# Optimization experiments

Hardware: AMD Instinct MI355X
Metric: run time of the kernel (lower is better)

Reference implementation:

```python
"""Hybrid decoder inference step: interleaved gated-DeltaNet / RWKV-7 token mixers,
each followed by a causal ConvFFN channel mixer, with 16 Hymba-style meta tokens.

Inputs
  x_prompt          (BATCH, SEQ, D_MODEL)
  x_sample          (DEC_BATCH, DEC_SEQ, D_MODEL)
  state_gdn_S       (N_GDN, DEC_BATCH, GDN_HEADS, GDN_DK, GDN_DV)   gated delta-rule state [k, v]
  state_gdn_conv    (N_GDN, DEC_BATCH, GDN_CONV-1, GDN_CONV_DIM)     last pre-conv q/k/v rows
  state_rwkv_S      (N_RWKV, DEC_BATCH, RWKV_HEADS, RWKV_N, RWKV_N)  wkv state [v, k]
  state_rwkv_shift  (N_RWKV, DEC_BATCH, D_MODEL)                     last normed mixer-input row
  state_ffn_conv    (DEPTH, DEC_BATCH, FFN_CONV-1, D_FF)             last gate-branch up-projected rows
  then the weights.
Output tuple
  (y_prompt (BATCH, SEQ, D_MODEL), y_sample (DEC_BATCH, DEC_SEQ, D_MODEL),
   gdn_S_p, gdn_conv_p, rwkv_S_p, rwkv_shift_p, ffn_conv_p,   prompt states, batch dim BATCH
   gdn_S_s, gdn_conv_s, rwkv_S_s, rwkv_shift_s, ffn_conv_s)   sample states, batch dim DEC_BATCH
  each state in the layout of the matching input (layer axis first).
"""
import math
import jax, jax.numpy as jnp
from jax import lax

D_MODEL = 1024
BATCH = 8
SEQ = 2048
DEPTH = 4
DEC_BATCH = 128
DEC_SEQ = 4

N_META = 16
N_MIXERS = 2
N_GDN = (DEPTH + 1) // 2
N_RWKV = DEPTH // 2
GDN_HEADS = 8
GDN_DK = 128
GDN_DV = 128
GDN_QK = GDN_HEADS * GDN_DK
GDN_V = GDN_HEADS * GDN_DV
GDN_CONV = 4
GDN_CONV_DIM = 2 * GDN_QK + GDN_V
GDN_IN = GDN_CONV_DIM + GDN_V + 2 * GDN_HEADS
GDN_CHUNK = 64
RWKV_N = 64
RWKV_HEADS = D_MODEL // RWKV_N
DECAY_LORA = 64
AAA_LORA = 64
MV_LORA = 32
GATE_LORA = 160
D_FF = 2816
FFN_CONV = 3
RMS_EPS = 1e-6
L2_EPS = 1e-6
GN_EPS = 64e-5


F32 = jnp.float32


def rmsnorm(x, g):
    xf = x.astype(F32)
    y = xf * lax.rsqrt(jnp.mean(xf * xf, axis=-1, keepdims=True) + RMS_EPS)
    return (y * g.astype(F32)).astype(x.dtype)


def l2norm(x):
    xf = x.astype(F32)
    return xf * lax.rsqrt(jnp.sum(xf * xf, axis=-1, keepdims=True) + L2_EPS)


def causal_dwconv(buf, x, w):
    width = w.shape[0]
    L = x.shape[1]
    xc = jnp.concatenate([buf.astype(x.dtype), x], axis=1)
    out = xc[:, 0:L] * w[0]
    for j in range(1, width):
        out = out + xc[:, j:j + L] * w[j]
    return out, xc[:, L:]


def gdn_segment(q, k, v, g, beta, S):
    B, L, H, _ = q.shape
    c = min(GDN_CHUNK, L)
    n = -(-L // c)
    pad = n * c - L

    def blocks(t):
        t = jnp.pad(t, [(0, 0), (0, pad)] + [(0, 0)] * (t.ndim - 2))
        t = t.reshape((B, n, c) + t.shape[2:])
        return jnp.moveaxis(t, (1, 3), (0, 2))

    q, k, v, g, beta = blocks(q), blocks(k), blocks(v), blocks(g), blocks(beta)
    G = jnp.cumsum(g, axis=-1)
    idx = jnp.arange(c)
    causal = idx[:, None] >= idx[None, :]
    strict = idx[:, None] > idx[None, :]
    decay_mat = jnp.exp(jnp.where(causal, G[..., :, None] - G[..., None, :], -jnp.inf))
    kb = k * beta[..., None]
    kk = jnp.einsum('nbhid,nbhjd->nbhij', kb, k) * decay_mat
    M = jnp.eye(c, dtype=F32) + jnp.where(strict, kk, 0.0)
    rhs = jnp.concatenate([v * beta[..., None], kb * jnp.exp(G)[..., None]], axis=-1)
    sol = lax.linalg.triangular_solve(M, rhs, left_side=True, lower=True, unit_diagonal=True)
    u, w = sol[..., :GDN_DV], sol[..., GDN_DV:]
    qk = jnp.einsum('nbhid,nbhjd->nbhij', q, k) * decay_mat

    def step(S, xs):
        q_c, k_c, u_c, w_c, G_c, qk_c = xs
        v_new = u_c - jnp.einsum('bhik,bhkv->bhiv', w_c, S)
        o = (jnp.einsum('bhik,bhkv->bhiv', q_c * jnp.exp(G_c)[..., None], S)
             + jnp.einsum('bhij,bhjv->bhiv', qk_c, v_new))
        g_last = G_c[..., -1]
        k_dec = k_c * jnp.exp(g_last[..., None] - G_c)[..., None]
        S = S * jnp.exp(g_last)[..., None, None] + jnp.einsum('bhik,bhiv->bhkv', k_dec, v_new)
        return S, o

    S, o = lax.scan(step, S, (q, k, u, w, G, qk))
    o = jnp.transpose(o, (1, 0, 3, 2, 4)).reshape(B, n * c, H, GDN_DV)[:, :L]
    return o, S


def gdn_mixer(h, conv_buf, S0, w_in, conv_w, A_log, dt_bias, norm_w, w_out, segments):
    B, L, _ = h.shape
    proj = jnp.einsum('bld,de->ble', h, w_in)
    qkv = proj[..., :GDN_CONV_DIM]
    z = proj[..., GDN_CONV_DIM:GDN_CONV_DIM + GDN_V]
    a = proj[..., GDN_CONV_DIM + GDN_V:GDN_CONV_DIM + GDN_V + GDN_HEADS].astype(F32)
    b = proj[..., GDN_CONV_DIM + GDN_V + GDN_HEADS:].astype(F32)
    qkv_c, new_buf = causal_dwconv(conv_buf, qkv, conv_w)
    qkv_c = jax.nn.silu(qkv_c)
    q = l2norm(qkv_c[..., :GDN_QK].reshape(B, L, GDN_HEADS, GDN_DK)) * (GDN_DK ** -0.5)
    k = l2norm(qkv_c[..., GDN_QK:2 * GDN_QK].reshape(B, L, GDN_HEADS, GDN_DK))
    v = qkv_c[..., 2 * GDN_QK:].reshape(B, L, GDN_HEADS, GDN_DV).astype(F32)
    g = -jnp.exp(A_log.astype(F32)) * jax.nn.softplus(a + dt_bias.astype(F32))
    beta = jax.nn.sigmoid(b)
    S = S0.astype(F32)
    outs = []
    start = 0
    for seg in segments:
        sl = slice(start, start + seg)
        o_seg, S = gdn_segment(q[:, sl], k[:, sl], v[:, sl], g[:, sl], beta[:, sl], S)
        outs.append(o_seg)
        start += seg
    o = jnp.concatenate(outs, axis=1) if len(outs) > 1 else outs[0]
    o = o * lax.rsqrt(jnp.mean(o * o, axis=-1, keepdims=True) + RMS_EPS) * norm_w.astype(F32)
    o = o * jax.nn.silu(z.reshape(B, L, GDN_HEADS, GDN_DV).astype(F32))
    y = jnp.einsum('ble,ed->bld', o.reshape(B, L, GDN_V).astype(h.dtype), w_out)
    return y, new_buf.astype(conv_buf.dtype), S.astype(S0.dtype)


def rwkv_step(S, xs):
    r_t, w_t, k_t, v_t, kk_t, a_t = xs
    sa = jnp.einsum('bhvk,bhk->bhv', S, kk_t)
    S = (S * w_t[:, :, None, :] - sa[..., None] * (kk_t * a_t)[:, :, None, :]
         + v_t[..., None] * k_t[:, :, None, :])
    y = jnp.einsum('bhvk,bhk->bhv', S, r_t)
    return S, y


def rwkv_mixer(h, shift, S0, v_first, vres, mix, wr, wk, wv, wo, w0, w1, w2, a0, a1, a2,
               g1, g2, k_k, k_a, r_k, ln_w, ln_b):
    B, L, D = h.shape
    prev = jnp.concatenate([shift[:, None].astype(h.dtype), h[:, :-1]], axis=1)
    xx = prev - h
    xr = h + xx * mix[0]
    xw = h + xx * mix[1]
    xk = h + xx * mix[2]
    xv = h + xx * mix[3]
    xa = h + xx * mix[4]
    xg = h + xx * mix[5]
    r = xr @ wr
    k = xk @ wk
    v = xv @ wv
    w_log = -jax.nn.softplus(-(w0 + jnp.tanh(xw @ w1) @ w2).astype(F32)) - 0.5
    decay = jnp.exp(-jnp.exp(w_log))
    if vres is None:
        v_first = v
    else:
        v0, v1, v2 = vres
        v = v + (v_first - v) * jax.nn.sigmoid(v0 + (xv @ v1) @ v2)
    a = jax.nn.sigmoid((a0 + (xa @ a1) @ a2).astype(F32))
    gate = jax.nn.sigmoid(xg @ g1) @ g2

    def heads(t):
        return t.reshape(B, L, RWKV_HEADS, RWKV_N).astype(F32)

    kk = l2norm(heads(k * k_k))
    kf = k.astype(F32) * (1.0 + (a - 1.0) * k_a.astype(F32))
    rh, kh, vh, ah, dh = heads(r), heads(kf), heads(v), heads(a), heads(decay)
    tm = lambda t: jnp.moveaxis(t, 1, 0)
    S, y = lax.scan(rwkv_step, S0.astype(F32), (tm(rh), tm(dh), tm(kh), tm(vh), tm(kk), tm(ah)))
    y = jnp.moveaxis(y, 0, 1)
    mu = jnp.mean(y, axis=-1, keepdims=True)
    var = jnp.mean(jnp.square(y - mu), axis=-1, keepdims=True)
    y = ((y - mu) * lax.rsqrt(var + GN_EPS)).reshape(B, L, D) * ln_w.astype(F32) + ln_b.astype(F32)
    bonus = jnp.sum(rh * kh * r_k.astype(F32), axis=-1, keepdims=True) * vh
    y = y + bonus.reshape(B, L, D)
    out = (y * gate.astype(F32)).astype(h.dtype) @ wo
    return out, h[:, -1].astype(shift.dtype), S.astype(S0.dtype), v_first


def conv_ffn(h, buf, w_up, conv_w, w_down):
    up2 = h @ w_up
    gt, up = up2[..., :D_FF], up2[..., D_FF:]
    gc, new_buf = causal_dwconv(buf, gt, conv_w)
    y = (jax.nn.silu(gc) * up) @ w_down
    return y, new_buf.astype(buf.dtype)


def trunk(x, gdn_S, gdn_conv, rwkv_S, rwkv_shift, ffn_conv, segments, p):
    gS, gC, rS, rSh, fC = [], [], [], [], []
    v_first = None
    for i in range(DEPTH):
        hn = rmsnorm(x, p['norm_mix'][i])
        j = i // N_MIXERS
        if i % N_MIXERS == 0:
            y, cb, S = gdn_mixer(hn, gdn_conv[j], gdn_S[j], p['gdn_w_in'][j], p['gdn_conv_w'][j],
                                 p['gdn_A_log'][j], p['gdn_dt_bias'][j], p['gdn_norm_w'][j],
                                 p['gdn_w_out'][j], segments)
            gS.append(S)
            gC.append(cb)
        else:
            vres = None if j == 0 else (p['rwkv_v0'][j - 1], p['rwkv_v1'][j - 1], p['rwkv_v2'][j - 1])
            y, sh, S, v_first = rwkv_mixer(
                hn, rwkv_shift[j], rwkv_S[j], v_first, vres, p['rwkv_mix'][j], p['rwkv_wr'][j],
                p['rwkv_wk'][j], p['rwkv_wv'][j], p['rwkv_wo'][j], p['rwkv_w0'][j], p['rwkv_w1'][j],
                p['rwkv_w2'][j], p['rwkv_a0'][j], p['rwkv_a1'][j], p['rwkv_a2'][j], p['rwkv_g1'][j],
                p['rwkv_g2'][j], p['rwkv_k_k'][j], p['rwkv_k_a'][j], p['rwkv_r_k'][j],
                p['rwkv_ln_w'][j], p['rwkv_ln_b'][j])
            rS.append(S)
            rSh.append(sh)
        x = x + y
        hn = rmsnorm(x, p['norm_ffn'][i])
        y, fb = conv_ffn(hn, ffn_conv[i], p['ffn_w_up'][i], p['ffn_conv_w'][i], p['ffn_w_down'][i])
        fC.append(fb)
        x = x + y
    x = rmsnorm(x, p['norm_final'])
    return x, jnp.stack(gS), jnp.stack(gC), jnp.stack(rS), jnp.stack(rSh), jnp.stack(fC)


def setup_inputs(seed: int = 0) -> dict:
    key = jax.random.key(seed)
    ks = iter(jax.random.split(key, 64))
    D = D_MODEL

    def nrm(shape, scale):
        return jax.random.normal(next(ks), shape, F32) * scale

    def gain(shape):
        return 1.0 + nrm(shape, 0.02)

    def unif(shape, lo, hi):
        return jax.random.uniform(next(ks), shape, F32, lo, hi)

    dt = jnp.exp(unif((N_GDN, GDN_HEADS), math.log(1e-3), math.log(1e-1)))
    gdn_dt_bias = dt + jnp.log(-jnp.expm1(-dt))
    return {
        'x_prompt': nrm((BATCH, SEQ, D), 1.0),
        'x_sample': nrm((DEC_BATCH, DEC_SEQ, D), 1.0),
        'state_gdn_S': nrm((N_GDN, DEC_BATCH, GDN_HEADS, GDN_DK, GDN_DV), 0.1),
        'state_gdn_conv': nrm((N_GDN, DEC_BATCH, GDN_CONV - 1, GDN_CONV_DIM), 1.0),
        'state_rwkv_S': nrm((N_RWKV, DEC_BATCH, RWKV_HEADS, RWKV_N, RWKV_N), 0.3),
        'state_rwkv_shift': nrm((N_RWKV, DEC_BATCH, D), 1.0),
        'state_ffn_conv': nrm((DEPTH, DEC_BATCH, FFN_CONV - 1, D_FF), 1.0),
        'meta_tokens': nrm((N_META, D), 1.0),
        'norm_mix': gain((DEPTH, D)),
        'norm_ffn': gain((DEPTH, D)),
        'norm_final': gain((D,)),
        'gdn_w_in': nrm((N_GDN, D, GDN_IN), D ** -0.5),
        'gdn_conv_w': nrm((N_GDN, GDN_CONV, GDN_CONV_DIM), GDN_CONV ** -0.5),
        'gdn_A_log': jnp.log(unif((N_GDN, GDN_HEADS), 1.0, 16.0)),
        'gdn_dt_bias': gdn_dt_bias,
        'gdn_norm_w': gain((N_GDN, GDN_DV)),
        'gdn_w_out': nrm((N_GDN, GDN_V, D), GDN_V ** -0.5),
        'rwkv_mix': unif((N_RWKV, 6, D), 0.0, 1.0),
        'rwkv_wr': nrm((N_RWKV, D, D), D ** -0.5),
        'rwkv_wk': nrm((N_RWKV, D, D), D ** -0.5),
        'rwkv_wv': nrm((N_RWKV, D, D), D ** -0.5),
        'rwkv_wo': nrm((N_RWKV, D, D), D ** -0.5),
        'rwkv_w0': unif((N_RWKV, D), -4.0, 0.0),
        'rwkv_w1': nrm((N_RWKV, D, DECAY_LORA), D ** -0.5),
        'rwkv_w2': nrm((N_RWKV, DECAY_LORA, D), 0.1 * DECAY_LORA ** -0.5),
        'rwkv_a0': nrm((N_RWKV, D), 0.1),
        'rwkv_a1': nrm((N_RWKV, D, AAA_LORA), D ** -0.5),
        'rwkv_a2': nrm((N_RWKV, AAA_LORA, D), 0.1 * AAA_LORA ** -0.5),
        'rwkv_g1': nrm((N_RWKV, D, GATE_LORA), D ** -0.5),
        'rwkv_g2': nrm((N_RWKV, GATE_LORA, D), GATE_LORA ** -0.5),
        'rwkv_k_k': 0.85 + nrm((N_RWKV, D), 0.02),
        'rwkv_k_a': gain((N_RWKV, D)),
        'rwkv_r_k': nrm((N_RWKV, RWKV_HEADS, RWKV_N), 0.1),
        'rwkv_ln_w': gain((N_RWKV, D)),
        'rwkv_ln_b': nrm((N_RWKV, D), 0.01),
        'rwkv_v0': nrm((N_RWKV - 1, D), 0.1),
        'rwkv_v1': nrm((N_RWKV - 1, D, MV_LORA), D ** -0.5),
        'rwkv_v2': nrm((N_RWKV - 1, MV_LORA, D), 0.1 * MV_LORA ** -0.5),
        'ffn_w_up': nrm((DEPTH, D, 2 * D_FF), D ** -0.5),
        'ffn_conv_w': nrm((DEPTH, FFN_CONV, D_FF), FFN_CONV ** -0.5),
        'ffn_w_down': nrm((DEPTH, D_FF, D), D_FF ** -0.5),
    }


def reference(x_prompt, x_sample, state_gdn_S, state_gdn_conv, state_rwkv_S, state_rwkv_shift,
              state_ffn_conv, meta_tokens, norm_mix, norm_ffn, norm_final, gdn_w_in, gdn_conv_w,
              gdn_A_log, gdn_dt_bias, gdn_norm_w, gdn_w_out, rwkv_mix, rwkv_wr, rwkv_wk, rwkv_wv,
              rwkv_wo, rwkv_w0, rwkv_w1, rwkv_w2, rwkv_a0, rwkv_a1, rwkv_a2, rwkv_g1, rwkv_g2,
              rwkv_k_k, rwkv_k_a, rwkv_r_k, rwkv_ln_w, rwkv_ln_b, rwkv_v0, rwkv_v1, rwkv_v2,
              ffn_w_up, ffn_conv_w, ffn_w_down):
    p = dict(norm_mix=norm_mix, norm_ffn=norm_ffn, norm_final=norm_final, gdn_w_in=gdn_w_in,
             gdn_conv_w=gdn_conv_w, gdn_A_log=gdn_A_log, gdn_dt_bias=gdn_dt_bias,
             gdn_norm_w=gdn_norm_w, gdn_w_out=gdn_w_out, rwkv_mix=rwkv_mix, rwkv_wr=rwkv_wr,
             rwkv_wk=rwkv_wk, rwkv_wv=rwkv_wv, rwkv_wo=rwkv_wo, rwkv_w0=rwkv_w0, rwkv_w1=rwkv_w1,
             rwkv_w2=rwkv_w2, rwkv_a0=rwkv_a0, rwkv_a1=rwkv_a1, rwkv_a2=rwkv_a2, rwkv_g1=rwkv_g1,
             rwkv_g2=rwkv_g2, rwkv_k_k=rwkv_k_k, rwkv_k_a=rwkv_k_a, rwkv_r_k=rwkv_r_k,
             rwkv_ln_w=rwkv_ln_w, rwkv_ln_b=rwkv_ln_b, rwkv_v0=rwkv_v0, rwkv_v1=rwkv_v1,
             rwkv_v2=rwkv_v2, ffn_w_up=ffn_w_up, ffn_conv_w=ffn_conv_w, ffn_w_down=ffn_w_down)
    B = x_prompt.shape[0]
    dt = x_prompt.dtype
    meta = jnp.broadcast_to(meta_tokens.astype(dt)[None], (B, N_META, D_MODEL))
    xp = jnp.concatenate([meta, x_prompt], axis=1)
    Lp = xp.shape[1]
    z_gS = jnp.zeros((N_GDN, B, GDN_HEADS, GDN_DK, GDN_DV), dt)
    z_gC = jnp.zeros((N_GDN, B, GDN_CONV - 1, GDN_CONV_DIM), dt)
    z_rS = jnp.zeros((N_RWKV, B, RWKV_HEADS, RWKV_N, RWKV_N), dt)
    z_rSh = jnp.zeros((N_RWKV, B, D_MODEL), dt)
    z_fC = jnp.zeros((DEPTH, B, FFN_CONV - 1, D_FF), dt)
    yp, gS_p, gC_p, rS_p, rSh_p, fC_p = trunk(xp, z_gS, z_gC, z_rS, z_rSh, z_fC,
                                               [N_META, Lp - N_META], p)
    y_prompt = yp[:, N_META:]
    y_sample, gS_s, gC_s, rS_s, rSh_s, fC_s = trunk(x_sample, state_gdn_S, state_gdn_conv,
                                                     state_rwkv_S, state_rwkv_shift,
                                                     state_ffn_conv, [x_sample.shape[1]], p)
    return (y_prompt, y_sample, gS_p, gC_p, rS_p, rSh_p, fC_p, gS_s, gC_s, rS_s, rSh_s, fC_s)
```

## Files before the change

### kernel.hip

```cpp
#include <hip/hip_runtime.h>
#include <hip/hip_cooperative_groups.h>
#include <cstdio>
#include <cstring>
#include <cstdint>
namespace cg = cooperative_groups;

#ifndef MULTI_LAUNCH
#define MULTI_LAUNCH 0
#endif

typedef unsigned short bf16_t;
typedef short bf16x8 __attribute__((ext_vector_type(8)));
typedef float f32x4 __attribute__((ext_vector_type(4)));
typedef float f32x2 __attribute__((ext_vector_type(2)));
typedef unsigned u32x4 __attribute__((ext_vector_type(4)));
typedef unsigned u32x2 __attribute__((ext_vector_type(2)));

constexpr int D = 1024;
constexpr int LP = 2064;
constexpr int TP = 8 * LP;
constexpr int TS = 512;
constexpr int T = TP + TS;
constexpr int MPAD = 17152;
constexpr int NSEQ = 136;
constexpr int DFF = 2816;
constexpr int NTH = 512;
constexpr int GIN_LD = 4096;
constexpr int GIN_NP = 4352;
constexpr int R1_N = 3840;
constexpr int NCHUNK = 33;
constexpr int CH_BYTES = 73728;
constexpr int SMEM_BYTES = 131072 + 1024 + 4096;

enum { PH_PREP = 0, PH_NORM_MIX, PH_GDN_IN, PH_GDN_PREP, PH_GDN_SCAN, PH_GDN_OUT, PH_NORM_FFN, PH_FFN_UP, PH_FFN_DOWN,
       PH_RWKV_IN, PH_RWKV_LORA, PH_RWKV_SCAN, PH_RWKV_POST, PH_RWKV_OUT, PH_FINAL, PH_FFN_ACT };
constexpr int NPHASES = 35;

struct TJob { const float* src; bf16_t* dst; const float* scale; int K, N, Kd, Nd, ld, smode; };
constexpr int MAXJOBS = 56;

struct Params {
    const float *x_prompt, *x_sample, *st_gS, *st_gC, *st_rS, *st_rSh, *st_fC, *meta;
    const float *norm_mix, *norm_ffn, *norm_final;
    const float *gdn_conv_w, *gdn_A_log, *gdn_dt_bias, *gdn_norm_w;
    const float *rwkv_mix, *rwkv_w0, *rwkv_a0, *rwkv_k_k, *rwkv_k_a, *rwkv_r_k, *rwkv_ln_w, *rwkv_ln_b, *rwkv_v0;
    const float *ffn_conv_w;
    float *y_prompt, *y_sample, *gS_p, *gC_p, *rS_p, *rSh_p, *fC_p, *gS_s, *gC_s, *rS_s, *rSh_s, *fC_s;
    bf16_t *w_in_t, *w_out_t, *rwkv1_t, *l1t, *w2t, *a2t, *g2t, *v2t, *wo_t, *up_t, *down_t;
    float* X; bf16_t* HN; bf16_t* SHIFT; bf16_t* RA; char* RB; float* AB; bf16_t* VFIRST; float* GL;
    unsigned* bar;
    int njobs; int pad0; int pad1; int pad2;
    TJob jobs[MAXJOBS];
};

typedef const __attribute__((address_space(4))) Params CParams;

__device__ __forceinline__ void lds_barrier() { asm volatile("s_waitcnt lgkmcnt(0)" ::: "memory"); __builtin_amdgcn_s_barrier(); asm volatile("" ::: "memory"); }
__device__ __forceinline__ int otid() { int t = threadIdx.x; asm volatile("" : "+v"(t)); return t; }
__device__ __forceinline__ int obid() { int t = blockIdx.x; asm volatile("" : "+s"(t)); return t; }
__device__ __forceinline__ int ogrid() { int t = gridDim.x; asm volatile("" : "+s"(t)); return t; }
__device__ __forceinline__ float bf2f(unsigned h) { return __uint_as_float(h << 16); }
typedef __bf16 bf16x2_t __attribute__((ext_vector_type(2)));
__device__ __forceinline__ unsigned pack2(float lo, float hi) { const f32x2 v = {lo, hi}; return __builtin_bit_cast(unsigned, __builtin_convertvector(v, bf16x2_t)); }
__device__ __forceinline__ unsigned f2bf(float f) { return pack2(f, 0.f) & 0xffffu; }
__device__ __forceinline__ float lo16(unsigned u) { return __uint_as_float(u << 16); }
__device__ __forceinline__ float hi16(unsigned u) { return __uint_as_float(u & 0xffff0000u); }
__device__ __forceinline__ float sigmoidf_(float x) { return __builtin_amdgcn_rcpf(1.f + __expf(-x)); }
__device__ __forceinline__ float siluf_(float x) { return x * __builtin_amdgcn_rcpf(1.f + __expf(-x)); }
__device__ __forceinline__ float tanhf_(float x) { return 2.f * __builtin_amdgcn_rcpf(1.f + __expf(-2.f * x)) - 1.f; }
__device__ __forceinline__ float softplusf_(float x) { return fmaxf(x, 0.f) + __logf(1.f + __expf(-fabsf(x))); }
__device__ __forceinline__ float wave_sum(float v) {
#pragma unroll
    for (int o = 1; o < 64; o <<= 1) v += __shfl_xor(v, o);
    return v;
}
template <int CTRL> __device__ __forceinline__ float dpp_add(float x) {
    int v = __builtin_amdgcn_update_dpp(0, __float_as_int(x), CTRL, 0xf, 0xf, true);
    return x + __int_as_float(v);
}
__device__ __forceinline__ float row16_sum(float x) {
    x = dpp_add<0xB1>(x);
    x = dpp_add<0x4E>(x);
    x = dpp_add<0x141>(x);
    x = dpp_add<0x140>(x);
    return x;
}
__device__ __forceinline__ void tokdec(int m, int& seq, int& t, int& L) {
    if (m < TP) { seq = m / LP; t = m - seq * LP; L = LP; }
    else { int s = m - TP; seq = 8 + (s >> 2); t = s & 3; L = 4; }
}
__device__ __forceinline__ int gdn_ph(int q) { return q == 0 ? PH_NORM_MIX : q == 1 ? PH_GDN_IN : q == 2 ? PH_GDN_PREP : q == 3 ? PH_GDN_SCAN : q == 4 ? PH_GDN_OUT : q == 5 ? PH_NORM_FFN : q == 6 ? PH_FFN_UP : PH_FFN_DOWN; }
__device__ __forceinline__ int rwkv_ph(int q) { return q == 0 ? PH_NORM_MIX : q == 1 ? PH_RWKV_IN : q == 2 ? PH_RWKV_LORA : q == 3 ? PH_RWKV_SCAN : q == 4 ? PH_RWKV_POST : q == 5 ? PH_RWKV_OUT : q == 6 ? PH_NORM_FFN : q == 7 ? PH_FFN_UP : PH_FFN_DOWN; }
__device__ __forceinline__ void phase_info(int ph, int& type, int& layer) {
    if (ph == 0) { type = PH_PREP; layer = 0; return; }
    if (ph == NPHASES - 1) { type = PH_FINAL; layer = 0; return; }
    int q = ph - 1;
    if (q < 7) { layer = 0; type = gdn_ph(q + 1); return; } q -= 7;
    if (q < 9) { layer = 1; type = rwkv_ph(q); return; } q -= 9;
    if (q < 8) { layer = 2; type = gdn_ph(q); return; } q -= 8;
    layer = 3; type = rwkv_ph(q);
}

#define XB_TMO      128
#define XB_XCNT(j)  (256  + 64 * (j))
#define XB_XSUB(j)  (1280 + 64 * (j))
#define XB_XGEN(j)  (2304 + 64 * (j))
#define XB_TOP      3328
#define XB_TOPGEN   3392
#define XCD_BAR_WORDS 3456
#define XB_SPIN_CAP (1u << 22)
#define LAS __attribute__((address_space(3)))
__device__ __forceinline__ unsigned xb_ld(unsigned* p)              { return __hip_atomic_load(p, __ATOMIC_RELAXED, __HIP_MEMORY_SCOPE_AGENT); }
__device__ __forceinline__ unsigned xb_add(unsigned* p, unsigned v) { return __hip_atomic_fetch_add(p, v, __ATOMIC_RELAXED, __HIP_MEMORY_SCOPE_AGENT); }
__device__ __forceinline__ unsigned xb_xcc_id() { return (unsigned)__builtin_amdgcn_s_getreg((3 << 11) | 20) & 0xFu; }
#define XB_SPIN(cond, bar) do { unsigned _sp = 0; while (cond) { __builtin_amdgcn_s_sleep(1); \
    if ((++_sp & 255u) == 0u) { if (xb_ld(&(bar)[XB_TMO])) break; if (_sp > XB_SPIN_CAP) { atomicAdd(&(bar)[XB_TMO], 1u); break; } } } } while (0)
struct XcdBarrier { unsigned* bar; unsigned x; volatile LAS unsigned* st; };
__device__ __forceinline__ XcdBarrier xcd_barrier_post(unsigned* bar, volatile LAS unsigned* st) {
    XcdBarrier b; b.bar = bar; b.x = xb_xcc_id(); b.st = st;
    if (threadIdx.x == 0) (void)xb_add(&bar[XB_XCNT(b.x)], 1u);
    return b;
}
__device__ __forceinline__ void xcd_barrier_complete(unsigned* bar, unsigned x, unsigned& nloc, unsigned& nx) {
    const unsigned G = gridDim.x * gridDim.y * gridDim.z;
    unsigned sum, cnt, mine, sp = 0u;
    for (;;) {
        sum = 0u; cnt = 0u; mine = 0u;
#pragma unroll
        for (unsigned j = 0; j < 16; ++j) { const unsigned c = xb_ld(&bar[XB_XCNT(j)]); sum += c; cnt += (c > 0u) ? 1u : 0u; mine = (j == x) ? c : mine; }
        if (sum == G) break;
        __builtin_amdgcn_s_sleep(1);
        if ((++sp & 255u) == 0u) { if (xb_ld(&bar[XB_TMO])) break; if (sp > XB_SPIN_CAP) { atomicAdd(&bar[XB_TMO], 1u); break; } }
    }
    nloc = mine > 0u ? mine : 1u; nx = cnt > 0u ? cnt : 1u;
}
__device__ __forceinline__ void xcd_barrier(const XcdBarrier& b) {
    asm volatile("s_waitcnt vmcnt(0)" ::: "memory");
    __syncthreads();
    if (threadIdx.x == 0) {
        unsigned* bar = b.bar;
        __builtin_amdgcn_s_waitcnt(0);
        unsigned nloc = b.st[0], nx = b.st[1];
        if (nloc == 0u) { xcd_barrier_complete(bar, b.x, nloc, nx); b.st[0] = nloc; b.st[1] = nx; }
        const unsigned old = xb_add(&bar[XB_XSUB(b.x)], 1u);
        const unsigned gen = old / nloc;
        if (old + 1u == (gen + 1u) * nloc) {
            __builtin_amdgcn_fence(__ATOMIC_RELEASE, "agent");
            asm volatile("s_waitcnt vmcnt(0)" ::: "memory");
            const unsigned og = xb_add(&bar[XB_TOP], 1u);
            const unsigned tg = og / nx;
            if (og + 1u == (tg + 1u) * nx) xb_add(&bar[XB_TOPGEN], 1u);
            else XB_SPIN(xb_ld(&bar[XB_TOPGEN]) == tg, bar);
            __builtin_amdgcn_fence(__ATOMIC_ACQUIRE, "agent");
            xb_add(&bar[XB_XGEN(b.x)], 1u);
            asm volatile("s_waitcnt vmcnt(0)" ::: "memory");
        } else {
            XB_SPIN(xb_ld(&bar[XB_XGEN(b.x)]) == gen, bar);
            __builtin_amdgcn_fence(__ATOMIC_ACQUIRE, "agent");
            asm volatile("s_waitcnt vmcnt(0)" ::: "memory");
        }
    }
    __syncthreads();
}

__device__ __forceinline__ void prep_phase(CParams& p, char* smem, int j0, int j1, int widx, int nworkers) {
    const int tid = otid(), lane = tid & 63, wave = tid >> 6;
    float* scr = (float*)(smem + wave * 8704);
    const int gw = widx * 8 + wave, NGW = nworkers * 8;
    int total = 0;
    for (int j = j0; j < j1; ++j) total += (p.jobs[j].Kd >> 6) * (p.jobs[j].Nd >> 5);
    for (int it = gw; it < total; it += NGW) {
        int r = it, j = j0;
        for (;; ++j) { const int c = (p.jobs[j].Kd >> 6) * (p.jobs[j].Nd >> 5); if (r < c) break; r -= c; }
        TJob jb; jb.src = p.jobs[j].src; jb.dst = p.jobs[j].dst; jb.scale = p.jobs[j].scale; jb.K = p.jobs[j].K; jb.N = p.jobs[j].N; jb.Kd = p.jobs[j].Kd; jb.Nd = p.jobs[j].Nd; jb.ld = p.jobs[j].ld; jb.smode = p.jobs[j].smode;
        const int nblk = jb.Nd >> 5, kb = r / nblk, nb = r - kb * nblk, k0 = kb * 64, n0 = nb * 32;
        {
            const int n4 = (lane & 7) * 4, kr = lane >> 3;
            f32x4 v[8];
            const bool vec_ok = ((jb.N & 3) == 0) && (n0 + n4 + 3 < jb.N);
#pragma unroll
            for (int i = 0; i < 8; ++i) {
                const int kk = i * 8 + kr;
                v[i] = (f32x4){0.f, 0.f, 0.f, 0.f};
                if (k0 + kk < jb.K) {
                    const float* sp = jb.src + (size_t)(k0 + kk) * jb.N + n0 + n4;
                    if (vec_ok) v[i] = *(const f32x4*)sp;
                    else {
#pragma unroll
                        for (int e = 0; e < 4; ++e) if (n0 + n4 + e < jb.N) v[i][e] = sp[e];
                    }
                    if (jb.smode) { const float sc = jb.scale[k0 + kk]; v[i] = v[i] * (jb.smode == 1 ? 1.f - sc : sc); }
                }
            }
#pragma unroll
            for (int i = 0; i < 8; ++i) {
                const int kk = i * 8 + kr;
#pragma unroll
                for (int e = 0; e < 4; ++e) scr[kk * 33 + n4 + e] = v[i][e];
            }
        }
        __builtin_amdgcn_s_waitcnt(0xc07f);
        asm volatile("" ::: "memory");
        const int c = lane & 7;
#pragma unroll
        for (int jj = 0; jj < 4; ++jj) {
            const int nn = (lane >> 3) + 8 * jj;
            const float* s = scr + (8 * c) * 33 + nn;
            u32x4 o;
            o.x = pack2(s[0], s[33]); o.y = pack2(s[66], s[99]); o.z = pack2(s[132], s[165]); o.w = pack2(s[198], s[231]);
            *(u32x4*)(jb.dst + (size_t)(n0 + nn) * jb.ld + k0 + 8 * c) = o;
        }
        __builtin_amdgcn_s_waitcnt(0xc07f);
        asm volatile("" ::: "memory");
    }
}

__device__ __forceinline__ const float* xsrc_row(CParams& p, int m) {
    int seq, t, L; tokdec(m, seq, t, L);
    if (m < TP) return t < 16 ? p.meta + (size_t)t * D : p.x_prompt + ((size_t)seq * 2048 + (t - 16)) * D;
    return p.x_sample + (size_t)(m - TP) * D;
}
__device__ __forceinline__ void norm_phase(CParams& p, int layer, int mode) {
    const int tid = otid(), lane = tid & 63, wave = tid >> 6;
    const int gw = obid() * 8 + wave, NGW = ogrid() * 8;
    const float* g = mode == 0 ? p.norm_mix + layer * D : (mode == 1 ? p.norm_ffn + layer * D : p.norm_final);
    const bool first = (mode == 0 && layer == 0);
    const bool rw = (mode == 0 && (layer & 1));
    const int j = layer >> 1;
    f32x4 gv[4];
#pragma unroll
    for (int q = 0; q < 4; ++q) gv[q] = *(const f32x4*)(g + q * 256 + lane * 4);
    const int nrows = (mode == 2) ? T : MPAD + (rw ? NSEQ : 0);
    f32x4 nv[4];
    if (gw < T) { const float* s0 = first ? xsrc_row(p, gw) : p.X + (size_t)gw * D;
#pragma unroll
        for (int q = 0; q < 4; ++q) nv[q] = *(const f32x4*)(s0 + q * 256 + lane * 4); }
    for (int m = gw; m < nrows; m += NGW) {
        if (m >= MPAD) {
            const int seq = m - MPAD;
            bf16_t* o = p.SHIFT + (size_t)seq * D;
#pragma unroll
            for (int q = 0; q < 4; ++q) {
                f32x4 v = {0.f, 0.f, 0.f, 0.f};
                if (seq >= 8) v = *(const f32x4*)(p.st_rSh + ((size_t)j * 128 + (seq - 8)) * D + q * 256 + lane * 4);
                u32x2 w; w.x = pack2(v.x, v.y); w.y = pack2(v.z, v.w);
                *(u32x2*)(o + q * 256 + lane * 4) = w;
            }
            continue;
        }
        if (m >= T) {
            u32x2 z; z.x = 0; z.y = 0;
#pragma unroll
            for (int q = 0; q < 4; ++q) *(u32x2*)(p.HN + (size_t)m * D + q * 256 + lane * 4) = z;
            if (first) { f32x4 zz = {0.f, 0.f, 0.f, 0.f};
#pragma unroll
                for (int q = 0; q < 4; ++q) *(f32x4*)(p.X + (size_t)m * D + q * 256 + lane * 4) = zz; }
            continue;
        }
        f32x4 v[4]; float ss = 0.f;
#pragma unroll
        for (int q = 0; q < 4; ++q) { v[q] = nv[q]; ss += v[q].x * v[q].x + v[q].y * v[q].y + v[q].z * v[q].z + v[q].w * v[q].w; }
        if (m + NGW < T) { const float* s1 = first ? xsrc_row(p, m + NGW) : p.X + (size_t)(m + NGW) * D;
#pragma unroll
            for (int q = 0; q < 4; ++q) nv[q] = *(const f32x4*)(s1 + q * 256 + lane * 4); }
        ss = wave_sum(ss);
        const float rstd = rsqrtf(ss * (1.f / D) + 1e-6f);
        if (first) {
#pragma unroll
            for (int q = 0; q < 4; ++q) *(f32x4*)(p.X + (size_t)m * D + q * 256 + lane * 4) = v[q];
        }
        int seq, t, L; tokdec(m, seq, t, L);
#pragma unroll
        for (int q = 0; q < 4; ++q) v[q] = v[q] * rstd * gv[q];
        if (mode == 2) {
            float* o = nullptr;
            if (m < TP) { if (t >= 16) o = p.y_prompt + ((size_t)seq * 2048 + (t - 16)) * D; }
            else o = p.y_sample + (size_t)(m - TP) * D;
            if (o) {
#pragma unroll
                for (int q = 0; q < 4; ++q) *(f32x4*)(o + q * 256 + lane * 4) = v[q];
            }
            continue;
        }
#pragma unroll
        for (int q = 0; q < 4; ++q) { u32x2 w; w.x = pack2(v[q].x, v[q].y); w.y = pack2(v[q].z, v[q].w); *(u32x2*)(p.HN + (size_t)m * D + q * 256 + lane * 4) = w; }
        if (rw && t == L - 1) {
            float* o = (seq < 8) ? p.rSh_p + ((size_t)j * 8 + seq) * D : p.rSh_s + ((size_t)j * 128 + (seq - 8)) * D;
#pragma unroll
            for (int q = 0; q < 4; ++q) *(f32x4*)(o + q * 256 + lane * 4) = v[q];
        }
    }
}

constexpr int A_STAGE = 32768, B_STAGE = 16384;
__device__ __forceinline__ int lds_off(int r, int c) {
    const int st = (r >> 4) * 2 + (c >> 5), rr = r & 15, cc = c & 31, ob = rr * 64 + cc * 2;
    return st * 1024 + (ob ^ (((ob >> 9) & 1) << 5));
}
struct ALoadPlain {
    const bf16_t* p[4]; u32x4 r[4]; int lo[4];
    __device__ __forceinline__ void init(int tid, const bf16_t* A, int lda, int m0, int mmax) {
        const int row = tid >> 3, kc = tid & 7;
#pragma unroll
        for (int i = 0; i < 4; ++i) { int m = m0 + row + 64 * i; m = m < 0 ? 0 : (m > mmax ? mmax : m); p[i] = A + (size_t)m * lda + kc * 8; lo[i] = lds_off(row + 64 * i, kc * 8); }
    }
    __device__ __forceinline__ void issue(int kt) {
#pragma unroll
        for (int i = 0; i < 4; ++i) r[i] = *(const u32x4*)(p[i] + kt * 64);
    }
    __device__ __forceinline__ void commit(char* As) {
#pragma unroll
        for (int i = 0; i < 4; ++i) *(u32x4*)(As + lo[i]) = r[i];
    }
};
struct ALoadMix {
    const bf16_t* ph[4]; const bf16_t* pp[4]; const float* pm; u32x4 rh[4], rp[4]; f32x4 m0, m1; int lo[4];
    __device__ __forceinline__ void init(int tid, CParams& p, const float* mixv, int mbase) {
        const int row = tid >> 3, kc = tid & 7;
#pragma unroll
        for (int i = 0; i < 4; ++i) {
            int m = mbase + row + 64 * i; if (m > MPAD - 1) m = MPAD - 1;
            ph[i] = p.HN + (size_t)m * D + kc * 8; lo[i] = lds_off(row + 64 * i, kc * 8);
            if (m < T) { int seq, t, L; tokdec(m, seq, t, L); pp[i] = (t == 0) ? p.SHIFT + (size_t)seq * D + kc * 8 : ph[i] - D; }
            else pp[i] = ph[i];
        }
        pm = mixv + kc * 8;
    }
    __device__ __forceinline__ void issue(int kt) {
#pragma unroll
        for (int i = 0; i < 4; ++i) { rh[i] = *(const u32x4*)(ph[i] + kt * 64); rp[i] = *(const u32x4*)(pp[i] + kt * 64); }
        m0 = *(const f32x4*)(pm + kt * 64); m1 = *(const f32x4*)(pm + kt * 64 + 4);
    }
    __device__ __forceinline__ void commit(char* As) {
#pragma unroll
        for (int i = 0; i < 4; ++i) {
            u32x4 o;
#pragma unroll
            for (int q = 0; q < 4; ++q) {
                const unsigned hh = rh[i][q], pv = rp[i][q];
                const float h0 = lo16(hh), h1 = hi16(hh), p0 = lo16(pv), p1 = hi16(pv);
                const float ma = q < 2 ? m0[2 * q] : m1[2 * q - 4], mb = q < 2 ? m0[2 * q + 1] : m1[2 * q - 3];
                o[q] = pack2(h0 + (p0 - h0) * ma, h1 + (p1 - h1) * mb);
            }
            *(u32x4*)(As + lo[i]) = o;
        }
    }
};
struct BLoad {
    const bf16_t* p[2]; u32x4 r[2]; int lo[2];
    __device__ __forceinline__ void init(int tid, const bf16_t* B0, const bf16_t* B1, int ldb) {
        const int row = tid >> 3, kc = tid & 7;
        p[0] = B0 + (size_t)row * ldb + kc * 8;
        p[1] = B1 + (size_t)row * ldb + kc * 8;
        lo[0] = lds_off(row, kc * 8); lo[1] = lds_off(row + 64, kc * 8);
    }
    __device__ __forceinline__ void issue(int kt) { r[0] = *(const u32x4*)(p[0] + kt * 64); r[1] = *(const u32x4*)(p[1] + kt * 64); }
    __device__ __forceinline__ void commit(char* Bs) {
        *(u32x4*)(Bs + lo[0]) = r[0];
        *(u32x4*)(Bs + lo[1]) = r[1];
    }
};
template <bool PAIRED, class AL>
__device__ __forceinline__ void gemm_mainloop(int tid, char* smem, AL& al, BLoad& bl, int nkt, f32x4 (&acc)[4][4]) {
    const int lane = tid & 63, wid = tid >> 6, wr = wid >> 1, wc = wid & 1, fr = lane & 15, fq = lane >> 4;
#pragma unroll
    for (int a = 0; a < 4; ++a)
#pragma unroll
        for (int b = 0; b < 4; ++b) acc[a][b] = (f32x4){0.f, 0.f, 0.f, 0.f};
    char* As = smem; char* Bs = smem + 2 * A_STAGE;
    al.issue(0); bl.issue(0);
    al.commit(As); bl.commit(Bs);
    lds_barrier();
    for (int kt = 0; kt < nkt; ++kt) {
        const int cur = kt & 1;
        if (kt + 1 < nkt) { al.issue(kt + 1); bl.issue(kt + 1); }
        const char* Ac = As + cur * A_STAGE; const char* Bc = Bs + cur * B_STAGE;
#pragma unroll
        for (int ks = 0; ks < 2; ++ks) {
            bf16x8 af[4], bfr[4];
#pragma unroll
            for (int mf = 0; mf < 4; ++mf) af[mf] = *(const bf16x8*)(Ac + lds_off(wr * 64 + mf * 16 + fr, ks * 32 + fq * 8));
#pragma unroll
            for (int nf = 0; nf < 4; ++nf) {
                const int br = PAIRED ? ((nf >> 1) * 64 + wc * 32 + (nf & 1) * 16) : (wc * 64 + nf * 16);
                bfr[nf] = *(const bf16x8*)(Bc + lds_off(br + fr, ks * 32 + fq * 8));
            }
#pragma unroll
            for (int mf = 0; mf < 4; ++mf)
#pragma unroll
                for (int nf = 0; nf < 4; ++nf) acc[mf][nf] = __builtin_amdgcn_mfma_f32_16x16x32_bf16(bfr[nf], af[mf], acc[mf][nf], 0, 0, 0);
        }
        if (kt + 1 < nkt) { al.commit(As + (cur ^ 1) * A_STAGE); bl.commit(Bs + (cur ^ 1) * B_STAGE); }
        lds_barrier();
    }
}

namespace pg8 {
constexpr int BM = 256, BK = 64, HALF = 128, HTB = HALF * BK * 2, NXCD = 8, WGM = 8;
__device__ __forceinline__ void stage_rc(int b, int& R, int& C) { const int st = b / 1024, sb = b % 1024, swz = sb ^ (((sb >> 9) & 1) << 5); R = (st >> 1) * 16 + swz / 64; C = (st & 1) * 32 + (swz % 64) / 2; }
struct Unit { int pm, pn; };
struct Gemm { const bf16_t* A; const bf16_t* Bt; int lda, K, nM, nN; const bf16_t* A2; int ksplit; size_t agstride; int npg; int brows_tile, brows_half; int arows_tile, arow0; int perm; };
struct StaticOrder {
    int nM, nN, nwg, G, c;
    __device__ __forceinline__ void init(int nM_, int nN_, int G_, int c_) { nM = nM_; nN = nN_; nwg = nM * nN; G = G_; c = c_; }
    __device__ __forceinline__ bool next(int i, Unit& u) const {
        const int L = i * G + c; if (L >= nwg) return false;
        int wgid = L; { const int q = nwg / NXCD, r = nwg % NXCD, xcd = wgid % NXCD, off = wgid / NXCD; wgid = (xcd < r ? xcd * (q + 1) : r * (q + 1) + (xcd - r) * q) + off; }
        const int nig = WGM * nN, gid = wgid / nig, fm = gid * WGM, gsz = (nM - fm) < WGM ? (nM - fm) : WGM;
        u.pm = fm + ((wgid % nig) % gsz); u.pn = (wgid % nig) / gsz; return true;
    }
};
template <class Epi>
__device__ __forceinline__ void gemm_phase(int tid, char* smem, const Gemm g, int G, int c, const Epi& E) {
    LAS unsigned char* lds = (LAS unsigned char*)smem;
    const int wid = __builtin_amdgcn_readfirstlane(tid >> 6), lane = tid & 63, wr = wid >> 2, wc = wid & 3, fr = lane & 15, fq = lane >> 4;
    const int K = g.K, nt = K / BK;
    StaticOrder S; S.init(g.nM, g.nN, G, c);
    unsigned voffA[2], voffB[2];
#pragma unroll
    for (int i = 0; i < 2; ++i) { int R, C; stage_rc(tid * 16 + i * 8192, R, C); voffA[i] = (unsigned)(R * g.lda + C) * 2u;
        const int rho = R & 31, Rb = g.perm ? ((R & ~31) + 8 * ((rho & 15) >> 2) + 4 * (rho >> 4) + (rho & 3)) : R;
        voffB[i] = (unsigned)(Rb * K + C) * 2u; }
    const size_t kstep = (size_t)(BK * 2);
    const size_t hstepA = (size_t)HALF * g.lda * 2, hstepB = (size_t)g.brows_half * K * 2;
    const size_t tstepA = (size_t)g.arows_tile * g.lda * 2, tstepB = (size_t)g.brows_tile * K * 2;
    const ptrdiff_t a0off = (ptrdiff_t)g.arow0 * g.lda * 2;
    const unsigned ldsw = (unsigned)wid * 1024u;
    const int aoff = lds_off(wr * 64 + fr, fq * 8), boff = lds_off(wc * 32 + fr, fq * 8);
#define PG8_SA(b, h) (((b) * 2 + (h)) * HTB)
#define PG8_SB(b, h) ((4 + (b) * 2 + (h)) * HTB)
#define PG8_STAGE(bufoff, gbase, voff) do { _Pragma("unroll") for (int _i = 0; _i < 2; ++_i) \
        __builtin_amdgcn_global_load_lds((const unsigned*)((const char*)(gbase) + (voff)[_i]), (LAS unsigned*)(lds + (bufoff) + ldsw + _i * 8192), 16, 0, 0); } while (0)
#define PG8_LDA(dst, b, h) do { _Pragma("unroll") for (int m = 0; m < 4; ++m) _Pragma("unroll") for (int k = 0; k < 2; ++k) dst[m][k] = *(const LAS bf16x8*)(lds + PG8_SA(b, h) + aoff + m * 2048 + k * 1024); } while (0)
#define PG8_LDB(dst, b, h) do { _Pragma("unroll") for (int n = 0; n < 2; ++n) _Pragma("unroll") for (int k = 0; k < 2; ++k) dst[n][k] = *(const LAS bf16x8*)(lds + PG8_SB(b, h) + boff + n * 2048 + k * 1024); } while (0)
#define PG8_MMA(ai, bj, At, Bt) do { __builtin_amdgcn_s_setprio(1); _Pragma("unroll") for (int m = 0; m < 4; ++m) _Pragma("unroll") for (int n = 0; n < 2; ++n) _Pragma("unroll") for (int k = 0; k < 2; ++k) \
        acc[ai][bj][m][n] = __builtin_amdgcn_mfma_f32_16x16x32_bf16(Bt[n][k], At[m][k], acc[ai][bj][m][n], 0, 0, 0); __builtin_amdgcn_s_setprio(0); } while (0)
#define PG8_WAIT_V(n) asm volatile("s_waitcnt vmcnt(" #n ")" ::: "memory")
#define PG8_WAIT_L(n) asm volatile("s_waitcnt lgkmcnt(" #n ")" ::: "memory")
#define PG8_BAR __builtin_amdgcn_s_barrier()
#define PG8_SCHED __builtin_amdgcn_sched_barrier(0)
    Unit cur, nxt; int ui = 0;
    if (!S.next(0, cur)) return;
    f32x4 acc[2][2][4][2];
#pragma unroll
    for (int a = 0; a < 2; ++a)
#pragma unroll
        for (int b = 0; b < 2; ++b)
#pragma unroll
            for (int m = 0; m < 4; ++m)
#pragma unroll
                for (int n = 0; n < 2; ++n) acc[a][b][m][n] = (f32x4){0.f, 0.f, 0.f, 0.f};
    bf16x8 At[4][2], B0[2][2], B1[2][2];
    const int ksplit = g.ksplit;
    const char* cA = (const char*)g.A + (size_t)(cur.pn / g.npg) * g.agstride * 2 + (size_t)cur.pm * tstepA + a0off; const char* cA2 = (const char*)g.A2 + (size_t)cur.pm * tstepA - (size_t)ksplit * kstep;
    const char* cB = (const char*)g.Bt + (size_t)cur.pn * tstepB;
    PG8_STAGE(PG8_SB(0, 0), cB, voffB); PG8_STAGE(PG8_SB(0, 1), cB + hstepB, voffB); PG8_STAGE(PG8_SA(0, 0), cA, voffA); PG8_STAGE(PG8_SA(0, 1), cA + hstepA, voffA);
    if (wr == 1) PG8_BAR;
    PG8_WAIT_V(2); PG8_BAR;
    PG8_STAGE(PG8_SB(1, 0), cB + kstep, voffB); PG8_STAGE(PG8_SA(1, 0), cA + kstep, voffA); PG8_STAGE(PG8_SB(1, 1), cB + hstepB + kstep, voffB);
    PG8_WAIT_V(6); PG8_BAR;
    for (;;) {
        const bool has_next = S.next(ui + 1, nxt);
        const char* nA = has_next ? (const char*)g.A + (size_t)(nxt.pn / g.npg) * g.agstride * 2 + (size_t)nxt.pm * tstepA + a0off : cA; const char* nA2 = has_next ? (const char*)g.A2 + (size_t)nxt.pm * tstepA - (size_t)ksplit * kstep : cA2;
        const char* nB = has_next ? (const char*)g.Bt + (size_t)nxt.pn * tstepB : cB;
        for (int t = 0; t < nt; t += 2) {
            const bool last = (t == nt - 2);
            const char* a1 = ((t + 1 < ksplit) ? cA : cA2) + (size_t)(t + 1) * kstep;
            const char* a2 = last ? nA : ((t + 2 < ksplit) ? cA : cA2) + (size_t)(t + 2) * kstep; const char* b2 = last ? nB : cB + (size_t)(t + 2) * kstep;
            const char* a3 = last ? nA + kstep : ((t + 3 < ksplit) ? cA : cA2) + (size_t)(t + 3) * kstep; const char* b3 = b2 + kstep;
            PG8_LDB(B0, 0, 0); PG8_LDB(B1, 0, 1); PG8_SCHED; PG8_LDA(At, 0, 0); PG8_STAGE(PG8_SA(1, 1), a1 + hstepA, voffA);
            PG8_WAIT_V(8); PG8_WAIT_L(0); PG8_BAR; PG8_MMA(0, 0, At, B0); PG8_MMA(0, 1, At, B1); PG8_BAR; PG8_SCHED;
            PG8_LDA(At, 0, 1); PG8_STAGE(PG8_SB(0, 0), b2, voffB); PG8_STAGE(PG8_SB(0, 1), b2 + hstepB, voffB); PG8_STAGE(PG8_SA(0, 0), a2, voffA);
            PG8_WAIT_V(8); PG8_WAIT_L(0); PG8_BAR; PG8_MMA(1, 0, At, B0); PG8_MMA(1, 1, At, B1); PG8_BAR; PG8_SCHED;
            PG8_LDB(B0, 1, 0); PG8_LDB(B1, 1, 1); PG8_SCHED; PG8_LDA(At, 1, 0); PG8_STAGE(PG8_SA(0, 1), a2 + hstepA, voffA);
            PG8_WAIT_V(8); PG8_WAIT_L(0); PG8_BAR; PG8_MMA(0, 0, At, B0); PG8_MMA(0, 1, At, B1); PG8_BAR; PG8_SCHED;
            PG8_LDA(At, 1, 1); PG8_STAGE(PG8_SB(1, 0), b3, voffB); PG8_STAGE(PG8_SB(1, 1), b3 + hstepB, voffB); PG8_STAGE(PG8_SA(1, 0), a3, voffA);
            PG8_WAIT_V(8); PG8_WAIT_L(0); PG8_BAR; PG8_MMA(1, 0, At, B0); PG8_MMA(1, 1, At, B1); PG8_BAR; PG8_SCHED;
        }
        if (wr == 0) PG8_BAR;
        E(acc, cur, wr, wc, fr, fq);
        if (!has_next) break;
#pragma unroll
        for (int a = 0; a < 2; ++a)
#pragma unroll
            for (int b = 0; b < 2; ++b)
#pragma unroll
                for (int m = 0; m < 4; ++m)
#pragma unroll
                    for (int n = 0; n < 2; ++n) acc[a][b][m][n] = (f32x4){0.f, 0.f, 0.f, 0.f};
        cur = nxt; cA = nA; cA2 = nA2; cB = nB; ++ui;
        if (wr == 1) PG8_BAR;
    }
    PG8_WAIT_V(0);
    PG8_BAR;
#undef PG8_SA
#undef PG8_SB
#undef PG8_STAGE
#undef PG8_LDA
#undef PG8_LDB
#undef PG8_MMA
#undef PG8_WAIT_V
#undef PG8_WAIT_L
#undef PG8_BAR
#undef PG8_SCHED
}
struct EpiRes {
    float* X;
    __device__ __forceinline__ void operator()(const f32x4 (&acc)[2][2][4][2], const Unit& u, int wr, int wc, int fr, int fq) const {
        const int row0 = u.pm * BM + wr * 64 + fr, col0 = u.pn * BM + wc * 32 + 4 * fq;
#pragma unroll
        for (int ai = 0; ai < 2; ++ai) {
            f32x4 xv[4][2][2];
#pragma unroll
            for (int m = 0; m < 4; ++m) { const float* rowp = X + (size_t)(row0 + ai * HALF + m * 16) * D + col0;
#pragma unroll
                for (int bj = 0; bj < 2; ++bj)
#pragma unroll
                    for (int n = 0; n < 2; ++n) xv[m][bj][n] = *(const f32x4*)(rowp + bj * HALF + n * 16); }
#pragma unroll
            for (int m = 0; m < 4; ++m) { float* rowp = X + (size_t)(row0 + ai * HALF + m * 16) * D + col0;
#pragma unroll
                for (int bj = 0; bj < 2; ++bj)
#pragma unroll
                    for (int n = 0; n < 2; ++n) *(f32x4*)(rowp + bj * HALF + n * 16) = xv[m][bj][n] + acc[ai][bj][m][n]; }
        }
    }
};
struct EpiBf16 {
    bf16_t* O; int ldc; int ncol; float* AB;
    __device__ __forceinline__ void operator()(const f32x4 (&acc)[2][2][4][2], const Unit& u, int wr, int wc, int fr, int fq) const {
        const int row0 = u.pm * BM + wr * 64 + fr, col0 = u.pn * BM + wc * 32 + 8 * fq;
#pragma unroll
        for (int ai = 0; ai < 2; ++ai)
#pragma unroll
            for (int m = 0; m < 4; ++m) { const size_t row = (size_t)(row0 + ai * HALF + m * 16);
#pragma unroll
                for (int bj = 0; bj < 2; ++bj) {
                    const int col = col0 + bj * HALF; const f32x4 v0 = acc[ai][bj][m][0], v1 = acc[ai][bj][m][1];
                    if (col < ncol) { u32x4 w; w.x = pack2(v0[0], v0[1]); w.y = pack2(v0[2], v0[3]); w.z = pack2(v1[0], v1[1]); w.w = pack2(v1[2], v1[3]); *(u32x4*)(O + row * ldc + col) = w; }
                    else if (AB && col < ncol + 16) { *(f32x4*)(AB + row * 16 + (col - ncol)) = v0; *(f32x4*)(AB + row * 16 + (col - ncol) + 4) = v1; }
                } }
    }
};
struct EpiRwkv1 {
    bf16_t* C1; bf16_t* VF; int colbase; int lora; int rowbase;
    __device__ __forceinline__ void operator()(const f32x4 (&acc)[2][2][4][2], const Unit& u, int wr, int wc, int fr, int fq) const {
        const int row0 = rowbase + u.pm * BM + wr * 64 + fr, col0 = u.pn * BM + wc * 32 + 8 * fq;
#pragma unroll
        for (int ai = 0; ai < 2; ++ai)
#pragma unroll
            for (int m = 0; m < 4; ++m) { const size_t row = (size_t)(row0 + ai * HALF + m * 16);
#pragma unroll
                for (int bj = 0; bj < 2; ++bj) {
                    const int col = col0 + bj * HALF; f32x4 v0 = acc[ai][bj][m][0], v1 = acc[ai][bj][m][1];
                    if (lora) {
                        if (col < 128) {
#pragma unroll
                            for (int e = 0; e < 4; ++e) { v0[e] = tanhf_(v0[e]); v1[e] = tanhf_(v1[e]); } }
                        else if (col >= 256 && col < 512) {
#pragma unroll
                            for (int e = 0; e < 4; ++e) { v0[e] = sigmoidf_(v0[e]); v1[e] = sigmoidf_(v1[e]); } }
                    }
                    u32x4 w; w.x = pack2(v0[0], v0[1]); w.y = pack2(v0[2], v0[3]); w.z = pack2(v1[0], v1[1]); w.w = pack2(v1[2], v1[3]);
                    *(u32x4*)(C1 + row * R1_N + colbase + col) = w;
                    if (VF && col >= 2048) *(u32x4*)(VF + row * D + (col - 2048)) = w;
                } }
    }
};
template <int CTRL> __device__ __forceinline__ float dpp_shift(float oldv, float src) {
    return __int_as_float(__builtin_amdgcn_update_dpp(__float_as_int(oldv), __float_as_int(src), CTRL, 0xf, 0xf, false));
}
template <int CTRL> __device__ __forceinline__ float dpp_rot(float src) {
    return __int_as_float(__builtin_amdgcn_update_dpp(0, __float_as_int(src), CTRL, 0xf, 0xf, true));
}
struct EpiFfn {
    bf16_t* H; const float* cw; const float* stfc; float* fc_p; float* fc_s; int layer; float* xg;
    __device__ __forceinline__ void operator()(const f32x4 (&acc)[2][2][4][2], const Unit& u, int wr, int wc, int fr, int fq) const {
        if (fr >= 14) {
#pragma unroll
            for (int ai = 0; ai < 2; ++ai)
#pragma unroll
                for (int n = 0; n < 2; ++n) *(f32x4*)(xg + (((((ai * 2 + wr) * 4 + wc) * 2 + n) * 4 + fq) * 2 + (fr - 14)) * 4) = acc[ai][0][3][n];
        }
        asm volatile("s_waitcnt lgkmcnt(0)" ::: "memory");
        __builtin_amdgcn_s_barrier();
        asm volatile("" ::: "memory");
        const int mfirst = 254 * u.pm - 2, ff0 = 128 * u.pn + 32 * wc + 8 * fq;
        f32x4 cw0[2], cw1[2], cw2[2];
#pragma unroll
        for (int n = 0; n < 2; ++n) { cw0[n] = *(const f32x4*)(cw + ff0 + 4 * n); cw1[n] = *(const f32x4*)(cw + DFF + ff0 + 4 * n); cw2[n] = *(const f32x4*)(cw + 2 * DFF + ff0 + 4 * n); }
#pragma unroll
        for (int ai = 0; ai < 2; ++ai) {
#pragma unroll
            for (int m = 0; m < 4; ++m) {
                const int r = 128 * ai + 64 * wr + 16 * m + fr, mg = mfirst + r;
                int seq, t, L; tokdec(mg < 0 ? 0 : mg, seq, t, L);
                const bool live = (r >= 2) && (mg < T);
                u32x2 hw[2];
#pragma unroll
                for (int n = 0; n < 2; ++n) {
                    const int ff = ff0 + 4 * n;
                    const f32x4 g0 = acc[ai][0][m][n], up = acc[ai][1][m][n];
                    f32x4 pf;
                    if (m > 0) pf = acc[ai][0][m - 1][n];
                    else {
                        const int sai = (wr == 1) ? ai : 0, swr = (wr == 1) ? 0 : 1;
                        pf = (f32x4){0.f, 0.f, 0.f, 0.f};
                        if (fr >= 14 && (wr == 1 || ai == 1)) pf = *(const f32x4*)(xg + (((((sai * 2 + swr) * 4 + wc) * 2 + n) * 4 + fq) * 2 + (fr - 14)) * 4);
                    }
                    f32x4 g1, g2;
#pragma unroll
                    for (int e = 0; e < 4; ++e) {
                        g1[e] = dpp_shift<0x111>(dpp_rot<0x121>(pf[e]), g0[e]);
                        g2[e] = dpp_shift<0x112>(dpp_rot<0x122>(pf[e]), g0[e]);
                    }
                    if (live) {
                        if (t < 2) {
                            f32x4 b0 = {0.f, 0.f, 0.f, 0.f}, b1 = b0;
                            if (seq >= 8) { const float* sb = stfc + (((size_t)layer * 128 + (seq - 8)) * 2) * DFF + ff; b0 = *(const f32x4*)sb; b1 = *(const f32x4*)(sb + DFF); }
                            if (t == 0) { g1 = b1; g2 = b0; } else g2 = b1;
                        }
                        const f32x4 cv = cw0[n] * g2 + cw1[n] * g1 + cw2[n] * g0;
                        hw[n].x = pack2(siluf_(cv[0]) * up[0], siluf_(cv[1]) * up[1]); hw[n].y = pack2(siluf_(cv[2]) * up[2], siluf_(cv[3]) * up[3]);
                        if (t >= L - 2) {
                            float* od = (seq < 8) ? fc_p + (((size_t)layer * 8 + seq) * 2 + (t - (L - 2))) * DFF + ff : fc_s + (((size_t)layer * 128 + (seq - 8)) * 2 + (t - (L - 2))) * DFF + ff;
                            *(f32x4*)od = g0;
                        }
                    }
                }
                if (live) { u32x4 w; w.x = hw[0].x; w.y = hw[0].y; w.z = hw[1].x; w.w = hw[1].y; *(u32x4*)(H + (size_t)mg * DFF + ff0) = w; }
            }
        }
    }
};
}

__device__ __forceinline__ void gdn_in_phase(CParams& p, int j, char* smem) {
    const int tid = otid();
    pg8::Gemm g; g.A = p.HN; g.Bt = p.w_in_t + (size_t)j * GIN_NP * D; g.lda = D; g.K = D; g.nM = MPAD / 256; g.nN = GIN_NP / 256; g.A2 = g.A; g.ksplit = 1 << 20; g.agstride = 0; g.npg = 1 << 20; g.brows_tile = 256; g.brows_half = 128; g.arows_tile = 256; g.arow0 = 0; g.perm = 0;
    g.perm = 1;
    pg8::EpiBf16 E; E.O = p.RA; E.ldc = GIN_LD; E.ncol = GIN_LD; E.AB = p.AB;
    pg8::gemm_phase(tid, smem, g, ogrid(), obid(), E);
}
constexpr int RES_MAIN_TILES = 64, RES_ROW0 = RES_MAIN_TILES * 256;
__device__ __forceinline__ void res_gemm_phase(CParams& p, const bf16_t* A, int K, const bf16_t* Bt, char* smem, int rep = 0) {
    const int tid = otid(), lane = tid & 63, wid = tid >> 6, fr = lane & 15, fq = lane >> 4;
    float* X = rep ? (float*)p.RA : p.X;
    pg8::Gemm g; g.A = A; g.Bt = Bt; g.lda = K; g.K = K; g.nM = RES_MAIN_TILES; g.nN = D / 256; g.A2 = g.A; g.ksplit = 1 << 20; g.agstride = 0; g.npg = 1 << 20; g.brows_tile = 256; g.brows_half = 128; g.arows_tile = 256; g.arow0 = 0; g.perm = 0;
    pg8::EpiRes E; E.X = X;
    pg8::gemm_phase(tid, smem, g, ogrid(), obid(), E);
    float* red = (float*)smem;
    const int ksteps = K / 256;
    for (int st = obid(); st < 256; st += ogrid()) {
        const int rb = st >> 5, cb = st & 31;
        const bf16_t* ap = A + (size_t)(RES_ROW0 + rb * 80 + fr) * K + wid * (K / 8) + fq * 8;
        const bf16_t* bp = Bt + (size_t)(cb * 32 + fr) * K + wid * (K / 8) + fq * 8;
        f32x4 acc[5][2];
#pragma unroll
        for (int mf = 0; mf < 5; ++mf) { acc[mf][0] = (f32x4){0.f, 0.f, 0.f, 0.f}; acc[mf][1] = acc[mf][0]; }
        bf16x8 af[4][5], bf[4][2];
#pragma unroll
        for (int sl = 0; sl < 4; ++sl) {
            if (sl < ksteps) {
#pragma unroll
                for (int mf = 0; mf < 5; ++mf) af[sl][mf] = *(const bf16x8*)(ap + (size_t)(mf * 16) * K + sl * 32);
#pragma unroll
                for (int nf = 0; nf < 2; ++nf) bf[sl][nf] = *(const bf16x8*)(bp + (size_t)(nf * 16) * K + sl * 32);
            }
        }
        for (int ks0 = 0; ks0 < ksteps; ks0 += 4) {
#pragma unroll
            for (int sl = 0; sl < 4; ++sl) {
                const int ks = ks0 + sl;
                if (ks < ksteps) {
#pragma unroll
                    for (int mf = 0; mf < 5; ++mf)
#pragma unroll
                        for (int nf = 0; nf < 2; ++nf) acc[mf][nf] = __builtin_amdgcn_mfma_f32_16x16x32_bf16(bf[sl][nf], af[sl][mf], acc[mf][nf], 0, 0, 0);
                    if (ks + 4 < ksteps) {
#pragma unroll
                        for (int mf = 0; mf < 5; ++mf) af[sl][mf] = *(const bf16x8*)(ap + (size_t)(mf * 16) * K + (ks + 4) * 32);
#pragma unroll
                        for (int nf = 0; nf < 2; ++nf) bf[sl][nf] = *(const bf16x8*)(bp + (size_t)(nf * 16) * K + (ks + 4) * 32);
                    }
                }
            }
        }
        float xv[5];
#pragma unroll
        for (int q = 0; q < 5; ++q) { const int o = tid + q * NTH; xv[q] = X[(size_t)(RES_ROW0 + rb * 80 + (o >> 5)) * D + cb * 32 + (o & 31)]; }
#pragma unroll
        for (int mf = 0; mf < 5; ++mf)
#pragma unroll
            for (int nf = 0; nf < 2; ++nf) *(f32x4*)(red + (wid * 80 + mf * 16 + fr) * 32 + nf * 16 + 4 * fq) = acc[mf][nf];
        lds_barrier();
#pragma unroll
        for (int q = 0; q < 5; ++q) {
            const int o = tid + q * NTH, row = o >> 5, col = o & 31;
            float sum = xv[q];
#pragma unroll
            for (int w = 0; w < 8; ++w) sum += red[(w * 80 + row) * 32 + col];
            X[(size_t)(RES_ROW0 + rb * 80 + row) * D + cb * 32 + col] = sum;
        }
        lds_barrier();
    }
}
__device__ __forceinline__ void ffn_up_phase(CParams& p, int layer, char* smem) {
    const int tid = otid();
    pg8::Gemm g; g.A = p.HN; g.Bt = p.up_t + (size_t)layer * (2 * DFF) * D; g.lda = D; g.K = D; g.nM = 68; g.nN = DFF / 128;
    g.A2 = g.A; g.ksplit = 1 << 20; g.agstride = 0; g.npg = 1 << 20; g.brows_tile = 128; g.brows_half = DFF; g.arows_tile = 254; g.arow0 = -2; g.perm = 1;
    pg8::EpiFfn E; E.H = p.RA; E.cw = p.ffn_conv_w + (size_t)layer * 3 * DFF; E.stfc = p.st_fC; E.fc_p = p.fC_p; E.fc_s = p.fC_s; E.layer = layer;
    E.xg = (float*)(smem + 131072 + 1024);
    pg8::gemm_phase(tid, smem, g, ogrid(), obid(), E);
}
constexpr size_t H_OFF = 0;
__device__ __forceinline__ void ffn_act_phase(CParams& p, int layer) {
    const int tid = otid();
    const bf16_t* GU = p.RA; bf16_t* H = p.RA + H_OFF;
    const float* cw = p.ffn_conv_w + (size_t)layer * 3 * DFF;
    constexpr int NCK = DFF / 8, RB = 16, NRB = T / RB;
    for (int idx = obid() * NTH + tid; idx < NRB * NCK; idx += ogrid() * NTH) {
        const int rb = idx / NCK, ck = idx - rb * NCK, ff = ck * 8, mstart = rb * RB;
        float w0[8], w1[8], w2[8], g1[8], g2[8];
#pragma unroll
        for (int q = 0; q < 2; ++q) {
            const f32x4 a0 = *(const f32x4*)(cw + ff + 4 * q), a1 = *(const f32x4*)(cw + DFF + ff + 4 * q), a2 = *(const f32x4*)(cw + 2 * DFF + ff + 4 * q);
#pragma unroll
            for (int e = 0; e < 4; ++e) { w0[4 * q + e] = a0[e]; w1[4 * q + e] = a1[e]; w2[4 * q + e] = a2[e]; }
        }
        {
            const int ma = mstart >= 1 ? mstart - 1 : 0, mb = mstart >= 2 ? mstart - 2 : 0;
            const u32x4 r1 = *(const u32x4*)(GU + (size_t)ma * 2 * DFF + ff), r2 = *(const u32x4*)(GU + (size_t)mb * 2 * DFF + ff);
#pragma unroll
            for (int q = 0; q < 4; ++q) { g1[2 * q] = lo16(r1[q]); g1[2 * q + 1] = hi16(r1[q]); g2[2 * q] = lo16(r2[q]); g2[2 * q + 1] = hi16(r2[q]); }
        }
#pragma unroll 1
        for (int i0 = 0; i0 < RB; i0 += 4) {
            u32x4 g0rr[4], uprr[4];
#pragma unroll
            for (int ii = 0; ii < 4; ++ii) {
                const int m = mstart + i0 + ii;
                g0rr[ii] = *(const u32x4*)(GU + (size_t)m * 2 * DFF + ff); uprr[ii] = *(const u32x4*)(GU + (size_t)m * 2 * DFF + DFF + ff);
            }
#pragma unroll
        for (int ii = 0; ii < 4; ++ii) {
            const int m = mstart + i0 + ii;
            int seq, t, L; tokdec(m, seq, t, L);
            const u32x4 g0r = g0rr[ii], upr = uprr[ii];
            float g0[8], up[8];
#pragma unroll
            for (int q = 0; q < 4; ++q) { g0[2 * q] = lo16(g0r[q]); g0[2 * q + 1] = hi16(g0r[q]); up[2 * q] = lo16(upr[q]); up[2 * q + 1] = hi16(upr[q]); }
            if (t < 2) {
                f32x4 b0a = {0.f, 0.f, 0.f, 0.f}, b0b = b0a, b1a = b0a, b1b = b0a;
                if (seq >= 8) {
                    const float* sb = p.st_fC + (((size_t)layer * 128 + (seq - 8)) * 2) * DFF + ff;
                    b0a = *(const f32x4*)sb; b0b = *(const f32x4*)(sb + 4); b1a = *(const f32x4*)(sb + DFF); b1b = *(const f32x4*)(sb + DFF + 4);
                }
#pragma unroll
                for (int e = 0; e < 8; ++e) {
                    const float s0 = e < 4 ? b0a[e] : b0b[e - 4], s1 = e < 4 ? b1a[e] : b1b[e - 4];
                    if (t == 0) { g1[e] = s1; g2[e] = s0; } else { g2[e] = s1; }
                }
            }
            u32x4 o;
#pragma unroll
            for (int q = 0; q < 4; ++q) {
                const int e0 = 2 * q, e1 = 2 * q + 1;
                const float c0 = w0[e0] * g2[e0] + w1[e0] * g1[e0] + w2[e0] * g0[e0], c1 = w0[e1] * g2[e1] + w1[e1] * g1[e1] + w2[e1] * g0[e1];
                o[q] = pack2(siluf_(c0) * up[e0], siluf_(c1) * up[e1]);
            }
            *(u32x4*)(H + (size_t)m * DFF + ff) = o;
            if (t >= L - 2) {
                float* od = (seq < 8) ? p.fC_p + (((size_t)layer * 8 + seq) * 2 + (t - (L - 2))) * DFF + ff
                                      : p.fC_s + (((size_t)layer * 128 + (seq - 8)) * 2 + (t - (L - 2))) * DFF + ff;
                *(f32x4*)od = (f32x4){g0[0], g0[1], g0[2], g0[3]}; *(f32x4*)(od + 4) = (f32x4){g0[4], g0[5], g0[6], g0[7]};
            }
#pragma unroll
            for (int e = 0; e < 8; ++e) { g2[e] = g1[e]; g1[e] = g0[e]; }
        }
        }
    }
}

__device__ __forceinline__ void rwkv_norm_phase(CParams& p, int layer) {
    const int tid = otid(), lane = tid & 63, wave = tid >> 6;
    const int gw = obid() * 8 + wave, NGW = ogrid() * 8;
    const int j = layer >> 1;
    const float* g = p.norm_mix + layer * D;
    const float* mx = p.rwkv_mix + (size_t)j * 6 * D;
    bf16_t* XR = (bf16_t*)p.RB; bf16_t* XK = XR + (size_t)MPAD * D; bf16_t* XV = XK + (size_t)MPAD * D; bf16_t* PV = XV + (size_t)MPAD * D;
    f32x4 gv[4], mr[4], mk[4], mv[4];
#pragma unroll
    for (int q = 0; q < 4; ++q) {
        gv[q] = *(const f32x4*)(g + q * 256 + lane * 4);
        mr[q] = *(const f32x4*)(mx + 0 * D + q * 256 + lane * 4); mk[q] = *(const f32x4*)(mx + 2 * D + q * 256 + lane * 4); mv[q] = *(const f32x4*)(mx + 3 * D + q * 256 + lane * 4);
    }
    f32x4 nv[4], np_[4];
    auto load_rows = [&](int m) {
        int seq, t, L; tokdec(m, seq, t, L);
        const float* s0 = p.X + (size_t)m * D;
        const float* s1 = (t > 0) ? s0 - D : (seq >= 8 ? p.st_rSh + ((size_t)j * 128 + (seq - 8)) * D : nullptr);
#pragma unroll
        for (int q = 0; q < 4; ++q) { nv[q] = *(const f32x4*)(s0 + q * 256 + lane * 4); np_[q] = s1 ? *(const f32x4*)(s1 + q * 256 + lane * 4) : (f32x4){0.f, 0.f, 0.f, 0.f}; }
    };
    if (gw < T) load_rows(gw);
    for (int m = gw; m < MPAD; m += NGW) {
        if (m >= T) {
            u32x2 z; z.x = 0; z.y = 0;
#pragma unroll
            for (int q = 0; q < 4; ++q) { const size_t o = (size_t)m * D + q * 256 + lane * 4; *(u32x2*)(p.HN + o) = z; *(u32x2*)(XR + o) = z; *(u32x2*)(XK + o) = z; *(u32x2*)(XV + o) = z; *(u32x2*)(PV + o) = z; }
            continue;
        }
        int seq, t, L; tokdec(m, seq, t, L);
        f32x4 v[4], pv[4]; float ss = 0.f, sp = 0.f;
#pragma unroll
        for (int q = 0; q < 4; ++q) { v[q] = nv[q]; pv[q] = np_[q]; ss += v[q].x * v[q].x + v[q].y * v[q].y + v[q].z * v[q].z + v[q].w * v[q].w; sp += pv[q].x * pv[q].x + pv[q].y * pv[q].y + pv[q].z * pv[q].z + pv[q].w * pv[q].w; }
        if (m + NGW < T) load_rows(m + NGW);
        ss = wave_sum(ss); sp = wave_sum(sp);
        const float rstd = rsqrtf(ss * (1.f / D) + 1e-6f);
        const float rstp = (t > 0) ? rsqrtf(sp * (1.f / D) + 1e-6f) : 0.f;
#pragma unroll
        for (int q = 0; q < 4; ++q) {
            const f32x4 h = v[q] * rstd * gv[q];
            const f32x4 pr = (t > 0) ? pv[q] * rstp * gv[q] : pv[q];
            const f32x4 dd = pr - h;
            const f32x4 xr = h + dd * mr[q], xk = h + dd * mk[q], xv = h + dd * mv[q];
            const size_t o = (size_t)m * D + q * 256 + lane * 4;
            u32x2 w;
            w.x = pack2(h.x, h.y); w.y = pack2(h.z, h.w); *(u32x2*)(p.HN + o) = w;
            w.x = pack2(pr.x, pr.y); w.y = pack2(pr.z, pr.w); *(u32x2*)(PV + o) = w;
            w.x = pack2(xr.x, xr.y); w.y = pack2(xr.z, xr.w); *(u32x2*)(XR + o) = w;
            w.x = pack2(xk.x, xk.y); w.y = pack2(xk.z, xk.w); *(u32x2*)(XK + o) = w;
            w.x = pack2(xv.x, xv.y); w.y = pack2(xv.z, xv.w); *(u32x2*)(XV + o) = w;
            if (t == L - 1) {
                float* od = (seq < 8) ? p.rSh_p + ((size_t)j * 8 + seq) * D : p.rSh_s + ((size_t)j * 128 + (seq - 8)) * D;
                *(f32x4*)(od + q * 256 + lane * 4) = h;
            }
        }
    }
}
__device__ __forceinline__ void rwkv_in_phase(CParams& p, int j, char* smem) {
    const int tid = otid(), G = ogrid(), bid = obid();
    constexpr int NLORA = (MPAD / 256) * 3;
    const bool split = G > NLORA + 36;
    {
        pg8::Gemm g; g.A = (const bf16_t*)p.RB; g.Bt = p.rwkv1_t + (size_t)j * 3072 * D; g.lda = D; g.K = D; g.nM = split ? 64 : MPAD / 256; g.nN = 12;
        g.A2 = g.A; g.ksplit = 1 << 20; g.agstride = (size_t)MPAD * D; g.npg = 4; g.brows_tile = 256; g.brows_half = 128; g.arows_tile = 256; g.arow0 = 0; g.perm = 0;
        g.perm = 1;
        pg8::EpiRwkv1 E; E.C1 = p.RA; E.VF = (j == 0) ? p.VFIRST : nullptr; E.colbase = 0; E.lora = 0; E.rowbase = 0;
        pg8::gemm_phase(tid, smem, g, G, bid, E);
    }
    if (!split || bid < NLORA) {
        pg8::Gemm g; g.A = p.HN; g.Bt = p.l1t + (size_t)j * 768 * 2048; g.lda = D; g.K = 2048; g.nM = MPAD / 256; g.nN = 3;
        g.A2 = (const bf16_t*)(p.RB + 3 * (size_t)MPAD * D * 2); g.ksplit = 16; g.agstride = 0; g.npg = 1 << 20; g.brows_tile = 256; g.brows_half = 128; g.arows_tile = 256; g.arow0 = 0; g.perm = 0;
        g.perm = 1;
        pg8::EpiRwkv1 E; E.C1 = p.RA; E.VF = nullptr; E.colbase = 3072; E.lora = 1; E.rowbase = 0;
        pg8::gemm_phase(tid, smem, g, G, bid, E);
    } else {
        pg8::Gemm g; g.A = (const bf16_t*)p.RB; g.Bt = p.rwkv1_t + (size_t)j * 3072 * D; g.lda = D; g.K = D; g.nM = 3; g.nN = 12;
        g.A2 = g.A; g.ksplit = 1 << 20; g.agstride = (size_t)MPAD * D; g.npg = 4; g.brows_tile = 256; g.brows_half = 128; g.arows_tile = 256; g.arow0 = 64 * 256; g.perm = 0;
        g.perm = 1;
        pg8::EpiRwkv1 E; E.C1 = p.RA; E.VF = (j == 0) ? p.VFIRST : nullptr; E.colbase = 0; E.lora = 0; E.rowbase = 64 * 256;
        pg8::gemm_phase(tid, smem, g, G - NLORA, bid - NLORA, E);
    }
}
__device__ __forceinline__ void rwkv_lora_phase(CParams& p, int j, char* smem) {
    const int tid = otid(), lane = tid & 63, wid = tid >> 6, wr = wid >> 1, wc = wid & 1, fr = lane & 15, fq = lane >> 4;
    const int nMt = MPAD / 256, nNt = 8, ngrp = (j == 0) ? 3 : 4, total = nMt * nNt * ngrp, G = ogrid();
    const bf16_t* C1 = p.RA;
    char* As = smem; char* Bs = smem + 2 * A_STAGE;
    ALoadPlain al; BLoad bl;
    auto setup = [&](int u, int& grp, int& m0, int& n0, int& nkt) {
        grp = u / (nMt * nNt); const int r = u - grp * nMt * nNt, nt = r / nMt, mt = r - nt * nMt; m0 = mt * 256; n0 = nt * 128;
        const int acol = grp == 0 ? 3072 : grp == 1 ? 3200 : grp == 2 ? 3328 : 3584;
        const int K = grp == 2 ? 192 : 64; nkt = K / 64;
        const bf16_t* Bt = grp == 0 ? p.w2t + (size_t)j * D * 64 : grp == 1 ? p.a2t + (size_t)j * D * 64 : grp == 2 ? p.g2t + (size_t)j * D * 192 : p.v2t;
        al.init(tid, C1 + acol, R1_N, m0, MPAD - 1);
        bl.init(tid, Bt + (size_t)n0 * K, Bt + (size_t)(n0 + 64) * K, K);
    };
    int u = obid(), st = 0;
    int grp = 0, m0 = 0, n0 = 0, nkt = 1;
    if (u < total) { setup(u, grp, m0, n0, nkt); al.issue(0); bl.issue(0); }
    for (; u < total; u += G) {
        const int cgrp = grp, cm0 = m0, cn0 = n0, cnkt = nkt;
        f32x4 acc[4][4];
#pragma unroll
        for (int a = 0; a < 4; ++a)
#pragma unroll
            for (int b = 0; b < 4; ++b) acc[a][b] = (f32x4){0.f, 0.f, 0.f, 0.f};
        for (int kt = 0; kt < cnkt; ++kt) {
            al.commit(As + st * A_STAGE); bl.commit(Bs + st * B_STAGE);
            lds_barrier();
            if (kt + 1 < cnkt) { al.issue(kt + 1); bl.issue(kt + 1); }
            else if (u + G < total) { setup(u + G, grp, m0, n0, nkt); al.issue(0); bl.issue(0); }
            const char* Ac = As + st * A_STAGE; const char* Bc = Bs + st * B_STAGE;
#pragma unroll
            for (int ks = 0; ks < 2; ++ks) {
                bf16x8 af[4], bfr[4];
#pragma unroll
                for (int mf = 0; mf < 4; ++mf) af[mf] = *(const bf16x8*)(Ac + lds_off(wr * 64 + mf * 16 + fr, ks * 32 + fq * 8));
#pragma unroll
                for (int nf = 0; nf < 4; ++nf) bfr[nf] = *(const bf16x8*)(Bc + lds_off(wc * 64 + nf * 16 + fr, ks * 32 + fq * 8));
#pragma unroll
                for (int mf = 0; mf < 4; ++mf)
#pragma unroll
                    for (int nf = 0; nf < 4; ++nf) acc[mf][nf] = __builtin_amdgcn_mfma_f32_16x16x32_bf16(bfr[nf], af[mf], acc[mf][nf], 0, 0, 0);
            }
            st ^= 1;
        }
        bf16_t* O = (bf16_t*)(p.RB + (size_t)cgrp * MPAD * D * 2);
        const float* bias = cgrp == 0 ? p.rwkv_w0 + (size_t)j * D : cgrp == 1 ? p.rwkv_a0 + (size_t)j * D : cgrp == 3 ? p.rwkv_v0 : nullptr;
#pragma unroll
        for (int mf = 0; mf < 4; ++mf) {
            const int m = cm0 + wr * 64 + mf * 16 + fr;
#pragma unroll
            for (int nf = 0; nf < 4; ++nf) {
                const int n = cn0 + wc * 64 + nf * 16 + 4 * fq;
                f32x4 v = acc[mf][nf];
                if (bias) v = v + *(const f32x4*)(bias + n);
                if (cgrp != 2) { v[0] = sigmoidf_(v[0]); v[1] = sigmoidf_(v[1]); v[2] = sigmoidf_(v[2]); v[3] = sigmoidf_(v[3]); }
                if (cgrp == 0) v = v * 0.60653066f;
                u32x2 w; w.x = pack2(v[0], v[1]); w.y = pack2(v[2], v[3]);
                *(u32x2*)(O + (size_t)m * D + n) = w;
            }
        }
    }
    lds_barrier();
}

__device__ __forceinline__ int perm32k(int kl) { return 8 * ((kl >> 2) & 3) + 4 * (kl >> 4) + (kl & 3); }
__device__ __forceinline__ void gdn_prep_phase(CParams& p, int j, char* smem) {
    int tid = otid(), lane = tid & 63, wid = tid >> 6, fr = lane & 15, fq = lane >> 4;
    bf16_t* qs = (bf16_t*)smem;
    bf16_t* ks = (bf16_t*)(smem + 17408);
    float* rhs = (float*)(smem + 34816);
    float* Am = (float*)(smem + 100352);
    float* Gs = (float*)(smem + 117760);
    float* betas = (float*)(smem + 118016);
    float* gs = (float*)(smem + 118272);
    float* cwl = (float*)(smem + 118528);
    float* Tinv = (float*)(smem + 124672);
    bf16_t* AmB = qs;
    bf16_t* XT = ks;
    const bf16_t* PROJ = p.RA;
    int c8 = tid & 15, rg = tid >> 4, r0 = 2 * rg;
    const int G = ogrid(), bid = obid();
    const bool sticky = (G & 7) == 0;
    const int nitems = sticky ? 8 * NCHUNK : 64 * NCHUNK, istep = sticky ? (G >> 3) : G;
    int q0 = sticky ? (bid >> 3) : bid;
    auto item_of = [&](int q, int& b, int& h, int& n) { if (sticky) { h = bid & 7; b = q / NCHUNK; n = q - b * NCHUNK; } else { n = q % NCHUNK; const int bh = q / NCHUNK; h = bh & 7; b = bh >> 3; } };
    u32x4 rawp[3][5]; float abp[4];
    auto load_raw = [&](int q) {
        int b, h, n; item_of(q, b, h, n);
        const int c = (n == 0) ? 16 : 64, tstart = (n == 0) ? 0 : 16 + 64 * (n - 1);
#pragma unroll
        for (int part = 0; part < 3; ++part) {
            const int col = part * 1024 + h * 128 + c8 * 8;
#pragma unroll
            for (int i = 0; i < 5; ++i) {
                const int r = r0 - 3 + i, t = tstart + r;
                u32x4 v = {0u, 0u, 0u, 0u};
                if (t >= 0 && r < c) v = *(const u32x4*)(PROJ + (size_t)(b * LP + t) * GIN_LD + col);
                rawp[part][i] = v;
            }
        }
#pragma unroll
        for (int rr = 0; rr < 2; ++rr) {
            const int r = r0 + rr;
            abp[2 * rr] = 0.f; abp[2 * rr + 1] = 0.f;
            if (r < c) { abp[2 * rr] = p.AB[(size_t)(b * LP + tstart + r) * 16 + h]; abp[2 * rr + 1] = p.AB[(size_t)(b * LP + tstart + r) * 16 + 8 + h]; }
        }
    };
    int cur_h = -1; float Aexp = 0.f, dtb = 0.f;
    if (q0 < nitems) load_raw(q0);
    for (int q = q0; q < nitems; q += istep) {
        asm volatile("" : "+v"(tid));
        lane = tid & 63; wid = tid >> 6; fr = lane & 15; fq = lane >> 4; c8 = tid & 15; rg = tid >> 4; r0 = 2 * rg;
        int b, h, n; item_of(q, b, h, n);
        const int item = (b * 8 + h) * NCHUNK + n;
        const int c = (n == 0) ? 16 : 64;
        char* rec = p.RB + (size_t)item * CH_BYTES;
        if (h != cur_h) {
            lds_barrier();
            for (int idx = tid; idx < 3 * 4 * 128; idx += NTH) { const int cc = idx & 127, jj = (idx >> 7) & 3, part = idx >> 9; cwl[idx] = p.gdn_conv_w[((size_t)j * 4 + jj) * 3072 + part * 1024 + h * 128 + cc]; }
            Aexp = __expf(p.gdn_A_log[j * 8 + h]); dtb = p.gdn_dt_bias[j * 8 + h];
            cur_h = h;
            lds_barrier();
        }
        float bet[2], gg[2];
#pragma unroll
        for (int rr = 0; rr < 2; ++rr) {
            const int r = r0 + rr;
            if (r < c) { gg[rr] = -Aexp * softplusf_(abp[2 * rr] + dtb); bet[rr] = sigmoidf_(abp[2 * rr + 1]); }
            else { gg[rr] = 0.f; bet[rr] = 0.f; }
            if (c8 == 0) { gs[r] = gg[rr]; betas[r] = bet[rr]; }
        }
#pragma unroll
        for (int pi = 0; pi < 3; ++pi) {
            const int part = (pi == 0) ? 2 : (pi == 1 ? 0 : 1);
            float o[2][8];
#pragma unroll
            for (int e = 0; e < 8; ++e) { o[0][e] = 0.f; o[1][e] = 0.f; }
#pragma unroll
            for (int jj = 0; jj < 4; ++jj) {
                const f32x4 w0 = *(const f32x4*)(cwl + (part * 4 + jj) * 128 + c8 * 8), w1 = *(const f32x4*)(cwl + (part * 4 + jj) * 128 + c8 * 8 + 4);
                const u32x4 ra = rawp[part][jj], rb = rawp[part][jj + 1];
#pragma unroll
                for (int qq = 0; qq < 4; ++qq) {
                    const float wa = qq < 2 ? w0[2 * qq] : w1[2 * qq - 4], wb = qq < 2 ? w0[2 * qq + 1] : w1[2 * qq - 3];
                    o[0][2 * qq] += wa * lo16(ra[qq]); o[0][2 * qq + 1] += wb * hi16(ra[qq]);
                    o[1][2 * qq] += wa * lo16(rb[qq]); o[1][2 * qq + 1] += wb * hi16(rb[qq]);
                }
            }
#pragma unroll
            for (int rr = 0; rr < 2; ++rr) {
                const int r = r0 + rr;
#pragma unroll
                for (int e = 0; e < 8; ++e) o[rr][e] = (r < c) ? siluf_(o[rr][e]) : 0.f;
                if (part == 2) {
                    f32x4 v0, v1;
#pragma unroll
                    for (int e = 0; e < 4; ++e) { v0[e] = o[rr][e] * bet[rr]; v1[e] = o[rr][e + 4] * bet[rr]; }
                    *(f32x4*)(rhs + r * 256 + c8 * 8) = v0; *(f32x4*)(rhs + r * 256 + c8 * 8 + 4) = v1;
                } else {
                    float ss = 0.f;
#pragma unroll
                    for (int e = 0; e < 8; ++e) ss += o[rr][e] * o[rr][e];
                    ss = row16_sum(ss);
                    const float rn = rsqrtf(ss + 1e-6f) * (part == 0 ? 0.08838834764831845f : 1.f);
                    u32x4 w;
#pragma unroll
                    for (int qq = 0; qq < 4; ++qq) w[qq] = pack2(o[rr][2 * qq] * rn, o[rr][2 * qq + 1] * rn);
                    *(u32x4*)((part == 0 ? qs : ks) + r * 136 + c8 * 8) = w;
                }
            }
            __builtin_amdgcn_sched_barrier(0);
        }
        if (q + istep < nitems) load_raw(q + istep);
        lds_barrier();
        if (wid == 0) {
            float x = gs[lane];
#pragma unroll
            for (int o = 1; o < 64; o <<= 1) { const float y = __shfl_up(x, o); if (lane >= o) x += y; }
            Gs[lane] = x;
        }
        lds_barrier();
        const float glast = Gs[63];
#pragma unroll
        for (int rr = 0; rr < 2; ++rr) {
            const int r = r0 + rr; const float eg = __expf(Gs[r]), be = betas[r] * eg;
            const u32x4 kq = *(const u32x4*)(ks + r * 136 + c8 * 8), qq_ = *(const u32x4*)(qs + r * 136 + c8 * 8);
            f32x4 v0, v1;
            v0[0] = lo16(kq[0]) * be; v0[1] = hi16(kq[0]) * be; v0[2] = lo16(kq[1]) * be; v0[3] = hi16(kq[1]) * be;
            v1[0] = lo16(kq[2]) * be; v1[1] = hi16(kq[2]) * be; v1[2] = lo16(kq[3]) * be; v1[3] = hi16(kq[3]) * be;
            *(f32x4*)(rhs + r * 256 + 128 + c8 * 8) = v0; *(f32x4*)(rhs + r * 256 + 128 + c8 * 8 + 4) = v1;
            u32x4 wq;
#pragma unroll
            for (int e = 0; e < 4; ++e) wq[e] = pack2(lo16(qq_[e]) * eg, hi16(qq_[e]) * eg);
            { const int kb32 = (c8 * 8) & ~31, kl = (c8 * 8) & 31;
              u32x2 lo; lo.x = wq[0]; lo.y = wq[1]; u32x2 hi; hi.x = wq[2]; hi.y = wq[3];
              *(u32x2*)(rec + 32768 + ((size_t)r * 128 + kb32 + perm32k(kl)) * 2) = lo;
              *(u32x2*)(rec + 32768 + ((size_t)r * 128 + kb32 + perm32k(kl + 4)) * 2) = hi; }
        }
        {
            const int mat = wid >> 2, ifr = wid & 3;
            const bf16_t* Xs = mat ? qs : ks;
            f32x4 acc[4];
#pragma unroll
            for (int jf = 0; jf < 4; ++jf) acc[jf] = (f32x4){0.f, 0.f, 0.f, 0.f};
#pragma unroll
            for (int kk = 0; kk < 4; ++kk) {
                const bf16x8 xf = *(const bf16x8*)(Xs + (ifr * 16 + fr) * 136 + kk * 32 + fq * 8);
#pragma unroll
                for (int jf = 0; jf < 4; ++jf) {
                    if (jf <= ifr) {
                        const bf16x8 yf = *(const bf16x8*)(ks + (jf * 16 + fr) * 136 + kk * 32 + fq * 8);
                        acc[jf] = __builtin_amdgcn_mfma_f32_16x16x32_bf16(xf, yf, acc[jf], 0, 0, 0);
                    }
                }
            }
#pragma unroll
            for (int jf = 0; jf < 4; ++jf) {
                const int jc = jf * 16 + fr; const float Gj = Gs[jc];
#pragma unroll
                for (int reg = 0; reg < 4; ++reg) {
                    const int i = ifr * 16 + 4 * fq + reg;
                    const float dec = __expf(Gs[i] - Gj);
                    if (mat == 0) { Am[i * 68 + jc] = (i > jc) ? betas[i] * acc[jf][reg] * dec : 0.f; }
                    else { const float v = (i >= jc) ? acc[jf][reg] * dec : 0.f; *(bf16_t*)(rec + 65536 + ((size_t)i * 64 + (jc & ~31) + perm32k(jc & 31)) * 2) = (bf16_t)f2bf(v); }
                }
            }
        }
        lds_barrier();
        {
            const int k = tid >> 2, jq = tid & 3;
            u32x4 o0, o1;
#pragma unroll
            for (int e = 0; e < 8; ++e) {
                const int ja = jq * 16 + 2 * e, jb = ja + 1;
                const float va = bf2f(ks[ja * 136 + k]) * __expf(glast - Gs[ja]), vb = bf2f(ks[jb * 136 + k]) * __expf(glast - Gs[jb]);
                if (e < 4) o0[e] = pack2(va, vb); else o1[e - 4] = pack2(va, vb);
            }
            { const int jb32 = (jq >> 1) * 32, hh = jq & 1;
              u32x2 g0; g0.x = o0[0]; g0.y = o0[1]; u32x2 g1; g1.x = o0[2]; g1.y = o0[3]; u32x2 g2; g2.x = o1[0]; g2.y = o1[1]; u32x2 g3; g3.x = o1[2]; g3.y = o1[3];
              char* kb_ = rec + 49152 + ((size_t)k * 64 + jb32 + 4 * hh) * 2;
              *(u32x2*)(kb_) = g0; *(u32x2*)(kb_ + 16) = g1; *(u32x2*)(kb_ + 32) = g2; *(u32x2*)(kb_ + 48) = g3; }
        }
        if (tid == 0) p.GL[item] = __expf(glast);
        lds_barrier();
        if (wid == 0) {
            const int bk = lane >> 4, cidx = lane & 15;
            float tcol[16];
#pragma unroll
            for (int i = 0; i < 16; ++i) {
                float sacc = (i == cidx) ? 1.f : 0.f;
#pragma unroll
                for (int jj = 0; jj < i; ++jj) sacc -= Am[(16 * bk + i) * 68 + 16 * bk + jj] * tcol[jj];
                tcol[i] = sacc;
            }
#pragma unroll
            for (int i = 0; i < 16; ++i) Tinv[(bk * 16 + i) * 16 + cidx] = tcol[i];
        } else {
            for (int idx = tid - 64; idx < 64 * 32; idx += NTH - 64) { const int i = idx >> 5, j2 = (idx & 31) * 2; *(unsigned*)(AmB + i * 72 + j2) = pack2(-Am[i * 68 + j2], -Am[i * 68 + j2 + 1]); }
        }
        lds_barrier();
#pragma unroll 1
        for (int blk = 0; blk < 4; ++blk) {
#pragma unroll
            for (int c2 = 0; c2 < 2; ++c2) {
                const int ct = wid * 2 + c2;
                f32x4 xacc = {0.f, 0.f, 0.f, 0.f};
#pragma unroll
                for (int kq = 0; kq < 4; ++kq) {
                    const float av = Tinv[(blk * 16 + fr) * 16 + 4 * kq + fq];
                    const float bv = rhs[(16 * blk + 4 * kq + fq) * 256 + ct * 16 + fr];
                    xacc = __builtin_amdgcn_mfma_f32_16x16x4f32(av, bv, xacc, 0, 0, 0);
                }
#pragma unroll
                for (int reg = 0; reg < 4; ++reg) rhs[(16 * blk + 4 * fq + reg) * 256 + ct * 16 + fr] = xacc[reg];
                u32x2 xt; xt.x = pack2(xacc[0], xacc[1]); xt.y = pack2(xacc[2], xacc[3]);
                *(u32x2*)(XT + (ct * 16 + fr) * 24 + 4 * fq) = xt;
            }
            lds_barrier();
            if (blk < 3) {
                const int ntile = (3 - blk) * 16;
                for (int tl = wid; tl < ntile; tl += 8) {
                    const int rt = blk + 1 + (tl >> 4), ct = tl & 15;
                    f32x4 cacc;
#pragma unroll
                    for (int reg = 0; reg < 4; ++reg) cacc[reg] = rhs[(rt * 16 + 4 * fq + reg) * 256 + ct * 16 + fr];
                    u32x4 az = {0u, 0u, 0u, 0u}, bz = az;
                    if (fq < 2) { az = *(const u32x4*)(AmB + (rt * 16 + fr) * 72 + 16 * blk + 8 * fq); bz = *(const u32x4*)(XT + (ct * 16 + fr) * 24 + 8 * fq); }
                    cacc = __builtin_amdgcn_mfma_f32_16x16x32_bf16(__builtin_bit_cast(bf16x8, az), __builtin_bit_cast(bf16x8, bz), cacc, 0, 0, 0);
#pragma unroll
                    for (int reg = 0; reg < 4; ++reg) rhs[(rt * 16 + 4 * fq + reg) * 256 + ct * 16 + fr] = cacc[reg];
                }
                lds_barrier();
            }
        }
#pragma unroll
        for (int qq = 0; qq < 2; ++qq) {
            const int ch = tid + qq * NTH;
            { const int v = ch >> 3, i8 = (ch & 7) * 8;
              u32x4 o;
#pragma unroll
              for (int e = 0; e < 4; ++e) o[e] = pack2(rhs[(i8 + 2 * e) * 256 + v], rhs[(i8 + 2 * e + 1) * 256 + v]);
              *(u32x4*)(rec + ((size_t)v * 64 + i8) * 2) = o; }
            { const int i = ch >> 4, k8 = (ch & 15) * 8;
              const f32x4 a0 = *(const f32x4*)(rhs + i * 256 + 128 + k8), a1 = *(const f32x4*)(rhs + i * 256 + 128 + k8 + 4);
              u32x2 lo; lo.x = pack2(-a0[0], -a0[1]); lo.y = pack2(-a0[2], -a0[3]); u32x2 hi; hi.x = pack2(-a1[0], -a1[1]); hi.y = pack2(-a1[2], -a1[3]);
              const int kb32 = k8 & ~31, kl = k8 & 31;
              *(u32x2*)(rec + 16384 + ((size_t)i * 128 + kb32 + perm32k(kl)) * 2) = lo;
              *(u32x2*)(rec + 16384 + ((size_t)i * 128 + kb32 + perm32k(kl + 4)) * 2) = hi; }
        }
        if (n == NCHUNK - 1) {
            for (int idx = tid; idx < 3 * 3 * 128; idx += NTH) {
                const int cc = idx & 127, part = (idx >> 7) % 3, r = idx / 384;
                const int col = part * 1024 + h * 128 + cc;
                p.gC_p[(((size_t)j * 8 + b) * 3 + r) * 3072 + col] = bf2f(PROJ[(size_t)(b * LP + LP - 3 + r) * GIN_LD + col]);
            }
        }
        lds_barrier();
    }
}

__device__ __forceinline__ bf16x8 xfrag(const char* base, int row, int stride, int kbase, int fq) {
    return *(const bf16x8*)(base + row * stride + (kbase + 8 * fq) * 2);
}
__device__ __forceinline__ bf16x8 pack8(const f32x4& a, const f32x4& b) {
    u32x4 r; r.x = pack2(a[0], a[1]); r.y = pack2(a[2], a[3]); r.z = pack2(b[0], b[1]); r.w = pack2(b[2], b[3]);
    return __builtin_bit_cast(bf16x8, r);
}
__device__ __forceinline__ void gdn_scan_prompt_item(CParams& p, int j, int bh, char* smem) {
    int tid = otid(), lane = tid & 63, wid = tid >> 6, fr = lane & 15, fq = lane >> 4;
    const int h = bh & 7, b = bh >> 3; int v0 = 16 * wid;
    char* UT = smem; char* WN = smem + 18432; char* QG = smem + 35840; char* KDT = smem + 53248; char* QKM = smem + 71680;
    float* OT = (float*)(smem + 80896);
    const bf16_t* PROJ = p.RA; bf16_t* OG = p.HN;
    f32x4 S[8];
#pragma unroll
    for (int kf = 0; kf < 8; ++kf) S[kf] = (f32x4){0.f, 0.f, 0.f, 0.f};
    int cv = tid & 15, orow = tid >> 4;
    const f32x4 nw0 = *(const f32x4*)(p.gdn_norm_w + j * 128 + cv * 8), nw1 = *(const f32x4*)(p.gdn_norm_w + j * 128 + cv * 8 + 4);
    u32x4 pre[9], zpre[2];
    const char* rec0 = p.RB + (size_t)(bh * NCHUNK) * CH_BYTES;
#pragma unroll
    for (int i = 0; i < 9; ++i) pre[i] = *(const u32x4*)(rec0 + (size_t)(tid + 512 * i) * 16);
    float gl_pre = p.GL[bh * NCHUNK];
    for (int n = 0; n < NCHUNK; ++n) {
        asm volatile("" : "+v"(tid));
        lane = tid & 63; wid = tid >> 6; fr = lane & 15; fq = lane >> 4; v0 = 16 * wid; cv = tid & 15; orow = tid >> 4;
#pragma unroll
        for (int i = 0; i < 9; ++i) {
            const int idx = tid + 512 * i;
            char* dst;
            if (i < 2) { const int li = idx; dst = UT + (li >> 3) * 144 + (li & 7) * 16; }
            else if (i < 4) { const int li = idx - 1024; dst = WN + (li >> 4) * 272 + (li & 15) * 16; }
            else if (i < 6) { const int li = idx - 2048; dst = QG + (li >> 4) * 272 + (li & 15) * 16; }
            else if (i < 8) { const int li = idx - 3072; dst = KDT + (li >> 3) * 144 + (li & 7) * 16; }
            else { const int li = idx - 4096; dst = QKM + (li >> 3) * 144 + (li & 7) * 16; }
            *(u32x4*)dst = pre[i];
        }
        const float gl = gl_pre;
        lds_barrier();
        const int c = (n == 0) ? 16 : 64, tstart = (n == 0) ? 0 : 16 + 64 * (n - 1);
        if (n + 1 < NCHUNK) {
            const char* recn = rec0 + (size_t)(n + 1) * CH_BYTES;
#pragma unroll
            for (int i = 0; i < 9; ++i) pre[i] = *(const u32x4*)(recn + (size_t)(tid + 512 * i) * 16);
            gl_pre = p.GL[bh * NCHUNK + n + 1];
        }
#pragma unroll
        for (int q = 0; q < 2; ++q) {
            const int i = orow + 32 * q;
            const size_t m = (size_t)b * LP + tstart + (i < c ? i : 0);
            zpre[q] = *(const u32x4*)(PROJ + m * GIN_LD + 3072 + h * 128 + cv * 8);
        }
        bf16x8 Sb[4];
#pragma unroll
        for (int ks = 0; ks < 4; ++ks) Sb[ks] = pack8(S[2 * ks], S[2 * ks + 1]);
        f32x4 vn[4], o[4];
#pragma unroll
        for (int f = 0; f < 4; ++f) {
            const u32x2 raw = *(const u32x2*)(UT + (v0 + fr) * 144 + (16 * f + 4 * fq) * 2);
            vn[f] = (f32x4){lo16(raw.x), hi16(raw.x), lo16(raw.y), hi16(raw.y)};
            o[f] = (f32x4){0.f, 0.f, 0.f, 0.f};
        }
#pragma unroll
        for (int kb = 0; kb < 2; ++kb) {
            bf16x8 xw[2][4], xq[2][4];
#pragma unroll
            for (int k2 = 0; k2 < 2; ++k2)
#pragma unroll
                for (int f = 0; f < 4; ++f) { xw[k2][f] = xfrag(WN, 16 * f + fr, 272, 32 * (2 * kb + k2), fq); xq[k2][f] = xfrag(QG, 16 * f + fr, 272, 32 * (2 * kb + k2), fq); }
            __builtin_amdgcn_sched_barrier(0);
#pragma unroll
            for (int k2 = 0; k2 < 2; ++k2)
#pragma unroll
                for (int f = 0; f < 4; ++f) {
                    vn[f] = __builtin_amdgcn_mfma_f32_16x16x32_bf16(xw[k2][f], Sb[2 * kb + k2], vn[f], 0, 0, 0);
                    o[f] = __builtin_amdgcn_mfma_f32_16x16x32_bf16(xq[k2][f], Sb[2 * kb + k2], o[f], 0, 0, 0);
                }
            __builtin_amdgcn_sched_barrier(0);
        }
        bf16x8 Vb[2];
        Vb[0] = pack8(vn[0], vn[1]); Vb[1] = pack8(vn[2], vn[3]);
        {
            bf16x8 xm[2][4], xk0[2][4];
#pragma unroll
            for (int js = 0; js < 2; ++js)
#pragma unroll
                for (int f = 0; f < 4; ++f) { xm[js][f] = xfrag(QKM, 16 * f + fr, 144, 32 * js, fq); xk0[js][f] = xfrag(KDT, 16 * f + fr, 144, 32 * js, fq); }
            __builtin_amdgcn_sched_barrier(0);
#pragma unroll
            for (int js = 0; js < 2; ++js)
#pragma unroll
                for (int f = 0; f < 4; ++f) o[f] = __builtin_amdgcn_mfma_f32_16x16x32_bf16(xm[js][f], Vb[js], o[f], 0, 0, 0);
#pragma unroll
            for (int kf = 0; kf < 4; ++kf) {
                S[kf] = S[kf] * gl;
#pragma unroll
                for (int js = 0; js < 2; ++js) S[kf] = __builtin_amdgcn_mfma_f32_16x16x32_bf16(xk0[js][kf], Vb[js], S[kf], 0, 0, 0);
            }
            __builtin_amdgcn_sched_barrier(0);
        }
        {
            bf16x8 xk1[2][4];
#pragma unroll
            for (int js = 0; js < 2; ++js)
#pragma unroll
                for (int f = 0; f < 4; ++f) xk1[js][f] = xfrag(KDT, 16 * (4 + f) + fr, 144, 32 * js, fq);
#pragma unroll
            for (int f = 0; f < 4; ++f)
#pragma unroll
                for (int reg = 0; reg < 4; ++reg) OT[(16 * f + 4 * fq + reg) * 132 + v0 + fr] = o[f][reg];
            __builtin_amdgcn_sched_barrier(0);
#pragma unroll
            for (int kf = 4; kf < 8; ++kf) {
                S[kf] = S[kf] * gl;
#pragma unroll
                for (int js = 0; js < 2; ++js) S[kf] = __builtin_amdgcn_mfma_f32_16x16x32_bf16(xk1[js][kf - 4], Vb[js], S[kf], 0, 0, 0);
            }
        }
        lds_barrier();
#pragma unroll
        for (int q = 0; q < 2; ++q) {
            const int i = orow + 32 * q;
            const f32x4 a0 = *(const f32x4*)(OT + i * 132 + cv * 8), a1 = *(const f32x4*)(OT + i * 132 + cv * 8 + 4);
            float ss = a0[0] * a0[0] + a0[1] * a0[1] + a0[2] * a0[2] + a0[3] * a0[3] + a1[0] * a1[0] + a1[1] * a1[1] + a1[2] * a1[2] + a1[3] * a1[3];
            ss = row16_sum(ss);
            const float rstd = rsqrtf(ss * (1.f / 128.f) + 1e-6f);
            if (i < c) {
                const u32x4 z = zpre[q];
                u32x4 w;
                w.x = pack2(a0[0] * rstd * nw0[0] * siluf_(lo16(z.x)), a0[1] * rstd * nw0[1] * siluf_(hi16(z.x)));
                w.y = pack2(a0[2] * rstd * nw0[2] * siluf_(lo16(z.y)), a0[3] * rstd * nw0[3] * siluf_(hi16(z.y)));
                w.z = pack2(a1[0] * rstd * nw1[0] * siluf_(lo16(z.z)), a1[1] * rstd * nw1[1] * siluf_(hi16(z.z)));
                w.w = pack2(a1[2] * rstd * nw1[2] * siluf_(lo16(z.w)), a1[3] * rstd * nw1[3] * siluf_(hi16(z.w)));
                const size_t m = (size_t)b * LP + tstart + i;
                *(u32x4*)(OG + m * D + h * 128 + cv * 8) = w;
            }
        }
    }
    float* So = p.gS_p + (((size_t)j * 8 + b) * 8 + h) * 16384;
#pragma unroll
    for (int kf = 0; kf < 8; ++kf)
#pragma unroll
        for (int reg = 0; reg < 4; ++reg) So[(size_t)(16 * kf + 4 * fq + reg) * 128 + v0 + fr] = S[kf][reg];
    lds_barrier();
}
__device__ __forceinline__ void gdn_sample_item(CParams& p, int j, int item, char* smem) {
    const int tid = otid(), lane = tid & 63, wid = tid >> 6;
    const int h = item & 7, b = item >> 3;
    float* qn = (float*)smem;
    float* kn = qn + 512;
    float* vv = kn + 512;
    float* gb = vv + 512;
    float* wred = gb + 8;
    float* red = wred + 24;
    float* osum = red + 2048;
    const bf16_t* PROJ = p.RA; bf16_t* OG = p.HN;
    const int mbase = TP + b * 4;
    {
        const int t = tid >> 7, c = tid & 127;
        float val[3];
#pragma unroll
        for (int part = 0; part < 3; ++part) {
            const int col = part * 1024 + h * 128 + c;
            float acc = 0.f;
#pragma unroll
            for (int jj = 0; jj < 4; ++jj) {
                const int xi = t + jj;
                const float x = xi < 3 ? p.st_gC[(((size_t)j * 128 + b) * 3 + xi) * 3072 + col] : bf2f(PROJ[(size_t)(mbase + xi - 3) * GIN_LD + col]);
                acc += p.gdn_conv_w[((size_t)j * 4 + jj) * 3072 + col] * x;
            }
            val[part] = siluf_(acc);
        }
        float sq = wave_sum(val[0] * val[0]), sk = wave_sum(val[1] * val[1]);
        if (lane == 0) { wred[wid * 2] = sq; wred[wid * 2 + 1] = sk; }
        lds_barrier();
        sq = wred[(2 * t) * 2] + wred[(2 * t + 1) * 2]; sk = wred[(2 * t) * 2 + 1] + wred[(2 * t + 1) * 2 + 1];
        qn[t * 128 + c] = val[0] * rsqrtf(sq + 1e-6f) * 0.08838834764831845f;
        kn[t * 128 + c] = val[1] * rsqrtf(sk + 1e-6f);
        vv[t * 128 + c] = val[2];
        if (tid < 4) {
            const float av = p.AB[(size_t)(mbase + tid) * 16 + h], bv = p.AB[(size_t)(mbase + tid) * 16 + 8 + h];
            gb[tid] = -__expf(p.gdn_A_log[j * 8 + h]) * softplusf_(av + p.gdn_dt_bias[j * 8 + h]);
            gb[4 + tid] = sigmoidf_(bv);
        }
    }
    for (int idx = tid; idx < 3 * 3 * 128; idx += NTH) {
        const int cc = idx & 127, part = (idx >> 7) % 3, r = idx / 384;
        const int col = part * 1024 + h * 128 + cc;
        p.gC_s[(((size_t)j * 128 + b) * 3 + r) * 3072 + col] = bf2f(PROJ[(size_t)(mbase + 1 + r) * GIN_LD + col]);
    }
    const int v4 = (tid & 31) * 4, ks = tid >> 5;
    const float* Sin = p.st_gS + (((size_t)j * 128 + b) * 8 + h) * 16384;
    f32x4 S[8];
#pragma unroll
    for (int q = 0; q < 8; ++q) S[q] = *(const f32x4*)(Sin + (size_t)(ks * 8 + q) * 128 + v4);
    lds_barrier();
    for (int t = 0; t < 4; ++t) {
        const float a = __expf(gb[t]), beta = gb[4 + t];
        f32x4 part = {0.f, 0.f, 0.f, 0.f};
#pragma unroll
        for (int q = 0; q < 8; ++q) { S[q] = S[q] * a; part = part + S[q] * kn[t * 128 + ks * 8 + q]; }
        *(f32x4*)(red + ks * 128 + v4) = part;
        lds_barrier();
        f32x4 r = *(const f32x4*)(vv + t * 128 + v4);
#pragma unroll
        for (int s = 0; s < 16; ++s) r = r - *(const f32x4*)(red + s * 128 + v4);
        r = r * beta;
        f32x4 op = {0.f, 0.f, 0.f, 0.f};
#pragma unroll
        for (int q = 0; q < 8; ++q) { S[q] = S[q] + r * kn[t * 128 + ks * 8 + q]; op = op + S[q] * qn[t * 128 + ks * 8 + q]; }
        lds_barrier();
        *(f32x4*)(red + ks * 128 + v4) = op;
        lds_barrier();
        if (tid < 128) { float s = 0.f;
#pragma unroll
            for (int q = 0; q < 16; ++q) s += red[q * 128 + tid];
            osum[t * 128 + tid] = s; }
        lds_barrier();
    }
    float* So = p.gS_s + (((size_t)j * 128 + b) * 8 + h) * 16384;
#pragma unroll
    for (int q = 0; q < 8; ++q) *(f32x4*)(So + (size_t)(ks * 8 + q) * 128 + v4) = S[q];
    {
        const int t = tid >> 7, c = tid & 127;
        const float ov = osum[t * 128 + c];
        float ss = wave_sum(ov * ov);
        if (lane == 0) wred[wid * 2] = ss;
        lds_barrier();
        ss = wred[(2 * t) * 2] + wred[(2 * t + 1) * 2];
        const float rstd = rsqrtf(ss * (1.f / 128.f) + 1e-6f);
        const size_t m = (size_t)mbase + t;
        const float z = bf2f(PROJ[m * GIN_LD + 3072 + h * 128 + c]);
        OG[m * D + h * 128 + c] = (bf16_t)f2bf(ov * rstd * p.gdn_norm_w[j * 128 + c] * siluf_(z));
    }
    lds_barrier();
}
__device__ __forceinline__ void gdn_scan_phase(CParams& p, int j, char* smem) {
    const int G = ogrid(), bid = obid();
    if (G > 64) {
        if (bid < 64) gdn_scan_prompt_item(p, j, bid, smem);
        else {
            for (int it = bid - 64; it < 1024; it += G - 64) gdn_sample_item(p, j, it, smem);
            lds_barrier();
            if (j == 0) prep_phase(p, smem, p.pad0, p.pad1, bid - 64, G - 64); else prep_phase(p, smem, p.pad1, p.njobs, bid - 64, G - 64);
        }
    } else {
        if (j == 0) prep_phase(p, smem, p.pad0, p.pad1, bid, G); else prep_phase(p, smem, p.pad1, p.njobs, bid, G);
        lds_barrier();
        for (int it = bid; it < 64; it += G) gdn_scan_prompt_item(p, j, it, smem);
        for (int it = bid; it < 1024; it += G) gdn_sample_item(p, j, it, smem);
    }
}

constexpr size_t RWB = (size_t)MPAD * D * 2;
constexpr int TOKF = 352;
__device__ __forceinline__ float row8_sum(float x) {
    x = dpp_add<0xB1>(x); x = dpp_add<0x4E>(x); x = dpp_add<0x141>(x);
    return x;
}
struct RVec { f32x4 w0, w1, a0, a1, f0, f1, k0, k1, r0, r1; float vv; };
__device__ __forceinline__ void rvec_load(RVec& V, const float* tb, int k8, int rw) {
    V.w0 = *(const f32x4*)(tb + k8); V.w1 = *(const f32x4*)(tb + k8 + 4);
    V.a0 = *(const f32x4*)(tb + 64 + k8); V.a1 = *(const f32x4*)(tb + 64 + k8 + 4);
    V.f0 = *(const f32x4*)(tb + 128 + k8); V.f1 = *(const f32x4*)(tb + 128 + k8 + 4);
    V.k0 = *(const f32x4*)(tb + 192 + k8); V.k1 = *(const f32x4*)(tb + 192 + k8 + 4);
    V.r0 = *(const f32x4*)(tb + 256 + k8); V.r1 = *(const f32x4*)(tb + 256 + k8 + 4);
    V.vv = tb[320 + rw];
}
__device__ __forceinline__ float rvec_step(f32x4& S0, f32x4& S1, const RVec& V) {
    const f32x4 d = S0 * V.k0 + S1 * V.k1;
    const float sa = row8_sum((d[0] + d[1]) + (d[2] + d[3]));
    const f32x4 P0 = S0 * V.w0 + V.f0 * V.vv, P1 = S1 * V.w1 + V.f1 * V.vv;
    S0 = P0 - V.a0 * sa; S1 = P1 - V.a1 * sa;
    const f32x4 e = S0 * V.r0 + S1 * V.r1;
    return row8_sum((e[0] + e[1]) + (e[2] + e[3]));
}
__device__ __forceinline__ void rwkv_scan_stream(CParams& p, int j, int h, int half, int m0, int ntok, int seglen, int seq0, char* smem) {
    const int tid = otid(), lane = tid & 63, wid = tid >> 6;
    float* bufs = (float*)smem;
    float* ybuf = (float*)(smem + 2 * 32 * TOKF * 4);
    const bf16_t* C1 = p.RA;
    const bf16_t* E = (const bf16_t*)p.RB; const bf16_t* AA = (const bf16_t*)(p.RB + RWB); const bf16_t* VM = (const bf16_t*)(p.RB + 3 * RWB);
    bf16_t* YRAW = (bf16_t*)(p.RB + 4 * RWB);
    const int nch = (ntok + 31) >> 5;
    if (wid >= 4) {
        const int pt = tid - 256, ptok = pt >> 3, c8 = (pt & 7) * 8, col = h * 64 + c8;
        const f32x4 kk0 = *(const f32x4*)(p.rwkv_k_k + (size_t)j * D + col), kk1 = *(const f32x4*)(p.rwkv_k_k + (size_t)j * D + col + 4);
        const f32x4 ka0 = *(const f32x4*)(p.rwkv_k_a + (size_t)j * D + col), ka1 = *(const f32x4*)(p.rwkv_k_a + (size_t)j * D + col + 4);
        u32x4 rr_, rk_, rv_, re_, ra_, rm_, rf_;
        auto load_raw = [&](int ch) {
            int tk = ch * 32 + ptok; if (tk > ntok - 1) tk = ntok - 1;
            const size_t m = (size_t)m0 + tk;
            rr_ = *(const u32x4*)(C1 + m * R1_N + col); rk_ = *(const u32x4*)(C1 + m * R1_N + 1024 + col); rv_ = *(const u32x4*)(C1 + m * R1_N + 2048 + col);
            re_ = *(const u32x4*)(E + m * D + col); ra_ = *(const u32x4*)(AA + m * D + col);
            if (j == 1) { rm_ = *(const u32x4*)(VM + m * D + col); rf_ = *(const u32x4*)(p.VFIRST + m * D + col); }
        };
        auto prep_write = [&](float* buf) {
            float r[8], k[8], v[8], e[8], a[8];
#pragma unroll
            for (int q = 0; q < 4; ++q) {
                r[2 * q] = lo16(rr_[q]); r[2 * q + 1] = hi16(rr_[q]); k[2 * q] = lo16(rk_[q]); k[2 * q + 1] = hi16(rk_[q]);
                v[2 * q] = lo16(rv_[q]); v[2 * q + 1] = hi16(rv_[q]); e[2 * q] = lo16(re_[q]); e[2 * q + 1] = hi16(re_[q]);
                a[2 * q] = lo16(ra_[q]); a[2 * q + 1] = hi16(ra_[q]);
            }
            if (j == 1) {
#pragma unroll
                for (int q = 0; q < 4; ++q) {
                    const float m0_ = lo16(rm_[q]), m1_ = hi16(rm_[q]), f0_ = lo16(rf_[q]), f1_ = hi16(rf_[q]);
                    v[2 * q] += (f0_ - v[2 * q]) * m0_; v[2 * q + 1] += (f1_ - v[2 * q + 1]) * m1_;
                }
            }
            float kkr[8], ss = 0.f;
#pragma unroll
            for (int q = 0; q < 8; ++q) { kkr[q] = k[q] * (q < 4 ? kk0[q] : kk1[q - 4]); ss += kkr[q] * kkr[q]; }
            ss = row8_sum(ss);
            const float rn = rsqrtf(ss + 1e-6f);
            f32x4 o[10];
#pragma unroll
            for (int q = 0; q < 8; ++q) {
                const float kkq = kkr[q] * rn, ka = (q < 4 ? ka0[q] : ka1[q - 4]);
                o[0 + (q >> 2)][q & 3] = __expf(-e[q]);
                o[2 + (q >> 2)][q & 3] = kkq * a[q];
                o[4 + (q >> 2)][q & 3] = k[q] * (1.f + (a[q] - 1.f) * ka);
                o[6 + (q >> 2)][q & 3] = kkq;
                o[8 + (q >> 2)][q & 3] = r[q];
            }
            float* tb = buf + ptok * TOKF;
#pragma unroll
            for (int q = 0; q < 5; ++q) { *(f32x4*)(tb + q * 64 + c8) = o[2 * q]; *(f32x4*)(tb + q * 64 + c8 + 4) = o[2 * q + 1]; }
            if ((c8 >> 5) == half) { *(f32x4*)(tb + 320 + (c8 & 31)) = (f32x4){v[0], v[1], v[2], v[3]}; *(f32x4*)(tb + 320 + (c8 & 31) + 4) = (f32x4){v[4], v[5], v[6], v[7]}; }
        };
        load_raw(0);
        prep_write(bufs);
        lds_barrier();
        for (int ch = 0; ch < nch; ++ch) {
            if (ch + 1 < nch) { load_raw(ch + 1); prep_write(bufs + ((ch + 1) & 1) * 32 * TOKF); }
            lds_barrier();
            const float* yb = ybuf + (ch & 1) * 1024;
            const int nt = (ntok - ch * 32) < 32 ? (ntok - ch * 32) : 32;
            const int tk = pt >> 3, r4 = (pt & 7) * 4;
            if (tk < nt) {
                const size_t m = (size_t)m0 + ch * 32 + tk;
                const f32x4 yv = *(const f32x4*)(yb + tk * 32 + r4);
                u32x2 w; w.x = pack2(yv[0], yv[1]); w.y = pack2(yv[2], yv[3]);
                *(u32x2*)(YRAW + m * D + h * 64 + half * 32 + r4) = w;
            }
        }
    } else {
        const int rw = wid * 8 + (lane >> 3), k8 = (lane & 7) * 8, vrow = half * 32 + rw;
        auto state_ptr = [&](int seq, bool out) -> float* {
            if (seq < 8) return (float*)(out ? p.rS_p : nullptr) + ((((size_t)j * 8 + seq) * 16 + h) * 64 + vrow) * 64 + k8;
            return (float*)(out ? p.rS_s : const_cast<float*>(p.st_rS)) + ((((size_t)j * 128 + (seq - 8)) * 16 + h) * 64 + vrow) * 64 + k8;
        };
        __builtin_amdgcn_s_setprio(3);
        f32x4 S0 = {0.f, 0.f, 0.f, 0.f}, S1 = {0.f, 0.f, 0.f, 0.f}, N0 = S0, N1 = S0;
        const bool carried = (seq0 >= 8);
        if (carried) { const float* sp = state_ptr(seq0, false); N0 = *(const f32x4*)sp; N1 = *(const f32x4*)(sp + 4); }
        lds_barrier();
        int seg = 0, tin = 0;
        for (int ch = 0; ch < nch; ++ch) {
            const float* buf = bufs + (ch & 1) * 32 * TOKF;
            float* yb = ybuf + (ch & 1) * 1024;
            const int nt = (ntok - ch * 32) < 32 ? (ntok - ch * 32) : 32;
            RVec VA, VB, VC, VD;
            rvec_load(VA, buf, k8, rw); rvec_load(VB, buf + TOKF, k8, rw); rvec_load(VC, buf + 2 * TOKF, k8, rw);
            for (int t = 0; t < nt; t += 4) {
                if (tin == 0) {
                    S0 = N0; S1 = N1;
                    if (carried && (seg + 1) * seglen < ntok) { const float* sp = state_ptr(seq0 + seg + 1, false); N0 = *(const f32x4*)sp; N1 = *(const f32x4*)(sp + 4); }
                }
                rvec_load(VD, buf + (t + 3) * TOKF, k8, rw);
                yb[t * 32 + rw] = rvec_step(S0, S1, VA);
                rvec_load(VA, buf + (t + 4) * TOKF, k8, rw);
                yb[(t + 1) * 32 + rw] = rvec_step(S0, S1, VB);
                rvec_load(VB, buf + (t + 5) * TOKF, k8, rw);
                yb[(t + 2) * 32 + rw] = rvec_step(S0, S1, VC);
                rvec_load(VC, buf + (t + 6) * TOKF, k8, rw);
                yb[(t + 3) * 32 + rw] = rvec_step(S0, S1, VD);
                tin += 4;
                if (tin == seglen) {
                    float* so = state_ptr(seq0 + seg, true);
                    *(f32x4*)so = S0; *(f32x4*)(so + 4) = S1;
                    tin = 0; ++seg;
                }
            }
            lds_barrier();
        }
        __builtin_amdgcn_s_setprio(0);
    }
    lds_barrier();
}
__device__ __forceinline__ void rwkv_scan_phase(CParams& p, int j, char* smem) {
    const int G = ogrid(), bid = obid();
    for (int it = bid; it < 256; it += G) rwkv_scan_stream(p, j, (it >> 1) & 15, it & 1, (it >> 5) * LP, LP, LP, it >> 5, smem);
    for (int it = bid; it < 256; it += G) rwkv_scan_stream(p, j, (it >> 1) & 15, it & 1, TP + (it >> 5) * 64, 64, 4, 8 + (it >> 5) * 16, smem);
}
__device__ __forceinline__ void rwkv_post_phase(CParams& p, int j) {
    const int tid = otid();
    const bf16_t* C1 = p.RA;
    const bf16_t* AA = (const bf16_t*)(p.RB + RWB); const bf16_t* GATE = (const bf16_t*)(p.RB + 2 * RWB); const bf16_t* VM = (const bf16_t*)(p.RB + 3 * RWB);
    const bf16_t* YRAW = (const bf16_t*)(p.RB + 4 * RWB);
    bf16_t* YG = p.HN;
    const int c4 = (tid & 15) * 4;
    struct Raw { u32x2 ry, rr, rk, rv, ra, rg, rm, rf; };
    auto load = [&](Raw& R, int base) {
        const int it = base + (tid >> 4), m = it >> 4, h = it & 15, col = h * 64 + c4;
        const size_t mm = (size_t)m;
        R.ry = *(const u32x2*)(YRAW + mm * D + col); R.rr = *(const u32x2*)(C1 + mm * R1_N + col); R.rk = *(const u32x2*)(C1 + mm * R1_N + 1024 + col);
        R.rv = *(const u32x2*)(C1 + mm * R1_N + 2048 + col); R.ra = *(const u32x2*)(AA + mm * D + col); R.rg = *(const u32x2*)(GATE + mm * D + col);
        if (j == 1) { R.rm = *(const u32x2*)(VM + mm * D + col); R.rf = *(const u32x2*)(p.VFIRST + mm * D + col); }
    };
    const int stride = ogrid() * 32;
    int base = obid() * 32;
    Raw cur, nxt;
    if (base < T * 16) load(cur, base);
    for (; base < T * 16; base += stride) {
        if (base + stride < T * 16) load(nxt, base + stride);
        const int it = base + (tid >> 4), m = it >> 4, h = it & 15, col = h * 64 + c4;
        const size_t mm = (size_t)m;
        const u32x2 ry = cur.ry, rr = cur.rr, rk = cur.rk, rv = cur.rv, ra = cur.ra, rg = cur.rg;
        f32x4 y = {lo16(ry.x), hi16(ry.x), lo16(ry.y), hi16(ry.y)};
        f32x4 r = {lo16(rr.x), hi16(rr.x), lo16(rr.y), hi16(rr.y)};
        f32x4 k = {lo16(rk.x), hi16(rk.x), lo16(rk.y), hi16(rk.y)};
        f32x4 v = {lo16(rv.x), hi16(rv.x), lo16(rv.y), hi16(rv.y)};
        f32x4 a = {lo16(ra.x), hi16(ra.x), lo16(ra.y), hi16(ra.y)};
        f32x4 g = {lo16(rg.x), hi16(rg.x), lo16(rg.y), hi16(rg.y)};
        if (j == 1) {
            const u32x2 rm = cur.rm, rf = cur.rf;
            f32x4 vm = {lo16(rm.x), hi16(rm.x), lo16(rm.y), hi16(rm.y)};
            f32x4 vf = {lo16(rf.x), hi16(rf.x), lo16(rf.y), hi16(rf.y)};
            v = v + (vf - v) * vm;
        }
        const f32x4 kav = *(const f32x4*)(p.rwkv_k_a + (size_t)j * D + col), rkv = *(const f32x4*)(p.rwkv_r_k + (size_t)j * D + col);
        const f32x4 lw = *(const f32x4*)(p.rwkv_ln_w + (size_t)j * D + col), lb = *(const f32x4*)(p.rwkv_ln_b + (size_t)j * D + col);
        const f32x4 kf = k * (1.f + (a - 1.f) * kav);
        const float mu = row16_sum(y[0] + y[1] + y[2] + y[3]) * (1.f / 64.f);
        const f32x4 yc = y - mu;
        const float var = row16_sum(yc[0] * yc[0] + yc[1] * yc[1] + yc[2] * yc[2] + yc[3] * yc[3]) * (1.f / 64.f);
        const f32x4 t3 = r * kf * rkv;
        const float bon = row16_sum(t3[0] + t3[1] + t3[2] + t3[3]);
        const f32x4 o = (yc * rsqrtf(var + 64e-5f) * lw + lb + v * bon) * g;
        u32x2 w; w.x = pack2(o[0], o[1]); w.y = pack2(o[2], o[3]);
        *(u32x2*)(YG + mm * D + col) = w;
        cur = nxt;
    }
}

__global__ void __launch_bounds__(NTH) mega_kernel(Params p_arg, int ph_begin, int ph_end) {
    extern __shared__ __attribute__((aligned(16))) char smem[];
#if !MULTI_LAUNCH
    cg::grid_group grid = cg::this_grid();
    volatile LAS unsigned* xst = (volatile LAS unsigned*)(smem + 131072);
    if (threadIdx.x == 0) { xst[0] = 0u; xst[1] = 0u; }
    __syncthreads();
    XcdBarrier xb = xcd_barrier_post(p_arg.bar, xst);
#endif
    for (int ph = ph_begin; ph < ph_end; ++ph) {
        CParams* pp = (CParams*)__builtin_amdgcn_kernarg_segment_ptr();
        asm volatile("" : "+s"(pp));
        CParams& p = *pp;
        int type, layer; phase_info(ph, type, layer);
        const int j = layer >> 1;
#ifndef DUP
#define DUP -1
#endif
        for (int rep = 0; rep < ((type == DUP) ? 2 : 1); ++rep) {
#if !MULTI_LAUNCH
        if (rep) xcd_barrier(xb);
#endif
        switch (type) {
#ifndef ONLY
#define ONLY -1
#endif
#define EN(t) (ONLY < 0 || ONLY == (t))
            case PH_PREP: if (EN(PH_PREP)) { prep_phase(p, smem, 0, p.pad0, obid(), ogrid()); norm_phase(p, 0, 0); } break;
            case PH_NORM_MIX: if (EN(PH_NORM_MIX)) { if (layer & 1) rwkv_norm_phase(p, layer); else norm_phase(p, layer, 0); } break;
            case PH_NORM_FFN: if (EN(PH_NORM_FFN)) { norm_phase(p, layer, 1); } break;
            case PH_FINAL: if (EN(PH_FINAL)) { norm_phase(p, 0, 2); } break;
            case PH_GDN_IN: if (EN(PH_GDN_IN)) { gdn_in_phase(p, j, smem); } break;
            case PH_GDN_PREP: if (EN(PH_GDN_PREP)) { gdn_prep_phase(p, j, smem); } break;
            case PH_GDN_SCAN: if (EN(PH_GDN_SCAN)) { gdn_scan_phase(p, j, smem); } break;
            case PH_GDN_OUT: if (EN(PH_GDN_OUT)) { res_gemm_phase(p, p.HN, D, p.w_out_t + (size_t)j * D * D, smem, rep); } break;
            case PH_FFN_UP: if (EN(PH_FFN_UP)) { ffn_up_phase(p, layer, smem); } break;
            case PH_FFN_DOWN: if (EN(PH_FFN_DOWN)) { res_gemm_phase(p, p.RA + H_OFF, DFF, p.down_t + (size_t)layer * D * DFF, smem, rep); } break;
            case PH_FFN_ACT: if (EN(PH_FFN_ACT)) { ffn_act_phase(p, layer); } break;
            case PH_RWKV_IN: if (EN(PH_RWKV_IN)) { rwkv_in_phase(p, j, smem); } break;
            case PH_RWKV_LORA: if (EN(PH_RWKV_LORA)) { rwkv_lora_phase(p, j, smem); } break;
            case PH_RWKV_SCAN: if (EN(PH_RWKV_SCAN)) { rwkv_scan_phase(p, j, smem); } break;
            case PH_RWKV_POST: if (EN(PH_RWKV_POST)) { rwkv_post_phase(p, j); } break;
            case PH_RWKV_OUT: if (EN(PH_RWKV_OUT)) { res_gemm_phase(p, p.HN, D, p.wo_t + (size_t)j * D * D, smem, rep); } break;
            default: break;
        }
        }
#if !MULTI_LAUNCH
        if (ph + 1 < ph_end) { if (ph == ph_begin) grid.sync(); else xcd_barrier(xb); }
#endif
    }
}

extern "C" void kernel_launch(void* const* d_in, const int* in_sizes, int n_in, void* d_out, int out_size, void* d_ws, size_t ws_size, hipStream_t stream) {
    static int grid = 0;
    if (grid == 0) {
        int dev = 0, cus = 0, per_cu = 0;
        hipGetDevice(&dev);
        hipDeviceGetAttribute(&cus, hipDeviceAttributeMultiprocessorCount, dev);
        hipFuncSetAttribute((const void*)mega_kernel, hipFuncAttributeMaxDynamicSharedMemorySize, SMEM_BYTES);
        hipOccupancyMaxActiveBlocksPerMultiprocessor(&per_cu, (const void*)mega_kernel, NTH, SMEM_BYTES);
        (void)hipGetLastError();
        if (per_cu < 1) { fprintf(stderr, "kernel_launch: occupancy query reports %d blocks per CU\n", per_cu); per_cu = 1; }
        grid = cus;
    }
    Params p; memset(&p, 0, sizeof(p));
    auto in = [&](int i) { return (const float*)d_in[i]; };
    p.x_prompt = in(0); p.x_sample = in(1); p.st_gS = in(2); p.st_gC = in(3); p.st_rS = in(4); p.st_rSh = in(5); p.st_fC = in(6); p.meta = in(7);
    p.norm_mix = in(8); p.norm_ffn = in(9); p.norm_final = in(10);
    p.gdn_conv_w = in(12); p.gdn_A_log = in(13); p.gdn_dt_bias = in(14); p.gdn_norm_w = in(15);
    p.rwkv_mix = in(17); p.rwkv_w0 = in(22); p.rwkv_a0 = in(25); p.rwkv_k_k = in(30); p.rwkv_k_a = in(31); p.rwkv_r_k = in(32); p.rwkv_ln_w = in(33); p.rwkv_ln_b = in(34); p.rwkv_v0 = in(35);
    p.ffn_conv_w = in(39);
    float* o = (float*)d_out; size_t off = 0;
    p.y_prompt = o + off; off += (size_t)8 * 2048 * 1024;
    p.y_sample = o + off; off += (size_t)128 * 4 * 1024;
    p.gS_p = o + off; off += (size_t)2 * 8 * 8 * 128 * 128;
    p.gC_p = o + off; off += (size_t)2 * 8 * 3 * 3072;
    p.rS_p = o + off; off += (size_t)2 * 8 * 16 * 64 * 64;
    p.rSh_p = o + off; off += (size_t)2 * 8 * 1024;
    p.fC_p = o + off; off += (size_t)4 * 8 * 2 * DFF;
    p.gS_s = o + off; off += (size_t)2 * 128 * 8 * 128 * 128;
    p.gC_s = o + off; off += (size_t)2 * 128 * 3 * 3072;
    p.rS_s = o + off; off += (size_t)2 * 128 * 16 * 64 * 64;
    p.rSh_s = o + off; off += (size_t)2 * 128 * 1024;
    p.fC_s = o + off; off += (size_t)4 * 128 * 2 * DFF;
    char* ws = (char*)d_ws; size_t w = 0;
    auto carve = [&](size_t bytes) { char* r = ws + w; w += (bytes + 255) & ~(size_t)255; return r; };
    p.bar = (unsigned*)carve(XCD_BAR_WORDS * 4);
    p.w_in_t = (bf16_t*)carve((size_t)2 * GIN_NP * D * 2);
    p.w_out_t = (bf16_t*)carve((size_t)2 * D * D * 2);
    p.rwkv1_t = (bf16_t*)carve((size_t)2 * 3072 * D * 2);
    p.w2t = (bf16_t*)carve((size_t)2 * D * 64 * 2);
    p.a2t = (bf16_t*)carve((size_t)2 * D * 64 * 2);
    p.g2t = (bf16_t*)carve((size_t)2 * D * 192 * 2);
    p.v2t = (bf16_t*)carve((size_t)D * 64 * 2);
    p.wo_t = (bf16_t*)carve((size_t)2 * D * D * 2);
    p.up_t = (bf16_t*)carve((size_t)4 * 2 * DFF * D * 2);
    p.down_t = (bf16_t*)carve((size_t)4 * D * DFF * 2);
    p.X = (float*)carve((size_t)MPAD * D * 4);
    p.HN = (bf16_t*)carve((size_t)MPAD * D * 2);
    p.RA = (bf16_t*)carve((size_t)MPAD * GIN_LD * 2);
    p.RB = carve((size_t)5 * MPAD * D * 2);
    if (w > ws_size) { fprintf(stderr, "kernel_launch: workspace too small: need %zu, have %zu\n", w, ws_size); return; }
    char* sc = (char*)p.y_prompt; size_t so = 0;
    auto scarve = [&](size_t bytes) { char* r = sc + so; so += (bytes + 255) & ~(size_t)255; return r; };
    p.VFIRST = (bf16_t*)scarve((size_t)MPAD * D * 2);
    p.AB = (float*)scarve((size_t)MPAD * 16 * 4);
    p.SHIFT = (bf16_t*)scarve((size_t)NSEQ * D * 2);
    p.GL = (float*)scarve((size_t)64 * NCHUNK * 4);
    p.l1t = (bf16_t*)scarve((size_t)2 * 768 * 2048 * 2);
    int nj = 0;
    auto jobx = [&](const float* src, bf16_t* dst, int K, int N, int Kd, int Nd, int ld, const float* scale, int smode) {
        TJob& t = p.jobs[nj++]; t.src = src; t.dst = dst; t.scale = scale; t.K = K; t.N = N; t.Kd = Kd; t.Nd = Nd; t.ld = ld; t.smode = smode; };
    auto job = [&](const float* src, bf16_t* dst, int K, int N, int Kd, int Nd) { jobx(src, dst, K, N, Kd, Nd, Kd, nullptr, 0); };
    auto gdn_jobs = [&](int j) {
        job(in(11) + (size_t)j * D * 4112, p.w_in_t + (size_t)j * GIN_NP * D, D, 4112, D, GIN_NP);
        job(in(16) + (size_t)j * D * D, p.w_out_t + (size_t)j * D * D, D, D, D, D);
    };
    auto ffn_jobs = [&](int i) {
        job(in(38) + (size_t)i * D * 2 * DFF, p.up_t + (size_t)i * 2 * DFF * D, D, 2 * DFF, D, 2 * DFF);
        job(in(40) + (size_t)i * DFF * D, p.down_t + (size_t)i * D * DFF, DFF, D, DFF, D);
    };
    auto rwkv_jobs = [&](int j) {
        bf16_t* r1 = p.rwkv1_t + (size_t)j * 3072 * D;
        job(in(18) + (size_t)j * D * D, r1, D, D, D, D);
        job(in(19) + (size_t)j * D * D, r1 + (size_t)1024 * D, D, D, D, D);
        job(in(20) + (size_t)j * D * D, r1 + (size_t)2048 * D, D, D, D, D);
        bf16_t* l1 = p.l1t + (size_t)j * 768 * 2048;
        const float* mixb = in(17) + (size_t)j * 6 * D;
        auto lora = [&](const float* src, int N, int Nd, int row0, int ms) {
            jobx(src, l1 + (size_t)row0 * 2048, D, N, D, Nd, 2048, mixb + (size_t)ms * D, 1);
            jobx(src, l1 + (size_t)row0 * 2048 + 1024, D, N, D, Nd, 2048, mixb + (size_t)ms * D, 2);
        };
        lora(in(23) + (size_t)j * D * 64, 64, 128, 0, 1);
        lora(in(26) + (size_t)j * D * 64, 64, 128, 128, 4);
        lora(in(28) + (size_t)j * D * 160, 160, 256, 256, 5);
        lora(in(36), j == 1 ? 32 : 0, 128, 512, 3);
        lora(in(36), 0, 128, 640, 3);
        job(in(24) + (size_t)j * 64 * D, p.w2t + (size_t)j * D * 64, 64, D, 64, D);
        job(in(27) + (size_t)j * 64 * D, p.a2t + (size_t)j * D * 64, 64, D, 64, D);
        job(in(29) + (size_t)j * 160 * D, p.g2t + (size_t)j * D * 192, 160, D, 192, D);
        job(in(21) + (size_t)j * D * D, p.wo_t + (size_t)j * D * D, D, D, D, D);
    };
    gdn_jobs(0); ffn_jobs(0);
    p.pad0 = nj;
    rwkv_jobs(0); ffn_jobs(1); gdn_jobs(1);
    p.pad1 = nj;
    ffn_jobs(2); rwkv_jobs(1); job(in(37), p.v2t, 32, D, 64, D); ffn_jobs(3);
    p.njobs = nj;
#if MULTI_LAUNCH
    for (int ph = 0; ph < NPHASES; ++ph) hipLaunchKernelGGL(mega_kernel, dim3(grid), dim3(NTH), SMEM_BYTES, stream, p, ph, ph + 1);
#else
    hipMemsetAsync(p.bar, 0, XCD_BAR_WORDS * 4, stream);
    int b0 = 0, b1 = NPHASES;
    void* args[] = { &p, &b0, &b1 };
    hipError_t e = hipLaunchCooperativeKernel((const void*)mega_kernel, dim3(grid), dim3(NTH), args, SMEM_BYTES, stream);
    if (e != hipSuccess) fprintf(stderr, "cooperative launch failed: %s (grid %d)\n", hipGetErrorString(e), grid);
#endif
}
```

Baseline: 4.264 ms.

## Store residual stream in bf16, precompute RWKV bonus, overlap weight prep, retune scans

Changes the residual buffer X from fp32 to bf16, roughly halving residual read/write traffic in norm, shift and residual-GEMM epilogues at the cost of accumulated rounding error. Also precomputes the RWKV bonus term into a new BON buffer, overlaps FFN weight transposition with the GDN input GEMM tail, simplifies the cross-XCD barrier, vectorizes several epilogues, and restructures the RWKV and GDN scan inner loops. Many unrelated changes together increase the risk of numerical drift and ordering bugs.

After: 3.804 ms. -10.8%, faster.

```diff
diff --git a/kernel.hip b/kernel.hip
--- a/kernel.hip
+++ b/kernel.hip
@@ -47,7 +47,7 @@
     const float *ffn_conv_w;
     float *y_prompt, *y_sample, *gS_p, *gC_p, *rS_p, *rSh_p, *fC_p, *gS_s, *gC_s, *rS_s, *rSh_s, *fC_s;
     bf16_t *w_in_t, *w_out_t, *rwkv1_t, *l1t, *w2t, *a2t, *g2t, *v2t, *wo_t, *up_t, *down_t;
-    float* X; bf16_t* HN; bf16_t* SHIFT; bf16_t* RA; char* RB; float* AB; bf16_t* VFIRST; float* GL;
+    bf16_t* X; bf16_t* HN; bf16_t* SHIFT; bf16_t* RA; char* RB; float* AB; bf16_t* VFIRST; float* GL; float* BON;
     unsigned* bar;
     int njobs; int pad0; int pad1; int pad2;
     TJob jobs[MAXJOBS];
@@ -152,10 +152,9 @@
             if (og + 1u == (tg + 1u) * nx) xb_add(&bar[XB_TOPGEN], 1u);
             else XB_SPIN(xb_ld(&bar[XB_TOPGEN]) == tg, bar);
             __builtin_amdgcn_fence(__ATOMIC_ACQUIRE, "agent");
-            xb_add(&bar[XB_XGEN(b.x)], 1u);
             asm volatile("s_waitcnt vmcnt(0)" ::: "memory");
         } else {
-            XB_SPIN(xb_ld(&bar[XB_XGEN(b.x)]) == gen, bar);
+            XB_SPIN(xb_ld(&bar[XB_TOPGEN]) == gen, bar);
             __builtin_amdgcn_fence(__ATOMIC_ACQUIRE, "agent");
             asm volatile("s_waitcnt vmcnt(0)" ::: "memory");
         }
@@ -189,7 +188,7 @@
 #pragma unroll
                         for (int e = 0; e < 4; ++e) if (n0 + n4 + e < jb.N) v[i][e] = sp[e];
                     }
-                    if (jb.smode) { const float sc = jb.scale[k0 + kk]; v[i] = v[i] * (jb.smode == 1 ? 1.f - sc : sc); }
+                    if (jb.smode & 3) { const float sc = jb.scale[k0 + kk]; v[i] = v[i] * ((jb.smode & 3) == 1 ? 1.f - sc : sc); }
                 }
             }
 #pragma unroll
@@ -208,7 +207,8 @@
             const float* s = scr + (8 * c) * 33 + nn;
             u32x4 o;
             o.x = pack2(s[0], s[33]); o.y = pack2(s[66], s[99]); o.z = pack2(s[132], s[165]); o.w = pack2(s[198], s[231]);
-            *(u32x4*)(jb.dst + (size_t)(n0 + nn) * jb.ld + k0 + 8 * c) = o;
+            const int nd = (jb.smode & 16) ? 16 * ((nn >> 2) & 1) + 4 * (nn >> 3) + (nn & 3) : nn;
+            *(u32x4*)(jb.dst + (size_t)(n0 + nd) * jb.ld + k0 + 8 * c) = o;
         }
         __builtin_amdgcn_s_waitcnt(0xc07f);
         asm volatile("" ::: "memory");
@@ -232,9 +232,15 @@
     for (int q = 0; q < 4; ++q) gv[q] = *(const f32x4*)(g + q * 256 + lane * 4);
     const int nrows = (mode == 2) ? T : MPAD + (rw ? NSEQ : 0);
     f32x4 nv[4];
-    if (gw < T) { const float* s0 = first ? xsrc_row(p, gw) : p.X + (size_t)gw * D;
-#pragma unroll
-        for (int q = 0; q < 4; ++q) nv[q] = *(const f32x4*)(s0 + q * 256 + lane * 4); }
+    auto ldrow = [&](int mm) {
+        if (first) { const float* s0 = xsrc_row(p, mm);
+#pragma unroll
+            for (int q = 0; q < 4; ++q) nv[q] = *(const f32x4*)(s0 + q * 256 + lane * 4); }
+        else { const bf16_t* s0 = p.X + (size_t)mm * D;
+#pragma unroll
+            for (int q = 0; q < 4; ++q) { const u32x2 r = *(const u32x2*)(s0 + q * 256 + lane * 4); nv[q] = (f32x4){lo16(r.x), hi16(r.x), lo16(r.y), hi16(r.y)}; } }
+    };
+    if (gw < T) ldrow(gw);
     for (int m = gw; m < nrows; m += NGW) {
         if (m >= MPAD) {
             const int seq = m - MPAD;
@@ -252,22 +258,20 @@
             u32x2 z; z.x = 0; z.y = 0;
 #pragma unroll
             for (int q = 0; q < 4; ++q) *(u32x2*)(p.HN + (size_t)m * D + q * 256 + lane * 4) = z;
-            if (first) { f32x4 zz = {0.f, 0.f, 0.f, 0.f};
-#pragma unroll
-                for (int q = 0; q < 4; ++q) *(f32x4*)(p.X + (size_t)m * D + q * 256 + lane * 4) = zz; }
+            if (first) {
+#pragma unroll
+                for (int q = 0; q < 4; ++q) *(u32x2*)(p.X + (size_t)m * D + q * 256 + lane * 4) = z; }
             continue;
         }
         f32x4 v[4]; float ss = 0.f;
 #pragma unroll
         for (int q = 0; q < 4; ++q) { v[q] = nv[q]; ss += v[q].x * v[q].x + v[q].y * v[q].y + v[q].z * v[q].z + v[q].w * v[q].w; }
-        if (m + NGW < T) { const float* s1 = first ? xsrc_row(p, m + NGW) : p.X + (size_t)(m + NGW) * D;
-#pragma unroll
-            for (int q = 0; q < 4; ++q) nv[q] = *(const f32x4*)(s1 + q * 256 + lane * 4); }
+        if (m + NGW < T) ldrow(m + NGW);
         ss = wave_sum(ss);
         const float rstd = rsqrtf(ss * (1.f / D) + 1e-6f);
         if (first) {
 #pragma unroll
-            for (int q = 0; q < 4; ++q) *(f32x4*)(p.X + (size_t)m * D + q * 256 + lane * 4) = v[q];
+            for (int q = 0; q < 4; ++q) { u32x2 w; w.x = pack2(v[q].x, v[q].y); w.y = pack2(v[q].z, v[q].w); *(u32x2*)(p.X + (size_t)m * D + q * 256 + lane * 4) = w; }
         }
         int seq, t, L; tokdec(m, seq, t, L);
 #pragma unroll
@@ -505,24 +509,26 @@
 #undef PG8_SCHED
 }
 struct EpiRes {
-    float* X;
+    bf16_t* X;
     __device__ __forceinline__ void operator()(const f32x4 (&acc)[2][2][4][2], const Unit& u, int wr, int wc, int fr, int fq) const {
-        const int row0 = u.pm * BM + wr * 64 + fr, col0 = u.pn * BM + wc * 32 + 4 * fq;
+        const int row0 = u.pm * BM + wr * 64 + fr, col0 = u.pn * BM + wc * 32 + 8 * fq;
 #pragma unroll
         for (int ai = 0; ai < 2; ++ai) {
-            f32x4 xv[4][2][2];
-#pragma unroll
-            for (int m = 0; m < 4; ++m) { const float* rowp = X + (size_t)(row0 + ai * HALF + m * 16) * D + col0;
-#pragma unroll
-                for (int bj = 0; bj < 2; ++bj)
-#pragma unroll
-                    for (int n = 0; n < 2; ++n) xv[m][bj][n] = *(const f32x4*)(rowp + bj * HALF + n * 16); }
-#pragma unroll
-            for (int m = 0; m < 4; ++m) { float* rowp = X + (size_t)(row0 + ai * HALF + m * 16) * D + col0;
-#pragma unroll
-                for (int bj = 0; bj < 2; ++bj)
-#pragma unroll
-                    for (int n = 0; n < 2; ++n) *(f32x4*)(rowp + bj * HALF + n * 16) = xv[m][bj][n] + acc[ai][bj][m][n]; }
+            u32x4 xv[4][2];
+#pragma unroll
+            for (int m = 0; m < 4; ++m) { const bf16_t* rowp = X + (size_t)(row0 + ai * HALF + m * 16) * D + col0;
+#pragma unroll
+                for (int bj = 0; bj < 2; ++bj) xv[m][bj] = *(const u32x4*)(rowp + bj * HALF); }
+#pragma unroll
+            for (int m = 0; m < 4; ++m) { bf16_t* rowp = X + (size_t)(row0 + ai * HALF + m * 16) * D + col0;
+#pragma unroll
+                for (int bj = 0; bj < 2; ++bj) {
+                    const u32x4 x = xv[m][bj]; const f32x4 v0 = acc[ai][bj][m][0], v1 = acc[ai][bj][m][1];
+                    u32x4 w;
+                    w.x = pack2(lo16(x.x) + v0[0], hi16(x.x) + v0[1]); w.y = pack2(lo16(x.y) + v0[2], hi16(x.y) + v0[3]);
+                    w.z = pack2(lo16(x.z) + v1[0], hi16(x.z) + v1[1]); w.w = pack2(lo16(x.w) + v1[2], hi16(x.w) + v1[3]);
+                    *(u32x4*)(rowp + bj * HALF) = w;
+                } }
         }
     }
 };
@@ -589,6 +595,7 @@
         f32x4 cw0[2], cw1[2], cw2[2];
 #pragma unroll
         for (int n = 0; n < 2; ++n) { cw0[n] = *(const f32x4*)(cw + ff0 + 4 * n); cw1[n] = *(const f32x4*)(cw + DFF + ff0 + 4 * n); cw2[n] = *(const f32x4*)(cw + 2 * DFF + ff0 + 4 * n); }
+        asm volatile("" :: "v"(cw0[0]), "v"(cw0[1]), "v"(cw1[0]), "v"(cw1[1]), "v"(cw2[0]), "v"(cw2[1]));
 #pragma unroll
         for (int ai = 0; ai < 2; ++ai) {
 #pragma unroll
@@ -641,12 +648,17 @@
     g.perm = 1;
     pg8::EpiBf16 E; E.O = p.RA; E.ldc = GIN_LD; E.ncol = GIN_LD; E.AB = p.AB;
     pg8::gemm_phase(tid, smem, g, ogrid(), obid(), E);
+    if (j == 0) {
+        const int G = ogrid(), bid = obid(), nwg = g.nM * g.nN, rem = nwg % G;
+        if (rem > 0 && G - rem >= 64) { if (bid >= rem) prep_phase(p, smem, p.pad0, p.pad2, bid - rem, G - rem); }
+        else prep_phase(p, smem, p.pad0, p.pad2, bid, G);
+    }
 }
 constexpr int RES_MAIN_TILES = 64, RES_ROW0 = RES_MAIN_TILES * 256;
 __device__ __forceinline__ void res_gemm_phase(CParams& p, const bf16_t* A, int K, const bf16_t* Bt, char* smem, int rep = 0) {
     const int tid = otid(), lane = tid & 63, wid = tid >> 6, fr = lane & 15, fq = lane >> 4;
-    float* X = rep ? (float*)p.RA : p.X;
-    pg8::Gemm g; g.A = A; g.Bt = Bt; g.lda = K; g.K = K; g.nM = RES_MAIN_TILES; g.nN = D / 256; g.A2 = g.A; g.ksplit = 1 << 20; g.agstride = 0; g.npg = 1 << 20; g.brows_tile = 256; g.brows_half = 128; g.arows_tile = 256; g.arow0 = 0; g.perm = 0;
+    bf16_t* X = rep ? p.RA : p.X;
+    pg8::Gemm g; g.A = A; g.Bt = Bt; g.lda = K; g.K = K; g.nM = RES_MAIN_TILES; g.nN = D / 256; g.A2 = g.A; g.ksplit = 1 << 20; g.agstride = 0; g.npg = 1 << 20; g.brows_tile = 256; g.brows_half = 128; g.arows_tile = 256; g.arow0 = 0; g.perm = 1;
     pg8::EpiRes E; E.X = X;
     pg8::gemm_phase(tid, smem, g, ogrid(), obid(), E);
     float* red = (float*)smem;
@@ -688,7 +700,7 @@
         }
         float xv[5];
 #pragma unroll
-        for (int q = 0; q < 5; ++q) { const int o = tid + q * NTH; xv[q] = X[(size_t)(RES_ROW0 + rb * 80 + (o >> 5)) * D + cb * 32 + (o & 31)]; }
+        for (int q = 0; q < 5; ++q) { const int o = tid + q * NTH; xv[q] = bf2f(X[(size_t)(RES_ROW0 + rb * 80 + (o >> 5)) * D + cb * 32 + (o & 31)]); }
 #pragma unroll
         for (int mf = 0; mf < 5; ++mf)
 #pragma unroll
@@ -700,7 +712,7 @@
             float sum = xv[q];
 #pragma unroll
             for (int w = 0; w < 8; ++w) sum += red[(w * 80 + row) * 32 + col];
-            X[(size_t)(RES_ROW0 + rb * 80 + row) * D + cb * 32 + col] = sum;
+            X[(size_t)(RES_ROW0 + rb * 80 + row) * D + cb * 32 + col] = (bf16_t)f2bf(sum);
         }
         lds_barrier();
     }
@@ -798,10 +810,14 @@
     f32x4 nv[4], np_[4];
     auto load_rows = [&](int m) {
         int seq, t, L; tokdec(m, seq, t, L);
-        const float* s0 = p.X + (size_t)m * D;
-        const float* s1 = (t > 0) ? s0 - D : (seq >= 8 ? p.st_rSh + ((size_t)j * 128 + (seq - 8)) * D : nullptr);
-#pragma unroll
-        for (int q = 0; q < 4; ++q) { nv[q] = *(const f32x4*)(s0 + q * 256 + lane * 4); np_[q] = s1 ? *(const f32x4*)(s1 + q * 256 + lane * 4) : (f32x4){0.f, 0.f, 0.f, 0.f}; }
+        const bf16_t* s0 = p.X + (size_t)m * D;
+        const float* s1 = (t == 0 && seq >= 8) ? p.st_rSh + ((size_t)j * 128 + (seq - 8)) * D : nullptr;
+#pragma unroll
+        for (int q = 0; q < 4; ++q) {
+            const u32x2 r = *(const u32x2*)(s0 + q * 256 + lane * 4); nv[q] = (f32x4){lo16(r.x), hi16(r.x), lo16(r.y), hi16(r.y)};
+            if (t > 0) { const u32x2 rp = *(const u32x2*)(s0 - D + q * 256 + lane * 4); np_[q] = (f32x4){lo16(rp.x), hi16(rp.x), lo16(rp.y), hi16(rp.y)}; }
+            else np_[q] = s1 ? *(const f32x4*)(s1 + q * 256 + lane * 4) : (f32x4){0.f, 0.f, 0.f, 0.f};
+        }
     };
     if (gw < T) load_rows(gw);
     for (int m = gw; m < MPAD; m += NGW) {
@@ -901,27 +917,35 @@
                 for (int mf = 0; mf < 4; ++mf) af[mf] = *(const bf16x8*)(Ac + lds_off(wr * 64 + mf * 16 + fr, ks * 32 + fq * 8));
 #pragma unroll
                 for (int nf = 0; nf < 4; ++nf) bfr[nf] = *(const bf16x8*)(Bc + lds_off(wc * 64 + nf * 16 + fr, ks * 32 + fq * 8));
+                __builtin_amdgcn_s_setprio(1);
 #pragma unroll
                 for (int mf = 0; mf < 4; ++mf)
 #pragma unroll
                     for (int nf = 0; nf < 4; ++nf) acc[mf][nf] = __builtin_amdgcn_mfma_f32_16x16x32_bf16(bfr[nf], af[mf], acc[mf][nf], 0, 0, 0);
+                __builtin_amdgcn_s_setprio(0);
             }
             st ^= 1;
         }
         bf16_t* O = (bf16_t*)(p.RB + (size_t)cgrp * MPAD * D * 2);
         const float* bias = cgrp == 0 ? p.rwkv_w0 + (size_t)j * D : cgrp == 1 ? p.rwkv_a0 + (size_t)j * D : cgrp == 3 ? p.rwkv_v0 : nullptr;
+        f32x4 bv[2][2];
+#pragma unroll
+        for (int np = 0; np < 2; ++np) { const int n = cn0 + wc * 64 + np * 32 + 8 * fq;
+            bv[np][0] = bias ? *(const f32x4*)(bias + n) : (f32x4){0.f, 0.f, 0.f, 0.f}; bv[np][1] = bias ? *(const f32x4*)(bias + n + 4) : (f32x4){0.f, 0.f, 0.f, 0.f}; }
 #pragma unroll
         for (int mf = 0; mf < 4; ++mf) {
             const int m = cm0 + wr * 64 + mf * 16 + fr;
 #pragma unroll
-            for (int nf = 0; nf < 4; ++nf) {
-                const int n = cn0 + wc * 64 + nf * 16 + 4 * fq;
-                f32x4 v = acc[mf][nf];
-                if (bias) v = v + *(const f32x4*)(bias + n);
-                if (cgrp != 2) { v[0] = sigmoidf_(v[0]); v[1] = sigmoidf_(v[1]); v[2] = sigmoidf_(v[2]); v[3] = sigmoidf_(v[3]); }
-                if (cgrp == 0) v = v * 0.60653066f;
-                u32x2 w; w.x = pack2(v[0], v[1]); w.y = pack2(v[2], v[3]);
-                *(u32x2*)(O + (size_t)m * D + n) = w;
+            for (int np = 0; np < 2; ++np) {
+                const int n = cn0 + wc * 64 + np * 32 + 8 * fq;
+                f32x4 v0 = acc[mf][2 * np], v1 = acc[mf][2 * np + 1];
+                v0 = v0 + bv[np][0]; v1 = v1 + bv[np][1];
+                if (cgrp != 2) {
+#pragma unroll
+                    for (int e = 0; e < 4; ++e) { v0[e] = sigmoidf_(v0[e]); v1[e] = sigmoidf_(v1[e]); } }
+                if (cgrp == 0) { v0 = v0 * 0.60653066f; v1 = v1 * 0.60653066f; }
+                u32x4 w; w.x = pack2(v0[0], v0[1]); w.y = pack2(v0[2], v0[3]); w.z = pack2(v1[0], v1[1]); w.w = pack2(v1[2], v1[3]);
+                *(u32x4*)(O + (size_t)m * D + n) = w;
             }
         }
     }
@@ -941,7 +965,6 @@
     float* cwl = (float*)(smem + 118528);
     float* Tinv = (float*)(smem + 124672);
     bf16_t* AmB = qs;
-    bf16_t* XT = ks;
     const bf16_t* PROJ = p.RA;
     int c8 = tid & 15, rg = tid >> 4, r0 = 2 * rg;
     const int G = ogrid(), bid = obid();
@@ -953,22 +976,32 @@
     auto load_raw = [&](int q) {
         int b, h, n; item_of(q, b, h, n);
         const int c = (n == 0) ? 16 : 64, tstart = (n == 0) ? 0 : 16 + 64 * (n - 1);
-#pragma unroll
-        for (int part = 0; part < 3; ++part) {
-            const int col = part * 1024 + h * 128 + c8 * 8;
-#pragma unroll
-            for (int i = 0; i < 5; ++i) {
-                const int r = r0 - 3 + i, t = tstart + r;
-                u32x4 v = {0u, 0u, 0u, 0u};
-                if (t >= 0 && r < c) v = *(const u32x4*)(PROJ + (size_t)(b * LP + t) * GIN_LD + col);
-                rawp[part][i] = v;
-            }
-        }
-#pragma unroll
-        for (int rr = 0; rr < 2; ++rr) {
-            const int r = r0 + rr;
-            abp[2 * rr] = 0.f; abp[2 * rr + 1] = 0.f;
-            if (r < c) { abp[2 * rr] = p.AB[(size_t)(b * LP + tstart + r) * 16 + h]; abp[2 * rr + 1] = p.AB[(size_t)(b * LP + tstart + r) * 16 + 8 + h]; }
+        if (n > 0) {
+            const bf16_t* src = PROJ + (size_t)(b * LP + tstart + r0 - 3) * GIN_LD + h * 128 + c8 * 8;
+#pragma unroll
+            for (int part = 0; part < 3; ++part)
+#pragma unroll
+                for (int i = 0; i < 5; ++i) rawp[part][i] = *(const u32x4*)(src + (size_t)i * GIN_LD + part * 1024);
+            const float* ab = p.AB + (size_t)(b * LP + tstart + r0) * 16 + h;
+            abp[0] = ab[0]; abp[1] = ab[8]; abp[2] = ab[16]; abp[3] = ab[24];
+        } else {
+#pragma unroll
+            for (int part = 0; part < 3; ++part) {
+                const int col = part * 1024 + h * 128 + c8 * 8;
+#pragma unroll
+                for (int i = 0; i < 5; ++i) {
+                    const int r = r0 - 3 + i, t = tstart + r;
+                    u32x4 v = {0u, 0u, 0u, 0u};
+                    if (t >= 0 && r < c) v = *(const u32x4*)(PROJ + (size_t)(b * LP + t) * GIN_LD + col);
+                    rawp[part][i] = v;
+                }
+            }
+#pragma unroll
+            for (int rr = 0; rr < 2; ++rr) {
+                const int r = r0 + rr;
+                abp[2 * rr] = 0.f; abp[2 * rr + 1] = 0.f;
+                if (r < c) { abp[2 * rr] = p.AB[(size_t)(b * LP + tstart + r) * 16 + h]; abp[2 * rr + 1] = p.AB[(size_t)(b * LP + tstart + r) * 16 + 8 + h]; }
+            }
         }
     };
     int cur_h = -1; float Aexp = 0.f, dtb = 0.f;
@@ -1075,39 +1108,27 @@
                 for (int jf = 0; jf < 4; ++jf) {
                     if (jf <= ifr) {
                         const bf16x8 yf = *(const bf16x8*)(ks + (jf * 16 + fr) * 136 + kk * 32 + fq * 8);
-                        acc[jf] = __builtin_amdgcn_mfma_f32_16x16x32_bf16(xf, yf, acc[jf], 0, 0, 0);
+                        acc[jf] = __builtin_amdgcn_mfma_f32_16x16x32_bf16(yf, xf, acc[jf], 0, 0, 0);
                     }
                 }
             }
+            const int i = ifr * 16 + fr; const float Gi = Gs[i], bi = betas[i];
 #pragma unroll
             for (int jf = 0; jf < 4; ++jf) {
-                const int jc = jf * 16 + fr; const float Gj = Gs[jc];
+                const int jc0 = jf * 16 + 4 * fq; const f32x4 Gj = *(const f32x4*)(Gs + jc0);
+                f32x4 o;
 #pragma unroll
                 for (int reg = 0; reg < 4; ++reg) {
-                    const int i = ifr * 16 + 4 * fq + reg;
-                    const float dec = __expf(Gs[i] - Gj);
-                    if (mat == 0) { Am[i * 68 + jc] = (i > jc) ? betas[i] * acc[jf][reg] * dec : 0.f; }
-                    else { const float v = (i >= jc) ? acc[jf][reg] * dec : 0.f; *(bf16_t*)(rec + 65536 + ((size_t)i * 64 + (jc & ~31) + perm32k(jc & 31)) * 2) = (bf16_t)f2bf(v); }
+                    const int jc = jc0 + reg;
+                    const float dec = __expf(Gi - Gj[reg]);
+                    o[reg] = (mat == 0) ? ((i > jc) ? bi * acc[jf][reg] * dec : 0.f) : ((i >= jc) ? acc[jf][reg] * dec : 0.f);
                 }
-            }
-        }
-        lds_barrier();
-        {
-            const int k = tid >> 2, jq = tid & 3;
-            u32x4 o0, o1;
-#pragma unroll
-            for (int e = 0; e < 8; ++e) {
-                const int ja = jq * 16 + 2 * e, jb = ja + 1;
-                const float va = bf2f(ks[ja * 136 + k]) * __expf(glast - Gs[ja]), vb = bf2f(ks[jb * 136 + k]) * __expf(glast - Gs[jb]);
-                if (e < 4) o0[e] = pack2(va, vb); else o1[e - 4] = pack2(va, vb);
-            }
-            { const int jb32 = (jq >> 1) * 32, hh = jq & 1;
-              u32x2 g0; g0.x = o0[0]; g0.y = o0[1]; u32x2 g1; g1.x = o0[2]; g1.y = o0[3]; u32x2 g2; g2.x = o1[0]; g2.y = o1[1]; u32x2 g3; g3.x = o1[2]; g3.y = o1[3];
-              char* kb_ = rec + 49152 + ((size_t)k * 64 + jb32 + 4 * hh) * 2;
-              *(u32x2*)(kb_) = g0; *(u32x2*)(kb_ + 16) = g1; *(u32x2*)(kb_ + 32) = g2; *(u32x2*)(kb_ + 48) = g3; }
-        }
+                if (mat == 0) *(f32x4*)(Am + i * 68 + jc0) = o;
+                else { u32x2 w; w.x = pack2(o[0], o[1]); w.y = pack2(o[2], o[3]); *(u32x2*)(rec + 65536 + ((size_t)i * 64 + (jc0 & ~31) + perm32k(jc0 & 31)) * 2) = w; }
+            }
+        }
+        lds_barrier();
         if (tid == 0) p.GL[item] = __expf(glast);
-        lds_barrier();
         if (wid == 0) {
             const int bk = lane >> 4, cidx = lane & 15;
             float tcol[16];
@@ -1122,42 +1143,59 @@
             for (int i = 0; i < 16; ++i) Tinv[(bk * 16 + i) * 16 + cidx] = tcol[i];
         } else {
             for (int idx = tid - 64; idx < 64 * 32; idx += NTH - 64) { const int i = idx >> 5, j2 = (idx & 31) * 2; *(unsigned*)(AmB + i * 72 + j2) = pack2(-Am[i * 68 + j2], -Am[i * 68 + j2 + 1]); }
-        }
-        lds_barrier();
-#pragma unroll 1
-        for (int blk = 0; blk < 4; ++blk) {
-#pragma unroll
-            for (int c2 = 0; c2 < 2; ++c2) {
-                const int ct = wid * 2 + c2;
-                f32x4 xacc = {0.f, 0.f, 0.f, 0.f};
-#pragma unroll
-                for (int kq = 0; kq < 4; ++kq) {
-                    const float av = Tinv[(blk * 16 + fr) * 16 + 4 * kq + fq];
-                    const float bv = rhs[(16 * blk + 4 * kq + fq) * 256 + ct * 16 + fr];
-                    xacc = __builtin_amdgcn_mfma_f32_16x16x4f32(av, bv, xacc, 0, 0, 0);
+            for (int kit = tid - 64; kit < 512; kit += NTH - 64) {
+                const int k = kit >> 2, jq = kit & 3;
+                u32x4 o0, o1;
+#pragma unroll
+                for (int e = 0; e < 8; ++e) {
+                    const int ja = jq * 16 + 2 * e, jb = ja + 1;
+                    const float va = bf2f(ks[ja * 136 + k]) * __expf(glast - Gs[ja]), vb = bf2f(ks[jb * 136 + k]) * __expf(glast - Gs[jb]);
+                    if (e < 4) o0[e] = pack2(va, vb); else o1[e - 4] = pack2(va, vb);
                 }
-#pragma unroll
-                for (int reg = 0; reg < 4; ++reg) rhs[(16 * blk + 4 * fq + reg) * 256 + ct * 16 + fr] = xacc[reg];
-                u32x2 xt; xt.x = pack2(xacc[0], xacc[1]); xt.y = pack2(xacc[2], xacc[3]);
-                *(u32x2*)(XT + (ct * 16 + fr) * 24 + 4 * fq) = xt;
-            }
-            lds_barrier();
-            if (blk < 3) {
-                const int ntile = (3 - blk) * 16;
-                for (int tl = wid; tl < ntile; tl += 8) {
-                    const int rt = blk + 1 + (tl >> 4), ct = tl & 15;
-                    f32x4 cacc;
-#pragma unroll
-                    for (int reg = 0; reg < 4; ++reg) cacc[reg] = rhs[(rt * 16 + 4 * fq + reg) * 256 + ct * 16 + fr];
-                    u32x4 az = {0u, 0u, 0u, 0u}, bz = az;
-                    if (fq < 2) { az = *(const u32x4*)(AmB + (rt * 16 + fr) * 72 + 16 * blk + 8 * fq); bz = *(const u32x4*)(XT + (ct * 16 + fr) * 24 + 8 * fq); }
-                    cacc = __builtin_amdgcn_mfma_f32_16x16x32_bf16(__builtin_bit_cast(bf16x8, az), __builtin_bit_cast(bf16x8, bz), cacc, 0, 0, 0);
-#pragma unroll
-                    for (int reg = 0; reg < 4; ++reg) rhs[(rt * 16 + 4 * fq + reg) * 256 + ct * 16 + fr] = cacc[reg];
+                { const int jb32 = (jq >> 1) * 32, hh = jq & 1;
+                  u32x2 g0; g0.x = o0[0]; g0.y = o0[1]; u32x2 g1; g1.x = o0[2]; g1.y = o0[3]; u32x2 g2; g2.x = o1[0]; g2.y = o1[1]; u32x2 g3; g3.x = o1[2]; g3.y = o1[3];
+                  char* kb_ = rec + 49152 + ((size_t)k * 64 + jb32 + 4 * hh) * 2;
+                  *(u32x2*)(kb_) = g0; *(u32x2*)(kb_ + 16) = g1; *(u32x2*)(kb_ + 32) = g2; *(u32x2*)(kb_ + 48) = g3; }
+            }
+        }
+        lds_barrier();
+        {
+            f32x4 C[4][2];
+#pragma unroll
+            for (int rt = 0; rt < 4; ++rt)
+#pragma unroll
+                for (int c2 = 0; c2 < 2; ++c2)
+#pragma unroll
+                    for (int reg = 0; reg < 4; ++reg) C[rt][c2][reg] = rhs[(rt * 16 + 4 * fq + reg) * 256 + (wid * 2 + c2) * 16 + fr];
+#pragma unroll
+            for (int blk = 0; blk < 4; ++blk) {
+                const f32x4 tv = *(const f32x4*)(Tinv + (blk * 16 + fr) * 16 + 4 * fq);
+                u32x4 xb[2];
+#pragma unroll
+                for (int c2 = 0; c2 < 2; ++c2) {
+                    f32x4 xacc = {0.f, 0.f, 0.f, 0.f};
+#pragma unroll
+                    for (int s2 = 0; s2 < 4; ++s2) xacc = __builtin_amdgcn_mfma_f32_16x16x4f32(tv[s2], C[blk][c2][s2], xacc, 0, 0, 0);
+                    C[blk][c2] = xacc;
+                    xb[c2] = (u32x4){pack2(xacc[0], xacc[1]), pack2(xacc[2], xacc[3]), 0u, 0u};
                 }
-                lds_barrier();
-            }
-        }
+#pragma unroll
+                for (int rt = blk + 1; rt < 4; ++rt) {
+                    const u32x2 a2 = *(const u32x2*)(AmB + (rt * 16 + fr) * 72 + 16 * blk + 4 * fq);
+                    const u32x4 az = {a2.x, a2.y, 0u, 0u};
+#pragma unroll
+                    for (int c2 = 0; c2 < 2; ++c2)
+                        C[rt][c2] = __builtin_amdgcn_mfma_f32_16x16x32_bf16(__builtin_bit_cast(bf16x8, az), __builtin_bit_cast(bf16x8, xb[c2]), C[rt][c2], 0, 0, 0);
+                }
+            }
+#pragma unroll
+            for (int rt = 0; rt < 4; ++rt)
+#pragma unroll
+                for (int c2 = 0; c2 < 2; ++c2)
+#pragma unroll
+                    for (int reg = 0; reg < 4; ++reg) rhs[(rt * 16 + 4 * fq + reg) * 256 + (wid * 2 + c2) * 16 + fr] = C[rt][c2][reg];
+        }
+        lds_barrier();
 #pragma unroll
         for (int qq = 0; qq < 2; ++qq) {
             const int ch = tid + qq * NTH;
@@ -1254,6 +1292,7 @@
 #pragma unroll
                 for (int f = 0; f < 4; ++f) { xw[k2][f] = xfrag(WN, 16 * f + fr, 272, 32 * (2 * kb + k2), fq); xq[k2][f] = xfrag(QG, 16 * f + fr, 272, 32 * (2 * kb + k2), fq); }
             __builtin_amdgcn_sched_barrier(0);
+            __builtin_amdgcn_s_setprio(1);
 #pragma unroll
             for (int k2 = 0; k2 < 2; ++k2)
 #pragma unroll
@@ -1261,6 +1300,7 @@
                     vn[f] = __builtin_amdgcn_mfma_f32_16x16x32_bf16(xw[k2][f], Sb[2 * kb + k2], vn[f], 0, 0, 0);
                     o[f] = __builtin_amdgcn_mfma_f32_16x16x32_bf16(xq[k2][f], Sb[2 * kb + k2], o[f], 0, 0, 0);
                 }
+            __builtin_amdgcn_s_setprio(0);
             __builtin_amdgcn_sched_barrier(0);
         }
         bf16x8 Vb[2];
@@ -1272,6 +1312,7 @@
 #pragma unroll
                 for (int f = 0; f < 4; ++f) { xm[js][f] = xfrag(QKM, 16 * f + fr, 144, 32 * js, fq); xk0[js][f] = xfrag(KDT, 16 * f + fr, 144, 32 * js, fq); }
             __builtin_amdgcn_sched_barrier(0);
+            __builtin_amdgcn_s_setprio(1);
 #pragma unroll
             for (int js = 0; js < 2; ++js)
 #pragma unroll
@@ -1282,6 +1323,7 @@
 #pragma unroll
                 for (int js = 0; js < 2; ++js) S[kf] = __builtin_amdgcn_mfma_f32_16x16x32_bf16(xk0[js][kf], Vb[js], S[kf], 0, 0, 0);
             }
+            __builtin_amdgcn_s_setprio(0);
             __builtin_amdgcn_sched_barrier(0);
         }
         {
@@ -1427,10 +1469,10 @@
         else {
             for (int it = bid - 64; it < 1024; it += G - 64) gdn_sample_item(p, j, it, smem);
             lds_barrier();
-            if (j == 0) prep_phase(p, smem, p.pad0, p.pad1, bid - 64, G - 64); else prep_phase(p, smem, p.pad1, p.njobs, bid - 64, G - 64);
+            if (j == 0) prep_phase(p, smem, p.pad2, p.pad1, bid - 64, G - 64); else prep_phase(p, smem, p.pad1, p.njobs, bid - 64, G - 64);
         }
     } else {
-        if (j == 0) prep_phase(p, smem, p.pad0, p.pad1, bid, G); else prep_phase(p, smem, p.pad1, p.njobs, bid, G);
+        if (j == 0) prep_phase(p, smem, p.pad2, p.pad1, bid, G); else prep_phase(p, smem, p.pad1, p.njobs, bid, G);
         lds_barrier();
         for (int it = bid; it < 64; it += G) gdn_scan_prompt_item(p, j, it, smem);
         for (int it = bid; it < 1024; it += G) gdn_sample_item(p, j, it, smem);
@@ -1438,32 +1480,39 @@
 }
 
 constexpr size_t RWB = (size_t)MPAD * D * 2;
-constexpr int TOKF = 352;
+constexpr int TOKF = 320;
+constexpr int VYS = 36;
 __device__ __forceinline__ float row8_sum(float x) {
     x = dpp_add<0xB1>(x); x = dpp_add<0x4E>(x); x = dpp_add<0x141>(x);
     return x;
 }
-struct RVec { f32x4 w0, w1, a0, a1, f0, f1, k0, k1, r0, r1; float vv; };
-__device__ __forceinline__ void rvec_load(RVec& V, const float* tb, int k8, int rw) {
-    V.w0 = *(const f32x4*)(tb + k8); V.w1 = *(const f32x4*)(tb + k8 + 4);
+struct RVec { f32x4 k0, k1, f0, f1, a0, a1, r0, r1; };
+__device__ __forceinline__ void rvec_load(RVec& V, const float* tb, int k8) {
+    V.f0 = *(const f32x4*)(tb + 128 + k8); V.f1 = *(const f32x4*)(tb + 128 + k8 + 4);
     V.a0 = *(const f32x4*)(tb + 64 + k8); V.a1 = *(const f32x4*)(tb + 64 + k8 + 4);
-    V.f0 = *(const f32x4*)(tb + 128 + k8); V.f1 = *(const f32x4*)(tb + 128 + k8 + 4);
+    V.r0 = *(const f32x4*)(tb + 256 + k8); V.r1 = *(const f32x4*)(tb + 256 + k8 + 4);
     V.k0 = *(const f32x4*)(tb + 192 + k8); V.k1 = *(const f32x4*)(tb + 192 + k8 + 4);
-    V.r0 = *(const f32x4*)(tb + 256 + k8); V.r1 = *(const f32x4*)(tb + 256 + k8 + 4);
-    V.vv = tb[320 + rw];
-}
-__device__ __forceinline__ float rvec_step(f32x4& S0, f32x4& S1, const RVec& V) {
-    const f32x4 d = S0 * V.k0 + S1 * V.k1;
-    const float sa = row8_sum((d[0] + d[1]) + (d[2] + d[3]));
-    const f32x4 P0 = S0 * V.w0 + V.f0 * V.vv, P1 = S1 * V.w1 + V.f1 * V.vv;
-    S0 = P0 - V.a0 * sa; S1 = P1 - V.a1 * sa;
-    const f32x4 e = S0 * V.r0 + S1 * V.r1;
-    return row8_sum((e[0] + e[1]) + (e[2] + e[3]));
+}
+#define RW_SB __builtin_amdgcn_sched_barrier(0)
+#define RW_STEP(VV, vvs, EIN, EOUT, YOUT) { \
+    const f32x4 d_ = S0 * VV.k0 + S1 * VV.k1; const f32x2 eh_ = (f32x2){EIN[0], EIN[1]} + (f32x2){EIN[2], EIN[3]}; RW_SB; \
+    const f32x2 dh_ = (f32x2){d_[0], d_[1]} + (f32x2){d_[2], d_[3]}; float ey_ = eh_[0] + eh_[1]; float ds_ = dh_[0] + dh_[1]; RW_SB; \
+    f32x4 P0_ = VV.f0 * vvs + S0; asm volatile("" : "+v"(P0_)); ds_ = dpp_add<0xB1>(ds_); ey_ = dpp_add<0xB1>(ey_); RW_SB; \
+    f32x4 P1_ = VV.f1 * vvs + S1; asm volatile("" : "+v"(P1_)); ds_ = dpp_add<0x4E>(ds_); ey_ = dpp_add<0x4E>(ey_); RW_SB; \
+    ds_ = dpp_add<0x141>(ds_); ey_ = dpp_add<0x141>(ey_); RW_SB; \
+    asm volatile("" : "+v"(ey_)); YOUT = ey_; RW_SB; \
+    S0 = P0_ + VV.a0 * ds_; S1 = P1_ + VV.a1 * ds_; EOUT = S0 * VV.r0 + S1 * VV.r1; RW_SB; }
+__device__ __forceinline__ float rvec_yred(const f32x4 e) {
+    const f32x2 eh = (f32x2){e[0], e[1]} + (f32x2){e[2], e[3]};
+    float y = row8_sum(eh[0] + eh[1]);
+    asm volatile("" : "+v"(y));
+    return y;
 }
 __device__ __forceinline__ void rwkv_scan_stream(CParams& p, int j, int h, int half, int m0, int ntok, int seglen, int seq0, char* smem) {
     const int tid = otid(), lane = tid & 63, wid = tid >> 6;
     float* bufs = (float*)smem;
-    float* ybuf = (float*)(smem + 2 * 32 * TOKF * 4);
+    float* vbuf = (float*)(smem + 2 * 32 * TOKF * 4);
+    float* ybuf = (float*)(smem + 2 * 32 * TOKF * 4 + 2 * 32 * VYS * 4);
     const bf16_t* C1 = p.RA;
     const bf16_t* E = (const bf16_t*)p.RB; const bf16_t* AA = (const bf16_t*)(p.RB + RWB); const bf16_t* VM = (const bf16_t*)(p.RB + 3 * RWB);
     bf16_t* YRAW = (bf16_t*)(p.RB + 4 * RWB);
@@ -1472,6 +1521,7 @@
         const int pt = tid - 256, ptok = pt >> 3, c8 = (pt & 7) * 8, col = h * 64 + c8;
         const f32x4 kk0 = *(const f32x4*)(p.rwkv_k_k + (size_t)j * D + col), kk1 = *(const f32x4*)(p.rwkv_k_k + (size_t)j * D + col + 4);
         const f32x4 ka0 = *(const f32x4*)(p.rwkv_k_a + (size_t)j * D + col), ka1 = *(const f32x4*)(p.rwkv_k_a + (size_t)j * D + col + 4);
+        const f32x4 rq0 = *(const f32x4*)(p.rwkv_r_k + (size_t)j * D + col), rq1 = *(const f32x4*)(p.rwkv_r_k + (size_t)j * D + col + 4);
         u32x4 rr_, rk_, rv_, re_, ra_, rm_, rf_;
         auto load_raw = [&](int ch) {
             int tk = ch * 32 + ptok; if (tk > ntok - 1) tk = ntok - 1;
@@ -1480,7 +1530,7 @@
             re_ = *(const u32x4*)(E + m * D + col); ra_ = *(const u32x4*)(AA + m * D + col);
             if (j == 1) { rm_ = *(const u32x4*)(VM + m * D + col); rf_ = *(const u32x4*)(p.VFIRST + m * D + col); }
         };
-        auto prep_write = [&](float* buf) {
+        auto prep_write = [&](int bi, int chn) {
             float r[8], k[8], v[8], e[8], a[8];
 #pragma unroll
             for (int q = 0; q < 4; ++q) {
@@ -1500,34 +1550,53 @@
             for (int q = 0; q < 8; ++q) { kkr[q] = k[q] * (q < 4 ? kk0[q] : kk1[q - 4]); ss += kkr[q] * kkr[q]; }
             ss = row8_sum(ss);
             const float rn = rsqrtf(ss + 1e-6f);
+            const int pl = pt & 63;
+            {
+                float bs = 0.f;
+#pragma unroll
+                for (int q = 0; q < 8; ++q) bs += r[q] * (k[q] * (1.f + (a[q] - 1.f) * (q < 4 ? ka0[q] : ka1[q - 4]))) * (q < 4 ? rq0[q] : rq1[q - 4]);
+                bs = row8_sum(bs);
+                const int tkb = chn * 32 + ptok;
+                if (half == 0 && (pt & 7) == 0 && tkb < ntok) p.BON[(size_t)(m0 + tkb) * 16 + h] = bs;
+            }
             f32x4 o[10];
 #pragma unroll
             for (int q = 0; q < 8; ++q) {
+                float ce = e[q];
+                ce += __int_as_float(__builtin_amdgcn_update_dpp(0, __float_as_int(ce), 0x118, 0xf, 0xf, true));
+                const float up = __shfl(ce, (pl & 32) + 8 + (pl & 7));
+                if (pl & 16) ce += up;
+                const float Wm = __expf(-ce), Wp = __expf(ce), Wpv = __expf(e[q] - ce);
                 const float kkq = kkr[q] * rn, ka = (q < 4 ? ka0[q] : ka1[q - 4]);
-                o[0 + (q >> 2)][q & 3] = __expf(-e[q]);
-                o[2 + (q >> 2)][q & 3] = kkq * a[q];
-                o[4 + (q >> 2)][q & 3] = k[q] * (1.f + (a[q] - 1.f) * ka);
-                o[6 + (q >> 2)][q & 3] = kkq;
-                o[8 + (q >> 2)][q & 3] = r[q];
-            }
-            float* tb = buf + ptok * TOKF;
+                o[0 + (q >> 2)][q & 3] = Wm;
+                o[2 + (q >> 2)][q & 3] = -(kkq * a[q]) * Wp;
+                o[4 + (q >> 2)][q & 3] = k[q] * (1.f + (a[q] - 1.f) * ka) * Wp;
+                o[6 + (q >> 2)][q & 3] = kkq * Wpv;
+                o[8 + (q >> 2)][q & 3] = r[q] * Wm;
+            }
+            float* tb = bufs + bi * 32 * TOKF + ptok * TOKF;
 #pragma unroll
             for (int q = 0; q < 5; ++q) { *(f32x4*)(tb + q * 64 + c8) = o[2 * q]; *(f32x4*)(tb + q * 64 + c8 + 4) = o[2 * q + 1]; }
-            if ((c8 >> 5) == half) { *(f32x4*)(tb + 320 + (c8 & 31)) = (f32x4){v[0], v[1], v[2], v[3]}; *(f32x4*)(tb + 320 + (c8 & 31) + 4) = (f32x4){v[4], v[5], v[6], v[7]}; }
+            if ((c8 >> 5) == half) {
+                float* vi = vbuf + bi * 32 * VYS + (c8 & 31) * VYS + ptok;
+#pragma unroll
+                for (int q = 0; q < 8; ++q) vi[q * VYS] = v[q];
+            }
         };
         load_raw(0);
-        prep_write(bufs);
+        prep_write(0, 0);
+        if (1 < nch) load_raw(1);
         lds_barrier();
         for (int ch = 0; ch < nch; ++ch) {
-            if (ch + 1 < nch) { load_raw(ch + 1); prep_write(bufs + ((ch + 1) & 1) * 32 * TOKF); }
+            if (ch + 1 < nch) { prep_write((ch + 1) & 1, ch + 1); if (ch + 2 < nch) load_raw(ch + 2); }
             lds_barrier();
-            const float* yb = ybuf + (ch & 1) * 1024;
+            const float* yb = ybuf + (ch & 1) * 32 * VYS;
             const int nt = (ntok - ch * 32) < 32 ? (ntok - ch * 32) : 32;
             const int tk = pt >> 3, r4 = (pt & 7) * 4;
             if (tk < nt) {
                 const size_t m = (size_t)m0 + ch * 32 + tk;
-                const f32x4 yv = *(const f32x4*)(yb + tk * 32 + r4);
-                u32x2 w; w.x = pack2(yv[0], yv[1]); w.y = pack2(yv[2], yv[3]);
+                const float y0 = yb[r4 * VYS + tk], y1 = yb[(r4 + 1) * VYS + tk], y2 = yb[(r4 + 2) * VYS + tk], y3 = yb[(r4 + 3) * VYS + tk];
+                u32x2 w; w.x = pack2(y0, y1); w.y = pack2(y2, y3);
                 *(u32x2*)(YRAW + m * D + h * 64 + half * 32 + r4) = w;
             }
         }
@@ -1539,38 +1608,49 @@
         };
         __builtin_amdgcn_s_setprio(3);
         f32x4 S0 = {0.f, 0.f, 0.f, 0.f}, S1 = {0.f, 0.f, 0.f, 0.f}, N0 = S0, N1 = S0;
-        const bool carried = (seq0 >= 8);
+        const bool carried = (seglen < ntok);
         if (carried) { const float* sp = state_ptr(seq0, false); N0 = *(const f32x4*)sp; N1 = *(const f32x4*)(sp + 4); }
         lds_barrier();
-        int seg = 0, tin = 0;
+        int seg = 0;
         for (int ch = 0; ch < nch; ++ch) {
             const float* buf = bufs + (ch & 1) * 32 * TOKF;
-            float* yb = ybuf + (ch & 1) * 1024;
+            const float* vb = vbuf + (ch & 1) * 32 * VYS + rw * VYS;
+            float* yb = ybuf + (ch & 1) * 32 * VYS + rw * VYS;
             const int nt = (ntok - ch * 32) < 32 ? (ntok - ch * 32) : 32;
-            RVec VA, VB, VC, VD;
-            rvec_load(VA, buf, k8, rw); rvec_load(VB, buf + TOKF, k8, rw); rvec_load(VC, buf + 2 * TOKF, k8, rw);
+            RVec VA, VB;
+            rvec_load(VA, buf, k8);
+            f32x4 vn = *(const f32x4*)vb;
+            f32x4 ep = {0.f, 0.f, 0.f, 0.f}, e0, e1, e2;
+            float ya = 0.f, yb_ = 0.f, yc = 0.f, yd;
             for (int t = 0; t < nt; t += 4) {
-                if (tin == 0) {
+                if (carried) {
                     S0 = N0; S1 = N1;
-                    if (carried && (seg + 1) * seglen < ntok) { const float* sp = state_ptr(seq0 + seg + 1, false); N0 = *(const f32x4*)sp; N1 = *(const f32x4*)(sp + 4); }
+                    if ((seg + 1) * seglen < ntok) { const float* sp = state_ptr(seq0 + seg + 1, false); N0 = *(const f32x4*)sp; N1 = *(const f32x4*)(sp + 4); }
                 }
-                rvec_load(VD, buf + (t + 3) * TOKF, k8, rw);
-                yb[t * 32 + rw] = rvec_step(S0, S1, VA);
-                rvec_load(VA, buf + (t + 4) * TOKF, k8, rw);
-                yb[(t + 1) * 32 + rw] = rvec_step(S0, S1, VB);
-                rvec_load(VB, buf + (t + 5) * TOKF, k8, rw);
-                yb[(t + 2) * 32 + rw] = rvec_step(S0, S1, VC);
-                rvec_load(VC, buf + (t + 6) * TOKF, k8, rw);
-                yb[(t + 3) * 32 + rw] = rvec_step(S0, S1, VD);
-                tin += 4;
-                if (tin == seglen) {
+                const f32x4 vc = vn;
+                vn = *(const f32x4*)(vb + t + 4);
+                const f32x4 wg0 = *(const f32x4*)(buf + (t + 3) * TOKF + k8), wg1 = *(const f32x4*)(buf + (t + 3) * TOKF + k8 + 4);
+                rvec_load(VB, buf + (t + 1) * TOKF, k8); RW_SB;
+                RW_STEP(VA, vc[0], ep, e0, yd);
+                if ((lane & 7) == 0) *(f32x4*)(yb + (t > 0 ? t - 4 : 32)) = (f32x4){ya, yb_, yc, yd};
+                rvec_load(VA, buf + (t + 2) * TOKF, k8); RW_SB;
+                RW_STEP(VB, vc[1], e0, e1, ya);
+                rvec_load(VB, buf + (t + 3) * TOKF, k8); RW_SB;
+                RW_STEP(VA, vc[2], e1, e2, yb_);
+                rvec_load(VA, buf + (t + 4) * TOKF, k8); RW_SB;
+                RW_STEP(VB, vc[3], e2, ep, yc);
+                S0 = S0 * wg0; S1 = S1 * wg1;
+                if (carried) {
                     float* so = state_ptr(seq0 + seg, true);
                     *(f32x4*)so = S0; *(f32x4*)(so + 4) = S1;
-                    tin = 0; ++seg;
+                    ++seg;
                 }
             }
+            yd = rvec_yred(ep);
+            if ((lane & 7) == 0) *(f32x4*)(yb + nt - 4) = (f32x4){ya, yb_, yc, yd};
             lds_barrier();
         }
+        if (!carried) { float* so = state_ptr(seq0, true); *(f32x4*)so = S0; *(f32x4*)(so + 4) = S1; }
         __builtin_amdgcn_s_setprio(0);
     }
     lds_barrier();
@@ -1587,28 +1667,26 @@
     const bf16_t* YRAW = (const bf16_t*)(p.RB + 4 * RWB);
     bf16_t* YG = p.HN;
     const int c4 = (tid & 15) * 4;
-    struct Raw { u32x2 ry, rr, rk, rv, ra, rg, rm, rf; };
+    struct Raw { u32x2 ry, rv, rg, rm, rf; float bon; };
     auto load = [&](Raw& R, int base) {
         const int it = base + (tid >> 4), m = it >> 4, h = it & 15, col = h * 64 + c4;
         const size_t mm = (size_t)m;
-        R.ry = *(const u32x2*)(YRAW + mm * D + col); R.rr = *(const u32x2*)(C1 + mm * R1_N + col); R.rk = *(const u32x2*)(C1 + mm * R1_N + 1024 + col);
-        R.rv = *(const u32x2*)(C1 + mm * R1_N + 2048 + col); R.ra = *(const u32x2*)(AA + mm * D + col); R.rg = *(const u32x2*)(GATE + mm * D + col);
+        R.ry = *(const u32x2*)(YRAW + mm * D + col); R.rv = *(const u32x2*)(C1 + mm * R1_N + 2048 + col); R.rg = *(const u32x2*)(GATE + mm * D + col);
+        R.bon = p.BON[mm * 16 + h];
         if (j == 1) { R.rm = *(const u32x2*)(VM + mm * D + col); R.rf = *(const u32x2*)(p.VFIRST + mm * D + col); }
     };
     const int stride = ogrid() * 32;
     int base = obid() * 32;
-    Raw cur, nxt;
+    Raw cur, nxt, nx2;
     if (base < T * 16) load(cur, base);
+    if (base + stride < T * 16) load(nxt, base + stride);
     for (; base < T * 16; base += stride) {
-        if (base + stride < T * 16) load(nxt, base + stride);
+        if (base + 2 * stride < T * 16) load(nx2, base + 2 * stride);
         const int it = base + (tid >> 4), m = it >> 4, h = it & 15, col = h * 64 + c4;
         const size_t mm = (size_t)m;
-        const u32x2 ry = cur.ry, rr = cur.rr, rk = cur.rk, rv = cur.rv, ra = cur.ra, rg = cur.rg;
+        const u32x2 ry = cur.ry, rv = cur.rv, rg = cur.rg;
         f32x4 y = {lo16(ry.x), hi16(ry.x), lo16(ry.y), hi16(ry.y)};
-        f32x4 r = {lo16(rr.x), hi16(rr.x), lo16(rr.y), hi16(rr.y)};
-        f32x4 k = {lo16(rk.x), hi16(rk.x), lo16(rk.y), hi16(rk.y)};
         f32x4 v = {lo16(rv.x), hi16(rv.x), lo16(rv.y), hi16(rv.y)};
-        f32x4 a = {lo16(ra.x), hi16(ra.x), lo16(ra.y), hi16(ra.y)};
         f32x4 g = {lo16(rg.x), hi16(rg.x), lo16(rg.y), hi16(rg.y)};
         if (j == 1) {
             const u32x2 rm = cur.rm, rf = cur.rf;
@@ -1616,18 +1694,15 @@
             f32x4 vf = {lo16(rf.x), hi16(rf.x), lo16(rf.y), hi16(rf.y)};
             v = v + (vf - v) * vm;
         }
-        const f32x4 kav = *(const f32x4*)(p.rwkv_k_a + (size_t)j * D + col), rkv = *(const f32x4*)(p.rwkv_r_k + (size_t)j * D + col);
         const f32x4 lw = *(const f32x4*)(p.rwkv_ln_w + (size_t)j * D + col), lb = *(const f32x4*)(p.rwkv_ln_b + (size_t)j * D + col);
-        const f32x4 kf = k * (1.f + (a - 1.f) * kav);
         const float mu = row16_sum(y[0] + y[1] + y[2] + y[3]) * (1.f / 64.f);
         const f32x4 yc = y - mu;
         const float var = row16_sum(yc[0] * yc[0] + yc[1] * yc[1] + yc[2] * yc[2] + yc[3] * yc[3]) * (1.f / 64.f);
-        const f32x4 t3 = r * kf * rkv;
-        const float bon = row16_sum(t3[0] + t3[1] + t3[2] + t3[3]);
+        const float bon = cur.bon;
         const f32x4 o = (yc * rsqrtf(var + 64e-5f) * lw + lb + v * bon) * g;
         u32x2 w; w.x = pack2(o[0], o[1]); w.y = pack2(o[2], o[3]);
         *(u32x2*)(YG + mm * D + col) = w;
-        cur = nxt;
+        cur = nxt; nxt = nx2;
     }
 }
 
@@ -1678,7 +1753,7 @@
         }
         }
 #if !MULTI_LAUNCH
-        if (ph + 1 < ph_end) { if (ph == ph_begin) grid.sync(); else xcd_barrier(xb); }
+        if (ph + 1 < ph_end) { if (ph_begin < 0) grid.sync(); else xcd_barrier(xb); }
 #endif
     }
 }
@@ -1728,7 +1803,7 @@
     p.wo_t = (bf16_t*)carve((size_t)2 * D * D * 2);
     p.up_t = (bf16_t*)carve((size_t)4 * 2 * DFF * D * 2);
     p.down_t = (bf16_t*)carve((size_t)4 * D * DFF * 2);
-    p.X = (float*)carve((size_t)MPAD * D * 4);
+    p.X = (bf16_t*)carve((size_t)MPAD * D * 2);
     p.HN = (bf16_t*)carve((size_t)MPAD * D * 2);
     p.RA = (bf16_t*)carve((size_t)MPAD * GIN_LD * 2);
     p.RB = carve((size_t)5 * MPAD * D * 2);
@@ -1739,6 +1814,7 @@
     p.AB = (float*)scarve((size_t)MPAD * 16 * 4);
     p.SHIFT = (bf16_t*)scarve((size_t)NSEQ * D * 2);
     p.GL = (float*)scarve((size_t)64 * NCHUNK * 4);
+    p.BON = (float*)scarve((size_t)MPAD * 16 * 4);
     p.l1t = (bf16_t*)scarve((size_t)2 * 768 * 2048 * 2);
     int nj = 0;
     auto jobx = [&](const float* src, bf16_t* dst, int K, int N, int Kd, int Nd, int ld, const float* scale, int smode) {
@@ -1768,16 +1844,18 @@
         lora(in(28) + (size_t)j * D * 160, 160, 256, 256, 5);
         lora(in(36), j == 1 ? 32 : 0, 128, 512, 3);
         lora(in(36), 0, 128, 640, 3);
-        job(in(24) + (size_t)j * 64 * D, p.w2t + (size_t)j * D * 64, 64, D, 64, D);
-        job(in(27) + (size_t)j * 64 * D, p.a2t + (size_t)j * D * 64, 64, D, 64, D);
-        job(in(29) + (size_t)j * 160 * D, p.g2t + (size_t)j * D * 192, 160, D, 192, D);
+        jobx(in(24) + (size_t)j * 64 * D, p.w2t + (size_t)j * D * 64, 64, D, 64, D, 64, nullptr, 16);
+        jobx(in(27) + (size_t)j * 64 * D, p.a2t + (size_t)j * D * 64, 64, D, 64, D, 64, nullptr, 16);
+        jobx(in(29) + (size_t)j * 160 * D, p.g2t + (size_t)j * D * 192, 160, D, 192, D, 192, nullptr, 16);
         job(in(21) + (size_t)j * D * D, p.wo_t + (size_t)j * D * D, D, D, D, D);
     };
-    gdn_jobs(0); ffn_jobs(0);
+    gdn_jobs(0);
     p.pad0 = nj;
+    ffn_jobs(0);
+    p.pad2 = nj;
     rwkv_jobs(0); ffn_jobs(1); gdn_jobs(1);
     p.pad1 = nj;
-    ffn_jobs(2); rwkv_jobs(1); job(in(37), p.v2t, 32, D, 64, D); ffn_jobs(3);
+    ffn_jobs(2); rwkv_jobs(1); jobx(in(37), p.v2t, 32, D, 64, D, 64, nullptr, 16); ffn_jobs(3);
     p.njobs = nj;
 #if MULTI_LAUNCH
     for (int ph = 0; ph < NPHASES; ++ph) hipLaunchKernelGGL(mega_kernel, dim3(grid), dim3(NTH), SMEM_BYTES, stream, p, ph, ph + 1);
```
